# Performance work log

Measured on AMD Instinct MI355X. Metric: run time of the kernel, lower is better.

The kernel has to match this reference:

```python
"""Hybrid diffusion / flow-matching backbone: one inference step over DEPTH shared-weight layers.

Each layer: adaLN-modulated RMSNorm -> single combined input projection partitioned into
(2-D neighbourhood attention q/k/v | RWKV-7 r/k/v | Hyena x0/x1/v | 3 branch gates) ->
three parallel token mixers -> each branch projected to D_MODEL, merged by per-channel sigmoid
gates -> one output projection -> gated residual; then adaLN-modulated RMSNorm -> squared-ReLU MLP
-> gated residual. One final RMSNorm.

Inputs:
  x_prompt  (BATCH, SEQ, D_MODEL)          context tokens of new requests (modulated by c_ctx)
  x_sample  (DEC_BATCH, DEC_SEQ, D_MODEL)  noisy latent tokens, grid of width GRID_W
  cache_k, cache_v (DEC_BATCH, DEPTH, PAST_LEN, N_HEADS_A, HEAD_DIM_A) cached context keys / values
  state_wkv (DEC_BATCH, DEPTH, 2, N_HEADS_R, HEAD_DIM_R, HEAD_DIM_R) cached final context scan
            states of the RWKV-7 mixer, axis 2 = (forward, backward), state layout (value, key)
  c (DEC_BATCH, D_MODEL) conditioning vectors; c_ctx (D_MODEL,) learned context modulation vector
  followed by the weights (stacked over DEPTH).
Returns the tuple
  (y_prompt (BATCH, SEQ, D_MODEL),
   y_sample (DEC_BATCH, DEC_SEQ, D_MODEL),
   new_cache_k (BATCH, DEPTH, SEQ, N_HEADS_A, HEAD_DIM_A),
   new_cache_v (BATCH, DEPTH, SEQ, N_HEADS_A, HEAD_DIM_A),
   new_state_wkv (BATCH, DEPTH, 2, N_HEADS_R, HEAD_DIM_R, HEAD_DIM_R)).
"""
import math
import jax, jax.numpy as jnp
from jax import lax
import numpy as np

D_MODEL = 2048
BATCH = 32
SEQ = 256
DEPTH = 4
DEC_BATCH = 4
DEC_SEQ = 2048
PAST_LEN = 256

GRID_W = 64
WIN_R = 8
WIN_C = 16
N_HEADS_A = 16
HEAD_DIM_A = 64
W_A = N_HEADS_A * HEAD_DIM_A
Q_BLOCK = 128
N_HEADS_R = 16
HEAD_DIM_R = 64
W_R = N_HEADS_R * HEAD_DIM_R
LORA_W = 64
LORA_A = 64
LORA_G = 128
GN_EPS = 64e-5
W_C = 1024
POS_BANDS = 16
POS_EMB = 1 + 2 * POS_BANDS
FILTER_HIDDEN = 64
HY_TARGET = 1e-2
HY_FAST = 0.3
HY_SLOW = 1.5
D_FF = 4 * D_MODEL
N_MOD = 6
N_IN = 3 * W_A + 3 * W_R + 3 * W_C + 3 * D_MODEL
NORM_EPS = 1e-6
NEG_INF = -1e30


def rms_norm(x, g):
    xf = x.astype(jnp.float32)
    y = xf * lax.rsqrt(jnp.mean(xf * xf, -1, keepdims=True) + NORM_EPS)
    return (y * g.astype(jnp.float32)).astype(x.dtype)


def ada_modulation(cvec, w_mod, b_mod):
    m = jax.nn.silu(cvec) @ w_mod + b_mod
    return jnp.split(m[:, None, :], N_MOD, axis=-1)


def short_conv3(x, w, b):
    xp = jnp.pad(x, ((0, 0), (1, 1), (0, 0)))
    return xp[:, :-2] * w[0] + xp[:, 1:-1] * w[1] + xp[:, 2:] * w[2] + b


def attn_context(q, k, v):
    B, S, H, dh = q.shape
    nb = S // Q_BLOCK
    qb = jnp.moveaxis(q.reshape(B, nb, Q_BLOCK, H, dh), 1, 0)
    scale = HEAD_DIM_A ** -0.5

    def block(qi):
        s = jnp.einsum('bqhd,bkhd->bhqk', qi, k).astype(jnp.float32) * scale
        p = jax.nn.softmax(s, axis=-1).astype(v.dtype)
        return jnp.einsum('bhqk,bkhd->bqhd', p, v)

    o = lax.map(block, qb)
    return jnp.moveaxis(o, 0, 1).reshape(B, S, H * dh)


def na_indices(rows):
    wr = min(WIN_R, rows)
    r = np.arange(rows)
    r0 = np.clip(r - wr // 2, 0, rows - wr)
    key_rows = r0[:, None] + np.arange(wr)[None, :]
    dr = key_rows - r[:, None] + (WIN_R - 1)
    cq = np.arange(GRID_W)
    c0 = np.clip(cq - WIN_C // 2, 0, GRID_W - WIN_C)
    ck = np.arange(GRID_W)
    col_ok = (ck[None, :] >= c0[:, None]) & (ck[None, :] < c0[:, None] + WIN_C)
    dc = np.clip(ck[None, :] - cq[:, None], -(WIN_C - 1), WIN_C - 1) + (WIN_C - 1)
    mask = np.broadcast_to(col_ok[:, None, :], (GRID_W, wr, GRID_W)).reshape(GRID_W, wr * GRID_W)
    return wr, key_rows, dr, dc, mask


def attn_latent(q, k, v, k_ctx, v_ctx, rpb):
    B, L, H, dh = q.shape
    rows = L // GRID_W
    wr, key_rows, dr, dc, mask = na_indices(rows)
    nl = wr * GRID_W
    qg = q.reshape(B, rows, GRID_W, H, dh)
    kg = k.reshape(B, rows, GRID_W, H, dh)[:, key_rows].reshape(B, rows, nl, H, dh)
    vg = v.reshape(B, rows, GRID_W, H, dh)[:, key_rows].reshape(B, rows, nl, H, dh)
    scale = HEAD_DIM_A ** -0.5
    s_loc = jnp.einsum('brqhd,brkhd->bhrqk', qg, kg).astype(jnp.float32) * scale
    bias = rpb[:, dr[:, None, :, None], dc[None, :, None, :]]
    bias = bias.reshape(H, rows, GRID_W, nl).astype(jnp.float32)
    s_loc = jnp.where(mask, s_loc + bias[None], NEG_INF)
    s_ctx = jnp.einsum('brqhd,bkhd->bhrqk', qg, k_ctx).astype(jnp.float32) * scale
    p = jax.nn.softmax(jnp.concatenate([s_loc, s_ctx], -1), axis=-1).astype(v.dtype)
    o = (jnp.einsum('bhrqk,brkhd->brqhd', p[..., :nl], vg)
         + jnp.einsum('bhrqk,bkhd->brqhd', p[..., nl:], v_ctx))
    return o.reshape(B, L, H * dh)


def wkv_step(S, inp):
    r_t, w_t, k_t, v_t, kk_t, b_t = inp
    sa = jnp.einsum('behvk,behk->behv', S, -kk_t)
    S = S * w_t[..., None, :] + sa[..., None] * b_t[..., None, :] + v_t[..., None] * k_t[..., None, :]
    y = jnp.einsum('behvk,behk->behv', S, r_t)
    return S, y


def rwkv_branch(h, rkv, S0, lp):
    B, L, _ = h.shape
    f32 = jnp.float32
    heads = lambda t: t.reshape(t.shape[:-1] + (N_HEADS_R, HEAD_DIM_R))
    rkv = short_conv3(rkv, lp['wkv_conv_w'], lp['wkv_conv_b']).astype(f32)
    r, k, v = [heads(t) for t in jnp.split(rkv, 3, -1)]
    kk = k * heads(lp['wkv_k_k'].astype(f32))
    kk = kk * lax.rsqrt(jnp.sum(kk * kk, -1, keepdims=True) + 1e-12)
    lw = jnp.tanh(jnp.einsum('bld,edr->bler', h, lp['wkv_w1']).astype(f32))
    w_log = lp['wkv_w0'].astype(f32) + jnp.einsum('bler,erc->blec', lw, lp['wkv_w2'].astype(f32))
    decay = heads(jnp.exp(-jnp.exp(-jax.nn.softplus(-w_log) - 0.5)))
    la = jnp.einsum('bld,edr->bler', h, lp['wkv_a1']).astype(f32)
    a = heads(jax.nn.sigmoid(lp['wkv_a0'].astype(f32)
                             + jnp.einsum('bler,erc->blec', la, lp['wkv_a2'].astype(f32))))
    k_dir = k[:, :, None] * (1.0 + (a - 1.0) * heads(lp['wkv_k_a'].astype(f32)))
    kk_dir = jnp.broadcast_to(kk[:, :, None], a.shape)
    r_dir = jnp.broadcast_to(r[:, :, None], a.shape)
    v_dir = jnp.broadcast_to(v[:, :, None], a.shape)

    def orient(t):
        return jnp.stack([t[:, :, 0], jnp.flip(t[:, :, 1], 1)], 2)

    xs = tuple(jnp.moveaxis(orient(t), 1, 0)
               for t in (r_dir, decay, k_dir, v_dir, kk_dir, kk_dir * a))
    S_fin, ys = lax.scan(wkv_step, S0.astype(f32), xs)
    ys = jnp.moveaxis(ys, 0, 1)
    y = ys[:, :, 0] + jnp.flip(ys[:, :, 1], 1)
    mu = jnp.mean(y, -1, keepdims=True)
    var = jnp.mean(jnp.square(y - mu), -1, keepdims=True)
    yn = ((y - mu) * lax.rsqrt(var + GN_EPS)).reshape(B, L, W_R)
    yn = yn * lp['wkv_gn_g'].astype(f32) + lp['wkv_gn_b'].astype(f32)
    bonus = (jnp.sum(r * k * lp['wkv_r_k'].astype(f32), -1, keepdims=True) * v).reshape(B, L, W_R)
    g = (jax.nn.sigmoid(h @ lp['wkv_g1']) @ lp['wkv_g2']).astype(f32)
    return ((yn + bonus) * g).astype(h.dtype), S_fin


def hyena_pos_features(L):
    t = np.linspace(0.0, 1.0, L, dtype=np.float32)[:, None]
    w = 2.0 * np.pi * np.arange(L, dtype=np.float32)[:, None] / L
    f = np.linspace(1e-4, POS_BANDS - 1, POS_BANDS, dtype=np.float32)[None, :]
    z = np.concatenate([t, np.cos(f * w), -np.sin(f * w)], -1).astype(np.float32)
    dist = (np.abs(np.arange(L) - L // 2).astype(np.float32) / L)[:, None]
    deltas = np.abs(np.linspace(math.log(HY_TARGET) / HY_SLOW, math.log(HY_TARGET) / HY_FAST,
                                W_C, dtype=np.float32))[None, :]
    window = np.exp(-dist * deltas).astype(np.float32)
    return z, window


def hyena_branch(u, lp):
    B, L, _ = u.shape
    f32 = jnp.float32
    u = short_conv3(u, lp['hy_conv_w'], lp['hy_conv_b'])
    x0, x1, vv = jnp.split(u, 3, -1)
    z_pos, window = hyena_pos_features(L)
    freq = lp['hy_freq'].astype(f32)
    t = jnp.sin(freq * (z_pos @ lp['hy_f1'].astype(f32) + lp['hy_fb1'].astype(f32)))
    t = jnp.sin(freq * (t @ lp['hy_f2'].astype(f32) + lp['hy_fb2'].astype(f32)))
    filt = (t @ lp['hy_f3'].astype(f32)) * window
    filt = filt / (jnp.sum(jnp.abs(filt), 0, keepdims=True) + 1e-6)
    z = (vv * x1).astype(f32)
    n = 2 * L
    y = jnp.fft.irfft(jnp.fft.rfft(z, n=n, axis=1) * jnp.fft.rfft(filt, n=n, axis=0)[None],
                      n=n, axis=1)[:, L // 2: L // 2 + L]
    y = y + z * lp['hy_d'].astype(f32)
    return (x0.astype(f32) * y).astype(u.dtype)


def trunk_layer(x, cvec, lp, ctx_k=None, ctx_v=None, S0=None):
    B, L, _ = x.shape
    sh1, sc1, ga1, sh2, sc2, ga2 = ada_modulation(cvec, lp['w_mod'], lp['b_mod'])
    h = rms_norm(x, lp['ln1']) * (1.0 + sc1) + sh1
    proj = h @ lp['w_in']
    s1 = 3 * W_A
    s2 = s1 + 3 * W_R
    s3 = s2 + 3 * W_C
    qkv, rkv, hyu, gl = jnp.split(proj, [s1, s2, s3], -1)
    q, k, v = [t.reshape(B, L, N_HEADS_A, HEAD_DIM_A) for t in jnp.split(qkv, 3, -1)]
    if ctx_k is None:
        o_a = attn_context(q, k, v)
        S0 = jnp.zeros((B, 2, N_HEADS_R, HEAD_DIM_R, HEAD_DIM_R), jnp.float32)
    else:
        o_a = attn_latent(q, k, v, ctx_k, ctx_v, lp['rpb'])
    o_r, S_fin = rwkv_branch(h, rkv, S0, lp)
    o_c = hyena_branch(hyu, lp)
    g_a, g_r, g_c = jnp.split(jax.nn.sigmoid(gl), 3, -1)
    merged = g_a * (o_a @ lp['w_pa']) + g_r * (o_r @ lp['w_pr']) + g_c * (o_c @ lp['w_pc'])
    x = x + ga1 * (merged @ lp['w_out'])
    h2 = rms_norm(x, lp['ln2']) * (1.0 + sc2) + sh2
    f = jnp.square(jax.nn.relu(h2 @ lp['w_ff1'] + lp['b_ff1'])) @ lp['w_ff2'] + lp['b_ff2']
    x = x + ga2 * f
    return x, k, v, S_fin.astype(x.dtype)


def setup_inputs(seed: int = 0) -> dict:
    key = jax.random.key(seed)
    keys = iter(jax.random.split(key, 96))

    def nrm(shape, scale):
        return scale * jax.random.normal(next(keys), shape, jnp.float32)

    D = D_MODEL
    inp = {}
    inp['x_prompt'] = nrm((BATCH, SEQ, D), 1.0)
    inp['x_sample'] = nrm((DEC_BATCH, DEC_SEQ, D), 1.0)
    inp['cache_k'] = nrm((DEC_BATCH, DEPTH, PAST_LEN, N_HEADS_A, HEAD_DIM_A), 1.0)
    inp['cache_v'] = nrm((DEC_BATCH, DEPTH, PAST_LEN, N_HEADS_A, HEAD_DIM_A), 1.0)
    inp['state_wkv'] = nrm((DEC_BATCH, DEPTH, 2, N_HEADS_R, HEAD_DIM_R, HEAD_DIM_R), 0.5)
    inp['c'] = nrm((DEC_BATCH, D), 1.0)
    inp['c_ctx'] = nrm((D,), 1.0)
    inp['ln1_g'] = 1.0 + nrm((DEPTH, D), 0.01)
    inp['ln2_g'] = 1.0 + nrm((DEPTH, D), 0.01)
    inp['w_mod'] = nrm((DEPTH, D, N_MOD * D), 0.5 * D ** -0.5)
    inp['b_mod'] = nrm((DEPTH, N_MOD * D), 0.01)
    inp['w_in'] = nrm((DEPTH, D, N_IN), D ** -0.5)
    inp['rpb'] = nrm((DEPTH, N_HEADS_A, 2 * WIN_R - 1, 2 * WIN_C - 1), 0.1)
    inp['wkv_conv_w'] = nrm((DEPTH, 3, 3 * W_R), 0.5)
    inp['wkv_conv_b'] = nrm((DEPTH, 3 * W_R), 0.01)
    inp['wkv_w0'] = -1.0 + nrm((DEPTH, 2, W_R), 0.5)
    inp['wkv_w1'] = nrm((DEPTH, 2, D, LORA_W), D ** -0.5)
    inp['wkv_w2'] = nrm((DEPTH, 2, LORA_W, W_R), 0.1 * LORA_W ** -0.5)
    inp['wkv_a0'] = nrm((DEPTH, 2, W_R), 0.1)
    inp['wkv_a1'] = nrm((DEPTH, 2, D, LORA_A), D ** -0.5)
    inp['wkv_a2'] = nrm((DEPTH, 2, LORA_A, W_R), 0.1 * LORA_A ** -0.5)
    inp['wkv_g1'] = nrm((DEPTH, D, LORA_G), D ** -0.5)
    inp['wkv_g2'] = nrm((DEPTH, LORA_G, W_R), LORA_G ** -0.5)
    inp['wkv_k_k'] = 1.0 + nrm((DEPTH, W_R), 0.1)
    inp['wkv_k_a'] = 1.0 + nrm((DEPTH, W_R), 0.1)
    inp['wkv_r_k'] = nrm((DEPTH, N_HEADS_R, HEAD_DIM_R), 0.1)
    inp['wkv_gn_g'] = 1.0 + nrm((DEPTH, W_R), 0.01)
    inp['wkv_gn_b'] = nrm((DEPTH, W_R), 0.01)
    inp['hy_conv_w'] = nrm((DEPTH, 3, 3 * W_C), 0.5)
    inp['hy_conv_b'] = nrm((DEPTH, 3 * W_C), 0.01)
    inp['hy_f1'] = nrm((DEPTH, POS_EMB, FILTER_HIDDEN), POS_EMB ** -0.5)
    inp['hy_fb1'] = nrm((DEPTH, FILTER_HIDDEN), 0.1)
    inp['hy_f2'] = nrm((DEPTH, FILTER_HIDDEN, FILTER_HIDDEN), FILTER_HIDDEN ** -0.5)
    inp['hy_fb2'] = nrm((DEPTH, FILTER_HIDDEN), 0.1)
    inp['hy_freq'] = 1.0 + nrm((DEPTH, FILTER_HIDDEN), 0.1)
    inp['hy_f3'] = nrm((DEPTH, FILTER_HIDDEN, W_C), FILTER_HIDDEN ** -0.5)
    inp['hy_d'] = nrm((DEPTH, W_C), 1.0)
    inp['w_pa'] = nrm((DEPTH, W_A, D), W_A ** -0.5)
    inp['w_pr'] = nrm((DEPTH, W_R, D), W_R ** -0.5)
    inp['w_pc'] = nrm((DEPTH, W_C, D), W_C ** -0.5)
    inp['w_out'] = nrm((DEPTH, D, D), D ** -0.5)
    inp['w_ff1'] = nrm((DEPTH, D, D_FF), D ** -0.5)
    inp['b_ff1'] = nrm((DEPTH, D_FF), 0.01)
    inp['w_ff2'] = nrm((DEPTH, D_FF, D), D_FF ** -0.5)
    inp['b_ff2'] = nrm((DEPTH, D), 0.01)
    inp['final_g'] = 1.0 + nrm((D,), 0.01)
    return inp


def reference(x_prompt, x_sample, cache_k, cache_v, state_wkv, c, c_ctx,
              ln1_g, ln2_g, w_mod, b_mod, w_in, rpb,
              wkv_conv_w, wkv_conv_b, wkv_w0, wkv_w1, wkv_w2, wkv_a0, wkv_a1, wkv_a2,
              wkv_g1, wkv_g2, wkv_k_k, wkv_k_a, wkv_r_k, wkv_gn_g, wkv_gn_b,
              hy_conv_w, hy_conv_b, hy_f1, hy_fb1, hy_f2, hy_fb2, hy_freq, hy_f3, hy_d,
              w_pa, w_pr, w_pc, w_out, w_ff1, b_ff1, w_ff2, b_ff2, final_g):
    stacked = {
        'ln1': ln1_g, 'ln2': ln2_g, 'w_mod': w_mod, 'b_mod': b_mod, 'w_in': w_in, 'rpb': rpb,
        'wkv_conv_w': wkv_conv_w, 'wkv_conv_b': wkv_conv_b, 'wkv_w0': wkv_w0, 'wkv_w1': wkv_w1,
        'wkv_w2': wkv_w2, 'wkv_a0': wkv_a0, 'wkv_a1': wkv_a1, 'wkv_a2': wkv_a2,
        'wkv_g1': wkv_g1, 'wkv_g2': wkv_g2, 'wkv_k_k': wkv_k_k, 'wkv_k_a': wkv_k_a,
        'wkv_r_k': wkv_r_k, 'wkv_gn_g': wkv_gn_g, 'wkv_gn_b': wkv_gn_b,
        'hy_conv_w': hy_conv_w, 'hy_conv_b': hy_conv_b, 'hy_f1': hy_f1, 'hy_fb1': hy_fb1,
        'hy_f2': hy_f2, 'hy_fb2': hy_fb2, 'hy_freq': hy_freq, 'hy_f3': hy_f3, 'hy_d': hy_d,
        'w_pa': w_pa, 'w_pr': w_pr, 'w_pc': w_pc, 'w_out': w_out,
        'w_ff1': w_ff1, 'b_ff1': b_ff1, 'w_ff2': w_ff2, 'b_ff2': b_ff2,
    }
    yp = x_prompt
    ys = x_sample
    c_context = c_ctx[None, :]
    ks, vs, ss = [], [], []
    for l in range(DEPTH):
        lp = {name: arr[l] for name, arr in stacked.items()}
        yp, k_l, v_l, s_l = trunk_layer(yp, c_context, lp)
        ks.append(k_l)
        vs.append(v_l)
        ss.append(s_l)
        ys = trunk_layer(ys, c, lp, cache_k[:, l], cache_v[:, l], state_wkv[:, l])[0]
    y_prompt = rms_norm(yp, final_g)
    y_sample = rms_norm(ys, final_g)
    new_cache_k = jnp.stack(ks, 1)
    new_cache_v = jnp.stack(vs, 1)
    new_state_wkv = jnp.stack(ss, 1)
    return (y_prompt, y_sample, new_cache_k, new_cache_v, new_state_wkv)
```

## Files before the change

kernel.hip:

```cpp
#include <hip/hip_runtime.h>
#include <cstdio>
#include <cstdint>

#ifndef MK_MULTI
#define MK_MULTI 0
#endif

#define GAS __attribute__((address_space(1)))
#define LAS __attribute__((address_space(3)))
typedef unsigned short bf16;
typedef short bf16x8 __attribute__((ext_vector_type(8)));
typedef short s16x4 __attribute__((ext_vector_type(4)));
typedef float f32x4 __attribute__((ext_vector_type(4)));
typedef float f32x2 __attribute__((ext_vector_type(2)));
typedef float f32x16 __attribute__((ext_vector_type(16)));
typedef unsigned u32x4 __attribute__((ext_vector_type(4)));
typedef unsigned u32x2 __attribute__((ext_vector_type(2)));
typedef __bf16 bf16x2_t __attribute__((ext_vector_type(2)));

constexpr int D = 2048, DEPTH = 4, NPR = 8192  , M = 16384, DFF = 8192;
constexpr int NPROJ = 15872;
constexpr int COL_K = 1024, COL_V = 2048, COL_R = 3072, COL_X0 = 6144, COL_X1 = 7168, COL_VV = 8192, COL_GL = 9216, COL_LW = 15360, COL_G1A = 15488;
constexpr int L_P = 256, L_S = 2048;

enum { I_XP = 0, I_XS, I_CK, I_CV, I_ST, I_C, I_CCTX, I_LN1, I_LN2, I_WMOD, I_BMOD, I_WIN, I_RPB, I_CW, I_CB, I_W0, I_W1, I_W2, I_A0, I_A1, I_A2, I_G1, I_G2,
       I_KK, I_KA, I_RK, I_GNG, I_GNB, I_HCW, I_HCB, I_F1, I_FB1, I_F2, I_FB2, I_FREQ, I_F3, I_HD, I_WPA, I_WPR, I_WPC, I_WOUT, I_FF1, I_BFF1, I_FF2, I_BFF2, I_FING, N_INPUTS };

constexpr size_t OUT_X = 0, OUT_CK = 33554432, OUT_CV = 67108864, OUT_ST = 100663296, OUT_TOTAL = 117440512;

constexpr size_t MiB = 1u << 20;
constexpr size_t WS_CTL = 0, CTL_ZERO_BYTES = 1 * MiB;
constexpr size_t WS_WIN = 2 * MiB;
constexpr size_t WS_W2T = 250 * MiB;
constexpr size_t WS_WP = 260 * MiB;
constexpr size_t WS_WOUT = 308 * MiB;
constexpr size_t WS_WFF1 = 340 * MiB;
constexpr size_t WS_WFF2 = 468 * MiB;
constexpr size_t WS_H = 596 * MiB;
constexpr size_t WS_A = 660 * MiB;
constexpr size_t WS_PROJ = 724 * MiB;
constexpr size_t WS_OALL = 1220 * MiB;
constexpr size_t WS_DEC = 1316 * MiB;
constexpr size_t WS_G = 1444 * MiB;
constexpr size_t WS_TIL = 1476 * MiB;
constexpr size_t WS_CK = 1764 * MiB;
constexpr size_t WS_CV = 1772 * MiB;
constexpr size_t WS_FS = 1780 * MiB;
constexpr size_t WS_FP = 1797 * MiB;
constexpr size_t WS_ZT = 1800 * MiB;
constexpr size_t WS_MOD = 1832 * MiB;
constexpr size_t WS_T2 = 1833 * MiB;
constexpr size_t WS_BONUS = 1837 * MiB;
constexpr size_t WS_TINV = 1838 * MiB;
constexpr size_t WS_Q = WS_TINV;
constexpr size_t WS_WTB = 1870 * MiB;
constexpr size_t WS_END = 1874 * MiB;
constexpr int TILP = 576;
constexpr int LPS = 2120, LPP = 328;

constexpr int CW_BAR = 4096;
constexpr int CW_FNORM = 32768;

constexpr int LDS_SCRATCH = 131072, LDSCTL_OFF = 131072, LDS_BYTES = 147456;

#define LDS_WAIT() asm volatile("s_waitcnt lgkmcnt(0)" ::: "memory")
#define VM_WAIT() asm volatile("s_waitcnt vmcnt(0)" ::: "memory")
__device__ __forceinline__ unsigned cvtpk(float lo, float hi) { f32x2 v = {lo, hi}; bf16x2_t b = __builtin_convertvector(v, bf16x2_t); return __builtin_bit_cast(unsigned, b); }
__device__ __forceinline__ bf16 f2bf(float f) { return (bf16)(cvtpk(f, 0.f) & 0xffffu); }
__device__ __forceinline__ float bf2f(bf16 b) { return __uint_as_float(((unsigned)b) << 16); }
__device__ __forceinline__ float bflo(unsigned w) { return __uint_as_float(w << 16); }
__device__ __forceinline__ float bfhi(unsigned w) { return __uint_as_float(w & 0xffff0000u); }
#define DPPF(v, ctrl) __int_as_float(__builtin_amdgcn_update_dpp(0, __float_as_int(v), (ctrl), 0xf, 0xf, false))
__device__ __forceinline__ float wave_sum(float v) {
    v += DPPF(v, 0xB1); v += DPPF(v, 0x4E); v += DPPF(v, 0x141); v += DPPF(v, 0x140);
    const float a = __int_as_float(__builtin_amdgcn_readlane(__float_as_int(v), 0)), b = __int_as_float(__builtin_amdgcn_readlane(__float_as_int(v), 16)),
                c = __int_as_float(__builtin_amdgcn_readlane(__float_as_int(v), 32)), d = __int_as_float(__builtin_amdgcn_readlane(__float_as_int(v), 48));
    return (a + b) + (c + d);
}
__device__ __forceinline__ float xor32(float v, int lane) { return __int_as_float(__builtin_amdgcn_ds_bpermute((lane ^ 32) << 2, __float_as_int(v))); }
__device__ __forceinline__ int lane_id() { return (int)__builtin_amdgcn_mbcnt_hi(~0u, __builtin_amdgcn_mbcnt_lo(~0u, 0u)); }
__device__ __forceinline__ float sigmoidf_(float x) { return 1.0f / (1.0f + __expf(-x)); }

#define XB_TMO      128
#define XB_XCNT(j)  (256  + 64 * (j))
#define XB_XSUB(j)  (1280 + 64 * (j))
#define XB_XGEN(j)  (2304 + 64 * (j))
#define XB_TOP      3328
#define XB_TOPGEN   3392
#define XCD_BAR_WORDS 3456
#define XB_SPIN_CAP (1u << 20)
__device__ __forceinline__ unsigned xb_ld(unsigned* p)              { return __hip_atomic_load(p, __ATOMIC_RELAXED, __HIP_MEMORY_SCOPE_AGENT); }
__device__ __forceinline__ unsigned xb_add(unsigned* p, unsigned v) { return __hip_atomic_fetch_add(p, v, __ATOMIC_RELAXED, __HIP_MEMORY_SCOPE_AGENT); }
__device__ __forceinline__ unsigned xb_xcc_id() { return (unsigned)__builtin_amdgcn_s_getreg((3 << 11) | 20) & 0xFu; }
#define XB_SPIN(cond, bar) do { unsigned _sp = 0; while (cond) { __builtin_amdgcn_s_sleep(1); \
    if ((++_sp & 255u) == 0u) { if (xb_ld(&(bar)[XB_TMO])) break; if (_sp > XB_SPIN_CAP) { atomicAdd(&(bar)[XB_TMO], 1u); break; } } } } while (0)
struct XcdBarrier { unsigned* bar; unsigned x; volatile LAS unsigned* st; int wave; };
__device__ __forceinline__ XcdBarrier xcd_barrier_post(unsigned* bar, volatile LAS unsigned* st, int wave) {
    XcdBarrier b; b.bar = bar; b.x = xb_xcc_id(); b.st = st; b.wave = wave;
    if (wave == 0 && lane_id() == 0) (void)xb_add(&bar[XB_XCNT(b.x)], 1u);
    return b;
}
__device__ __forceinline__ void xcd_barrier_complete(unsigned* bar, unsigned x, unsigned& nloc, unsigned& nx) {
    const unsigned G = gridDim.x * gridDim.y * gridDim.z;
    unsigned sum, cnt, mine, sp = 0u;
    for (;;) {
        sum = 0u; cnt = 0u; mine = 0u;
#pragma unroll
        for (unsigned j = 0; j < 16; ++j) { const unsigned c = xb_ld(&bar[XB_XCNT(j)]); sum += c; cnt += (c > 0u) ? 1u : 0u; mine = (j == x) ? c : mine; }
        if (sum == G) break;
        __builtin_amdgcn_s_sleep(1);
        if ((++sp & 255u) == 0u) { if (xb_ld(&bar[XB_TMO])) break; if (sp > XB_SPIN_CAP) { atomicAdd(&bar[XB_TMO], 1u); break; } }
    }
    nloc = mine > 0u ? mine : 1u; nx = cnt > 0u ? cnt : 1u;
}
__device__ __forceinline__ void xcd_barrier(const XcdBarrier& b) {
    asm volatile("s_waitcnt vmcnt(0)" ::: "memory");
    __syncthreads();
    if (b.wave == 0 && lane_id() == 0) {
        unsigned* bar = b.bar; asm volatile("" : "+s"(bar));
        __builtin_amdgcn_s_waitcnt(0);
        unsigned nloc = b.st[0], nx = b.st[1];
        if (nloc == 0u) { xcd_barrier_complete(bar, b.x, nloc, nx); b.st[0] = nloc; b.st[1] = nx; }
        const unsigned old = xb_add(&bar[XB_XSUB(b.x)], 1u);
        const unsigned gen = old / nloc;
        if (old + 1u == (gen + 1u) * nloc) {
            __builtin_amdgcn_fence(__ATOMIC_RELEASE, "agent");
            asm volatile("s_waitcnt vmcnt(0)" ::: "memory");
            const unsigned og = xb_add(&bar[XB_TOP], 1u);
            const unsigned tg = og / nx;
            if (og + 1u == (tg + 1u) * nx) xb_add(&bar[XB_TOPGEN], 1u);
            else XB_SPIN(xb_ld(&bar[XB_TOPGEN]) == tg, bar);
            __builtin_amdgcn_fence(__ATOMIC_ACQUIRE, "agent");
            xb_add(&bar[XB_XGEN(b.x)], 1u);
            asm volatile("s_waitcnt vmcnt(0)" ::: "memory");
        } else {
            XB_SPIN(xb_ld(&bar[XB_XGEN(b.x)]) == gen, bar);
            __builtin_amdgcn_fence(__ATOMIC_ACQUIRE, "agent");
            asm volatile("s_waitcnt vmcnt(0)" ::: "memory");
        }
    }
    __syncthreads();
}

struct Args { const float* in[N_INPUTS]; float* out; unsigned char* ws; int ph_lo, ph_hi; };
struct Frame {
    LAS unsigned char* lds;
    int tid, lane, wave, G, bid;
};
constexpr int LDS_ARGT = 131072 + 1024;
__device__ __forceinline__ const float* INP(const Frame& F, int k) {
    const LAS unsigned* t = (const LAS unsigned*)(F.lds + LDS_ARGT) + 2 * k;
    const unsigned lo = __builtin_amdgcn_readfirstlane(t[0]), hi = __builtin_amdgcn_readfirstlane(t[1]);
    return (const float*)(((unsigned long long)hi << 32) | lo);
}
__device__ __forceinline__ float* OUTP(const Frame& F) { return (float*)INP(F, 46); }
__device__ __forceinline__ unsigned char* WSP(const Frame& F) { return (unsigned char*)INP(F, 47); }

namespace pg8 {
constexpr int BM = 256, BK = 64, HALF = 128, HTB = HALF * BK * 2, STAGE_BYTES = 8 * HTB, NXCD = 8, WGM = 4;
__host__ __device__ __forceinline__ int lds_byte(int r, int c) { const int st = (r >> 4) * 2 + (c >> 5), rr = r & 15, cc = c & 31, ob = rr * 64 + cc * 2; return st * 1024 + (ob ^ (((ob >> 9) & 1) << 5)); }
__host__ __device__ __forceinline__ void stage_rc(int b, int& R, int& C) { const int st = b / 1024, sb = b % 1024, swz = sb ^ (((sb >> 9) & 1) << 5); R = (st >> 1) * 16 + swz / 64; C = (st & 1) * 32 + (swz % 64) / 2; }
__host__ __device__ __forceinline__ int perm32(int rho) { const int n = rho >> 4, i = rho & 15; return 8 * (i >> 2) + 4 * n + (i & 3); }

struct Unit { int pm, pn, br; };
struct Gemm { const bf16* A; const bf16* Bt; int lda, ldb, K; int a_br_stride  , a_pair_off  , b_br_tiles  ; };

struct Order {
    int nM, nN, nwg, G, c, nbr;
    __device__ void init(int Mrows, int N, int G_, int c_, int nbr_) { nM = Mrows / BM; nN = N / BM; nwg = nM * nN; G = G_; c = c_; nbr = nbr_; }
    __device__ bool next(int i, Unit& u) const {
        const int it = i / nbr; u.br = i - it * nbr;
        const long L = (long)it * G + c; if (L >= nwg) return false;
        int wgid = (int)L; { const int q = nwg / NXCD, r = nwg % NXCD, xcd = wgid % NXCD, off = wgid / NXCD; wgid = (xcd < r ? xcd * (q + 1) : r * (q + 1) + (xcd - r) * q) + off; }
        const int nig = WGM * nN, gid = wgid / nig, fm = gid * WGM, gsz = (nM - fm) < WGM ? (nM - fm) : WGM;
        u.pm = fm + ((wgid % nig) % gsz); u.pn = (wgid % nig) / gsz; return true;
    }
};
struct Order5 {
    Order o;
    __device__ void init(int Mrows, int G_, int c_) { o.init(Mrows, 20 * BM, G_, c_, 1); }
    __device__ bool next(int i, Unit& u) const { if (!o.next(i, u)) return false; u.br = u.pn >> 2; u.pn &= 3; return true; }
};

template <class Epi, class Sched>
__device__ __forceinline__ void gemm_phase(LAS unsigned char* lds, const Gemm g, const Sched& S, const Epi& E, int wave) {
    int tid = wave * 64 + lane_id(); asm volatile("" : "+v"(tid));
    const int wid = __builtin_amdgcn_readfirstlane(tid >> 6), lane = tid & 63, wr = wid >> 2, wc = wid & 3, fr = lane & 15, fq = lane >> 4;
    const int K = g.K; int nt = K / BK; asm volatile("" : "+s"(nt));
    unsigned voffA[2], voffB[2];
#pragma unroll
    for (int i = 0; i < 2; ++i) { int R, C; stage_rc(tid * 16 + i * 8192, R, C); const int Rb = Epi::PERM ? ((R & ~31) + perm32(R & 31)) : R;
        voffA[i] = (unsigned)(R * g.lda + C) * 2u; voffB[i] = (unsigned)(Rb * g.ldb + C) * 2u; }
    const size_t kstep = (size_t)(BK * 2);
    const size_t hstepA = (size_t)HALF * g.lda * 2, hstepB = (size_t)HALF * g.ldb * 2;
    const unsigned ldsw = (unsigned)wid * 1024u;
    const int aoff = lds_byte(wr * 64 + fr, fq * 8), boff = lds_byte(wc * 32 + fr, fq * 8);
#define PG8_APTR(u) ((const char*)g.A + ((size_t)(u).pm * 256 * g.lda + (size_t)(u).br * g.a_br_stride + (size_t)((u).br >> 1) * g.a_pair_off) * 2)
#define PG8_BPTR(u) ((const char*)g.Bt + ((size_t)((u).br * g.b_br_tiles + (u).pn) * 256 * g.ldb) * 2)
#define PG8_SA(b, h) (((b) * 2 + (h)) * HTB)
#define PG8_SB(b, h) ((4 + (b) * 2 + (h)) * HTB)
#define PG8_STAGE(bufoff, gbase, voff) do { _Pragma("unroll") for (int _i = 0; _i < 2; ++_i) \
        __builtin_amdgcn_global_load_lds((const unsigned*)((const char*)(gbase) + (voff)[_i]), (LAS unsigned*)(lds + (bufoff) + ldsw + _i * 8192), 16, 0, 0); } while (0)
#define PG8_LDA(dst, b, h) do { _Pragma("unroll") for (int m = 0; m < 4; ++m) _Pragma("unroll") for (int k = 0; k < 2; ++k) dst[m][k] = *(const LAS bf16x8*)(lds + PG8_SA(b, h) + aoff + m * 2048 + k * 1024); } while (0)
#define PG8_LDB(dst, b, h) do { _Pragma("unroll") for (int n = 0; n < 2; ++n) _Pragma("unroll") for (int k = 0; k < 2; ++k) dst[n][k] = *(const LAS bf16x8*)(lds + PG8_SB(b, h) + boff + n * 2048 + k * 1024); } while (0)
#define PG8_MMA(ai, bj, At, Bt) do { __builtin_amdgcn_s_setprio(1); _Pragma("unroll") for (int m = 0; m < 4; ++m) _Pragma("unroll") for (int n = 0; n < 2; ++n) _Pragma("unroll") for (int k = 0; k < 2; ++k) \
        acc[ai][bj][m][n] = __builtin_amdgcn_mfma_f32_16x16x32_bf16(Bt[n][k], At[m][k], acc[ai][bj][m][n], 0, 0, 0); __builtin_amdgcn_s_setprio(0); } while (0)
#define PG8_WAIT_V(n) asm volatile("s_waitcnt vmcnt(" #n ")" ::: "memory")
#define PG8_WAIT_L(n) asm volatile("s_waitcnt lgkmcnt(" #n ")" ::: "memory")
#define PG8_BAR __builtin_amdgcn_s_barrier()
#define PG8_SCHED __builtin_amdgcn_sched_barrier(0)
    Unit cur, nxt; int ui = 0;
    if (!S.next(0, cur)) return;
    f32x4 acc[2][2][4][2];
#pragma unroll
    for (int a = 0; a < 2; ++a)
#pragma unroll
        for (int b = 0; b < 2; ++b)
#pragma unroll
            for (int m = 0; m < 4; ++m)
#pragma unroll
                for (int n = 0; n < 2; ++n) acc[a][b][m][n] = (f32x4){0.f, 0.f, 0.f, 0.f};
    bf16x8 At[4][2], B0[2][2], B1[2][2];
    const char* cA = PG8_APTR(cur); const char* cB = PG8_BPTR(cur);
    PG8_STAGE(PG8_SB(0, 0), cB, voffB); PG8_STAGE(PG8_SB(0, 1), cB + hstepB, voffB); PG8_STAGE(PG8_SA(0, 0), cA, voffA); PG8_STAGE(PG8_SA(0, 1), cA + hstepA, voffA);
    if (wr == 1) PG8_BAR;
    PG8_WAIT_V(2); PG8_BAR;
    PG8_STAGE(PG8_SB(1, 0), cB + kstep, voffB); PG8_STAGE(PG8_SA(1, 0), cA + kstep, voffA); PG8_STAGE(PG8_SB(1, 1), cB + hstepB + kstep, voffB);
    PG8_WAIT_V(6); PG8_BAR;
    for (;;) {
        const bool has_next = S.next(ui + 1, nxt);
        const char* nA = has_next ? PG8_APTR(nxt) : cA; const char* nB = has_next ? PG8_BPTR(nxt) : cB;
#pragma unroll 1
        for (int t = 0; t < nt; t += 2) {
            const bool last = (t == nt - 2);
            const char* a1 = cA + (size_t)(t + 1) * kstep;
            const char* a2 = last ? nA : cA + (size_t)(t + 2) * kstep; const char* b2 = last ? nB : cB + (size_t)(t + 2) * kstep;
            const char* a3 = a2 + kstep; const char* b3 = b2 + kstep;
            PG8_LDB(B0, 0, 0); PG8_LDB(B1, 0, 1); PG8_SCHED; PG8_LDA(At, 0, 0); PG8_STAGE(PG8_SA(1, 1), a1 + hstepA, voffA);
            PG8_WAIT_V(8); PG8_WAIT_L(0); PG8_BAR; PG8_MMA(0, 0, At, B0); PG8_MMA(0, 1, At, B1); PG8_BAR; PG8_SCHED;
            PG8_LDA(At, 0, 1); PG8_STAGE(PG8_SB(0, 0), b2, voffB); PG8_STAGE(PG8_SB(0, 1), b2 + hstepB, voffB); PG8_STAGE(PG8_SA(0, 0), a2, voffA);
            PG8_WAIT_V(8); PG8_WAIT_L(0); PG8_BAR; PG8_MMA(1, 0, At, B0); PG8_MMA(1, 1, At, B1); PG8_BAR; PG8_SCHED;
            PG8_LDB(B0, 1, 0); PG8_LDB(B1, 1, 1); PG8_SCHED; PG8_LDA(At, 1, 0); PG8_STAGE(PG8_SA(0, 1), a2 + hstepA, voffA);
            PG8_WAIT_V(8); PG8_WAIT_L(0); PG8_BAR; PG8_MMA(0, 0, At, B0); PG8_MMA(0, 1, At, B1); PG8_BAR; PG8_SCHED;
            PG8_LDA(At, 1, 1); PG8_STAGE(PG8_SB(1, 0), b3, voffB); PG8_STAGE(PG8_SB(1, 1), b3 + hstepB, voffB); PG8_STAGE(PG8_SA(1, 0), a3, voffA);
            PG8_WAIT_V(8); PG8_WAIT_L(0); PG8_BAR; PG8_MMA(1, 0, At, B0); PG8_MMA(1, 1, At, B1); PG8_BAR; PG8_SCHED;
        }
        if (wr == 0) PG8_BAR;
        E(acc, cur, wr, wc, fr, fq);
        if (!has_next) break;
#pragma unroll
        for (int a = 0; a < 2; ++a)
#pragma unroll
            for (int b = 0; b < 2; ++b)
#pragma unroll
                for (int m = 0; m < 4; ++m)
#pragma unroll
                    for (int n = 0; n < 2; ++n) acc[a][b][m][n] = (f32x4){0.f, 0.f, 0.f, 0.f};
        cur = nxt; cA = nA; cB = nB; ++ui;
        if (wr == 1) PG8_BAR;
    }
    PG8_WAIT_V(0);
    PG8_BAR;
#undef PG8_APTR
#undef PG8_BPTR
#undef PG8_SA
#undef PG8_SB
#undef PG8_STAGE
#undef PG8_LDA
#undef PG8_LDB
#undef PG8_MMA
#undef PG8_WAIT_V
#undef PG8_WAIT_L
#undef PG8_BAR
#undef PG8_SCHED
}

__device__ __forceinline__ float mrow_sel(int row) { return 0.f; }
__device__ __forceinline__ int modrow(int row) { return row < NPR ? 0 : 1 + ((row - NPR) >> 11); }

struct EpiProj {
    static constexpr bool PERM = true;
    bf16* proj; float* outk; float* outv; int layer;
    __device__ __forceinline__ void operator()(const f32x4 (&acc)[2][2][4][2], const Unit& u, int wr, int wc, int fr, int fq) const {
        { int t_ = lane_id(); asm volatile("" : "+v"(t_)); fr = t_ & 15; fq = (t_ >> 4) & 3; }
        const int row0 = u.pm * BM + wr * 64 + fr, colb = u.pn * BM + wc * 32 + 8 * fq;
        const int mode = (u.pn == 60) ? 1 : (u.pn == 61 ? 2 : ((u.pn >= 36) ? 3 : 0));
        const bool kv = (u.pm < 32) && (u.pn >= 4) && (u.pn < 12);
#pragma unroll
        for (int ai = 0; ai < 2; ++ai)
#pragma unroll
            for (int m = 0; m < 4; ++m) {
                const int row = row0 + ai * HALF + m * 16;
                bf16* rowp = proj + (size_t)row * NPROJ + colb;
#pragma unroll
                for (int bj = 0; bj < 2; ++bj) {
                    f32x4 v0 = acc[ai][bj][m][0], v1 = acc[ai][bj][m][1];
                    if (mode == 1) { if (colb + bj * HALF < COL_G1A) {
#pragma unroll
                        for (int j = 0; j < 4; ++j) { v0[j] = tanhf(v0[j]); v1[j] = tanhf(v1[j]); } } }
                    else if (mode == 3) {
#pragma unroll
                        for (int j = 0; j < 4; ++j) { v0[j] = sigmoidf_(v0[j]); v1[j] = sigmoidf_(v1[j]); } }
                    else if (mode == 2) { const bool act = (colb + bj * HALF) < 15744;
#pragma unroll
                        for (int j = 0; j < 4; ++j) { v0[j] = act ? sigmoidf_(v0[j]) : 0.f; v1[j] = act ? sigmoidf_(v1[j]) : 0.f; } }
                    u32x4 w; w.x = cvtpk(v0[0], v0[1]); w.y = cvtpk(v0[2], v0[3]); w.z = cvtpk(v1[0], v1[1]); w.w = cvtpk(v1[2], v1[3]);
                    *(u32x4*)(rowp + bj * HALF) = w;
                    if (kv) { const int col = colb + bj * HALF; float* ob = (u.pn < 8) ? outk : outv; const int ch = col - ((u.pn < 8) ? COL_K : COL_V);
                        float* dst = ob + ((size_t)(((row >> 8) * 4 + layer) * 256 + (row & 255))) * 1024 + ch;
                        *(f32x4*)dst = v0; *(f32x4*)(dst + 4) = v1; }
                }
            }
    }
};
struct EpiLora2 {
    static constexpr bool PERM = true;
    bf16* dec; bf16* abuf; bf16* gbuf; const float* w0; const float* a0;
    __device__ __forceinline__ void operator()(const f32x4 (&acc)[2][2][4][2], const Unit& u, int wr, int wc, int fr, int fq) const {
        { int t_ = lane_id(); asm volatile("" : "+v"(t_)); fr = t_ & 15; fq = (t_ >> 4) & 3; }
        const int row0 = u.pm * BM + wr * 64 + fr, colb = u.pn * BM + wc * 32 + 8 * fq;
        const int br = u.br, e = br & 1;
        const float* bsrc = (br < 2) ? w0 + e * 1024 : a0 + e * 1024;
#pragma unroll
        for (int bj = 0; bj < 2; ++bj)
#pragma unroll
            for (int n = 0; n < 2; ++n) {
                const int ch = colb + bj * HALF + 4 * n;
                f32x4 b0 = (f32x4){0.f, 0.f, 0.f, 0.f};
                if (br < 4) b0 = *(const f32x4*)(bsrc + ch);
#pragma unroll
                for (int ai = 0; ai < 2; ++ai)
#pragma unroll
                    for (int m = 0; m < 4; ++m) {
                        const int row = row0 + ai * HALF + m * 16;
                        f32x4 v0 = acc[ai][bj][m][n] + b0;
                        if (br < 2) {
#pragma unroll
                            for (int j = 0; j < 4; ++j) v0[j] = -0.6065306597126334f * sigmoidf_(v0[j]);
                            *(u32x2*)(dec + ((size_t)row * 2 + e) * 1024 + ch) = (u32x2){cvtpk(v0[0], v0[1]), cvtpk(v0[2], v0[3])};
                        } else {
                            if (br < 4) {
#pragma unroll
                                for (int j = 0; j < 4; ++j) v0[j] = sigmoidf_(v0[j]); }
                            bf16* dst = (br < 4) ? abuf + ((size_t)row * 2 + e) * 1024 + ch : gbuf + (size_t)row * 1024 + ch;
                            *(u32x2*)dst = (u32x2){cvtpk(v0[0], v0[1]), cvtpk(v0[2], v0[3])};
                        }
                        __builtin_amdgcn_sched_barrier(0);
                    }
            }
    }
};
struct EpiMerge {
    static constexpr bool PERM = true;
    const bf16* proj; bf16* merged;
    __device__ __forceinline__ void operator()(const f32x4 (&acc)[2][2][4][2], const Unit& u, int wr, int wc, int fr, int fq) const {
        { int t_ = lane_id(); asm volatile("" : "+v"(t_)); fr = t_ & 15; fq = (t_ >> 4) & 3; }
        const int row0 = u.pm * BM + wr * 64 + fr, colb = u.pn * BM + wc * 32 + 8 * fq;
        const int br = u.br;
#pragma unroll
        for (int ai = 0; ai < 2; ++ai)
#pragma unroll
            for (int m = 0; m < 4; ++m) {
                const int row = row0 + ai * HALF + m * 16;
#pragma unroll
                for (int bj = 0; bj < 2; ++bj) {
                    const int col = colb + bj * HALF;
                    const u32x4 gw = *(const u32x4*)(proj + (size_t)row * NPROJ + COL_GL + br * 2048 + col);
                    bf16* dst = merged + (size_t)row * D + col;
                    f32x4 v0 = acc[ai][bj][m][0], v1 = acc[ai][bj][m][1];
                    v0[0] *= bflo(gw.x); v0[1] *= bfhi(gw.x); v0[2] *= bflo(gw.y); v0[3] *= bfhi(gw.y);
                    v1[0] *= bflo(gw.z); v1[1] *= bfhi(gw.z); v1[2] *= bflo(gw.w); v1[3] *= bfhi(gw.w);
                    if (br > 0) { const u32x4 pw = *(const u32x4*)dst;
                        v0[0] += bflo(pw.x); v0[1] += bfhi(pw.x); v0[2] += bflo(pw.y); v0[3] += bfhi(pw.y);
                        v1[0] += bflo(pw.z); v1[1] += bfhi(pw.z); v1[2] += bflo(pw.w); v1[3] += bfhi(pw.w); }
                    u32x4 w; w.x = cvtpk(v0[0], v0[1]); w.y = cvtpk(v0[2], v0[3]); w.z = cvtpk(v1[0], v1[1]); w.w = cvtpk(v1[2], v1[3]);
                    *(u32x4*)dst = w;
                }
            }
    }
};
struct EpiResid {
    static constexpr bool PERM = false;
    float* x; const float* gate;   const float* bias; float gscale;
    __device__ __forceinline__ void operator()(const f32x4 (&acc)[2][2][4][2], const Unit& u, int wr, int wc, int fr, int fq) const {
        { int t_ = lane_id(); asm volatile("" : "+v"(t_)); fr = t_ & 15; fq = (t_ >> 4) & 3; }
        const int row0 = u.pm * BM + wr * 64 + fr, col0 = u.pn * BM + wc * 32 + 4 * fq;
        const int mr = modrow(u.pm * BM);
        const float* gp = gate + (size_t)mr * 12288;
        f32x4 gv[2][2], bv[2][2];
#pragma unroll
        for (int bj = 0; bj < 2; ++bj)
#pragma unroll
            for (int n = 0; n < 2; ++n) { gv[bj][n] = *(const f32x4*)(gp + col0 + bj * HALF + n * 16) * gscale;
                bv[bj][n] = bias ? *(const f32x4*)(bias + col0 + bj * HALF + n * 16) : (f32x4){0.f, 0.f, 0.f, 0.f}; }
#pragma unroll
        for (int ai = 0; ai < 2; ++ai)
#pragma unroll
            for (int m = 0; m < 4; ++m) { float* rowp = x + (size_t)(row0 + ai * HALF + m * 16) * D + col0;
#pragma unroll
                for (int bj = 0; bj < 2; ++bj)
#pragma unroll
                    for (int n = 0; n < 2; ++n) { f32x4* p = (f32x4*)(rowp + bj * HALF + n * 16); const f32x4 xo = *p; *p = xo + gv[bj][n] * (acc[ai][bj][m][n] + bv[bj][n]); }
                asm volatile("" ::: "memory"); }
    }
};
struct EpiFF1 {
    static constexpr bool PERM = true;
    bf16* U; const float* bias;
    __device__ __forceinline__ void operator()(const f32x4 (&acc)[2][2][4][2], const Unit& u, int wr, int wc, int fr, int fq) const {
        { int t_ = lane_id(); asm volatile("" : "+v"(t_)); fr = t_ & 15; fq = (t_ >> 4) & 3; }
        const int row0 = u.pm * BM + wr * 64 + fr, colb = u.pn * BM + wc * 32 + 8 * fq;
        f32x4 bv[2][2];
#pragma unroll
        for (int bj = 0; bj < 2; ++bj)
#pragma unroll
            for (int n = 0; n < 2; ++n) bv[bj][n] = *(const f32x4*)(bias + colb + bj * HALF + 4 * n);
#pragma unroll
        for (int ai = 0; ai < 2; ++ai)
#pragma unroll
            for (int m = 0; m < 4; ++m) { bf16* rowp = U + (size_t)(row0 + ai * HALF + m * 16) * DFF + colb;
#pragma unroll
                for (int bj = 0; bj < 2; ++bj) { f32x4 v0 = acc[ai][bj][m][0] + bv[bj][0], v1 = acc[ai][bj][m][1] + bv[bj][1];
#pragma unroll
                    for (int j = 0; j < 4; ++j) { const float a = fmaxf(v0[j], 0.f), b = fmaxf(v1[j], 0.f); v0[j] = a * a; v1[j] = b * b; }
                    u32x4 w; w.x = cvtpk(v0[0], v0[1]); w.y = cvtpk(v0[2], v0[3]); w.z = cvtpk(v1[0], v1[1]); w.w = cvtpk(v1[2], v1[3]);
                    *(u32x4*)(rowp + bj * HALF) = w; } }
    }
};
}

__device__ __forceinline__ void transpose_item(const float* W, int K, int N, bf16* WT, int ldk, int row_off, LAS bf16* scr, int item, int lane) {
    const int nblk = N / 64, kb = item / nblk, nb = item % nblk, k0 = 32 * kb, n = 64 * nb + lane;
    const float* src = W + (size_t)k0 * N + n;
    float v[32];
#pragma unroll
    for (int i = 0; i < 32; ++i) v[i] = src[(size_t)i * N];
    bf16* dst = WT + (size_t)(row_off + n) * ldk + k0;
#pragma unroll
    for (int q = 0; q < 4; ++q) *(u32x4*)(dst + 8 * q) = (u32x4){cvtpk(v[8 * q], v[8 * q + 1]), cvtpk(v[8 * q + 2], v[8 * q + 3]), cvtpk(v[8 * q + 4], v[8 * q + 5]), cvtpk(v[8 * q + 6], v[8 * q + 7])};
    (void)scr; (void)K;
}

__device__ __forceinline__ void convert_layer(const Frame& F, int l, LAS bf16* scr, int gw, int NGW) {
    unsigned char* ws = WSP(F);
        bf16* WinT = (bf16*)(ws + WS_WIN) + (size_t)l * NPROJ * D;
        {   const int n_items = (D / 32) * (15360 / 64); const float* W = INP(F, I_WIN) + (size_t)l * D * 15360;
            for (int it = gw; it < n_items; it += NGW) transpose_item(W, D, 15360, WinT, D, 0, scr, it, F.lane); }
        for (int e = 0; e < 2; ++e) {
            const int n_items = (D / 32);
            const float* W1 = INP(F, I_W1) + ((size_t)l * 2 + e) * D * 64; const float* A1 = INP(F, I_A1) + ((size_t)l * 2 + e) * D * 64;
            for (int it = gw; it < n_items; it += NGW) { transpose_item(W1, D, 64, WinT, D, COL_LW + e * 64, scr, it, F.lane); transpose_item(A1, D, 64, WinT, D, COL_LW + 128 + e * 64, scr, it, F.lane); }
        }
        {   const int n_items = (D / 32) * 2; const float* W = INP(F, I_G1) + (size_t)l * D * 128;
            for (int it = gw; it < n_items; it += NGW) transpose_item(W, D, 128, WinT, D, COL_LW + 256, scr, it, F.lane); }
        for (int i = gw * 64 + F.lane; i < 128 * D / 8; i += NGW * 64) ((u32x4*)(WinT + (size_t)15744 * D))[i] = (u32x4){0u, 0u, 0u, 0u};
        for (int br = 0; br < 3; ++br) { const float* W = INP(F, I_WPA + br) + (size_t)l * 1024 * D; bf16* WT = (bf16*)(ws + WS_WP) + ((size_t)l * 3 + br) * D * 1024;
            const int n_items = (1024 / 32) * (D / 64);
            for (int it = gw; it < n_items; it += NGW) transpose_item(W, 1024, D, WT, 1024, 0, scr, it, F.lane); }
        {   const float* W = INP(F, I_WOUT) + (size_t)l * D * D; bf16* WT = (bf16*)(ws + WS_WOUT) + (size_t)l * D * D; const int n_items = (D / 32) * (D / 64);
            for (int it = gw; it < n_items; it += NGW) transpose_item(W, D, D, WT, D, 0, scr, it, F.lane); }
        {   const float* W = INP(F, I_FF1) + (size_t)l * D * DFF; bf16* WT = (bf16*)(ws + WS_WFF1) + (size_t)l * D * DFF; const int n_items = (D / 32) * (DFF / 64);
            for (int it = gw; it < n_items; it += NGW) transpose_item(W, D, DFF, WT, D, 0, scr, it, F.lane); }
        {   const float* W = INP(F, I_FF2) + (size_t)l * D * DFF; bf16* WT = (bf16*)(ws + WS_WFF2) + (size_t)l * D * DFF; const int n_items = (DFF / 32) * (D / 64);
            for (int it = gw; it < n_items; it += NGW) transpose_item(W, DFF, D, WT, DFF, 0, scr, it, F.lane); }
        {   bf16* W2T = (bf16*)(ws + WS_W2T) + (size_t)l * 5120 * 128;
            const float* w2 = INP(F, I_W2) + (size_t)l * 2 * 64 * 1024; const float* a2 = INP(F, I_A2) + (size_t)l * 2 * 64 * 1024; const float* g2 = INP(F, I_G2) + (size_t)l * 128 * 1024;
            for (int it = gw; it < 32 * 6; it += NGW) { const int m = it / 32, sub = it % 32;
                const float* W = m == 0 ? w2 : (m == 1 ? w2 + 65536 : (m == 2 ? a2 : (m == 3 ? a2 + 65536 : (m == 4 ? g2 : g2 + 65536))));
                const int br = m < 4 ? m : 4, koff = m < 4 ? 64 * (m & 1) : (m == 4 ? 0 : 64);
                transpose_item(W, 64, 1024, W2T + (size_t)br * 1024 * 128 + koff, 128, 0, scr, sub, F.lane); }
            for (int i = gw * 64 + F.lane; i < 4096 * 8; i += NGW * 64) { const int n = i >> 3, k8 = (i & 7) * 8, br = n >> 10;
                *(u32x4*)(W2T + (size_t)n * 128 + ((br & 1) ? 0 : 64) + k8) = (u32x4){0u, 0u, 0u, 0u}; }
        }
    }

__device__ __forceinline__ void prologue0(const Frame& F, const Args& a) {
    unsigned char* ws = WSP(F);
    LAS bf16* scr = (LAS bf16*)(F.lds + F.wave * 16384);
    const int gw = F.bid * 8 + F.wave, NGW = F.G * 8;
    convert_layer(F, 0, scr, gw, NGW);
    {   const float* ck = INP(F, I_CK); const float* cv = INP(F, I_CV); bf16* ok = (bf16*)(ws + WS_CK); bf16* ov = (bf16*)(ws + WS_CV);
        const int n4 = 4 * 4 * 256 * 1024 / 4;
        for (int i = gw * 64 + F.lane; i < n4; i += NGW * 64) { const f32x4 x = ((const f32x4*)ck)[i], y = ((const f32x4*)cv)[i];
            ((u32x2*)ok)[i] = (u32x2){cvtpk(x[0], x[1]), cvtpk(x[2], x[3])}; ((u32x2*)ov)[i] = (u32x2){cvtpk(y[0], y[1]), cvtpk(y[2], y[3])}; }
    }
    {   LAS float* sv = (LAS float*)(F.lds + 65536);
        __syncthreads();
        for (int i = F.tid; i < 5 * D; i += 512) { const int r = i / D, d = i - r * D; const float x = (r == 0) ? INP(F, I_CCTX)[d] : INP(F, I_C)[(r - 1) * D + d]; sv[i] = x / (1.0f + __expf(-x)); }
        __syncthreads();
        float* PART = (float*)(ws + WS_Q);
        const int n_items = DEPTH * 48 * 8;
        for (int it = gw; it < n_items; it += NGW) {
            const int l = it / 384, rem = it % 384, jc = rem >> 3, ds = rem & 7, j4 = jc * 256 + 4 * F.lane;
            const float* W = INP(F, I_WMOD) + (size_t)l * D * 12288 + (size_t)(ds * 256) * 12288 + j4;
            f32x4 acc[5];
#pragma unroll
            for (int r = 0; r < 5; ++r) acc[r] = (f32x4){0.f, 0.f, 0.f, 0.f};
#pragma unroll 4
            for (int d = 0; d < 256; d += 4) {
                f32x4 w[4];
#pragma unroll
                for (int q = 0; q < 4; ++q) w[q] = *(const f32x4*)(W + (size_t)(d + q) * 12288);
#pragma unroll
                for (int r = 0; r < 5; ++r) { const f32x4 s = *(const LAS f32x4*)(sv + r * D + ds * 256 + d);
#pragma unroll
                    for (int q = 0; q < 4; ++q) acc[r] += w[q] * s[q]; }
            }
#pragma unroll
            for (int r = 0; r < 5; ++r) *(f32x4*)(PART + (((size_t)ds * 4 + l) * 5 + r) * 12288 + j4) = acc[r];
        }
        __syncthreads();
    }
    {   float* T2 = (float*)(ws + WS_T2);
        const int n_items = DEPTH * (L_S + L_P);
        for (int it = gw; it < n_items; it += NGW) {
            const int l = it / (L_S + L_P), rr = it % (L_S + L_P), sel = rr < L_S ? 0 : 1, t = sel ? rr - L_S : rr, L = sel ? L_P : L_S;
            float zf = 0.f;
            {   const float tt = (float)t / (float)(L - 1);
                const float w = (6.283185307179586f * (float)t) / (float)L;
                const int band = (F.lane - 1) & 15;
                const float f = 1e-4f + (float)band * ((15.0f - 1e-4f) / 15.0f);
                const float fw = f * w;
                const double rd = (double)fw - 6.283185307179586 * rint((double)fw * 0.15915494309189535);
                const float rf = (float)rd;
                zf = (F.lane == 0) ? tt : (F.lane <= 16 ? __cosf(rf) : -__sinf(rf));
            }
            const float* f1 = INP(F, I_F1) + (size_t)l * 33 * 64; const float* f2 = INP(F, I_F2) + (size_t)l * 64 * 64;
            const float fq = INP(F, I_FREQ)[l * 64 + F.lane];
            float s = INP(F, I_FB1)[l * 64 + F.lane];
            for (int i = 0; i < 33; ++i) s += __int_as_float(__builtin_amdgcn_readlane(__float_as_int(zf), i)) * f1[i * 64 + F.lane];
            float x = fq * s; { const double rd = (double)x - 6.283185307179586 * rint((double)x * 0.15915494309189535); x = (float)rd; }
            const float t1 = __sinf(x);
            float s2 = INP(F, I_FB2)[l * 64 + F.lane];
            for (int i = 0; i < 64; ++i) s2 += __int_as_float(__builtin_amdgcn_readlane(__float_as_int(t1), i)) * f2[i * 64 + F.lane];
            float y = fq * s2; { const double rd = (double)y - 6.283185307179586 * rint((double)y * 0.15915494309189535); y = (float)rd; }
            T2[(((size_t)l * 2 + sel) * L_S + t) * 64 + F.lane] = __sinf(y);
        }
    }
    {   bf16* FS = (bf16*)(ws + WS_FS); bf16* FP = (bf16*)(ws + WS_FP);
        for (int i = gw * 64 + F.lane; i < DEPTH * 1024 * 72; i += NGW * 64) { const int row = i / 72, p = i % 72; const int m = p < 32 ? p : p - 32 + 32;
            FS[(size_t)row * LPS + (p < 32 ? p : L_S + p)] = 0; FP[(size_t)row * LPP + (p < 32 ? p : L_P + p)] = 0; (void)m; }
    }
}

__device__ __forceinline__ void prologue1(const Frame& F, const Args& a) {
    unsigned char* ws = WSP(F);
    const int gw = F.bid * 8 + F.wave, NGW = F.G * 8;
    {   const float* PART = (const float*)(ws + WS_Q); float* MOD = (float*)(ws + WS_MOD);
        for (int i = (F.bid * 8 + F.wave) * 64 + F.lane; i < DEPTH * 5 * 12288 / 4; i += F.G * 8 * 64) {
            const int l = i / (5 * 3072), j4 = (i % 3072) * 4;
            f32x4 s = *(const f32x4*)(INP(F, I_BMOD) + l * 12288 + j4);
#pragma unroll
            for (int ds = 0; ds < 8; ++ds) s += ((const f32x4*)PART)[(size_t)ds * (DEPTH * 5 * 3072) + i];
            ((f32x4*)MOD)[i] = s; }
    }
    const float* T2 = (const float*)(ws + WS_T2);
    float* FNORM = (float*)(ws + WS_CTL) + CW_FNORM;
    const int items_s = DEPTH * 16 * (L_S / 64), items_p = DEPTH * 16 * (L_P / 64);
    for (int it = gw; it < items_s + items_p; it += NGW) {
        int sel, l, cg, tc;
        if (it < items_s) { sel = 0; l = it / (16 * 32); cg = (it / 32) % 16; tc = it % 32; } else { const int r = it - items_s; sel = 1; l = r / (16 * 4); cg = (r / 4) % 16; tc = r % 4; }
        const int L = sel ? L_P : L_S, c = cg * 64 + F.lane;
        const float* f3 = INP(F, I_F3) + (size_t)l * 64 * 1024 + c;
        float w3[64];
#pragma unroll
        for (int j = 0; j < 64; ++j) w3[j] = f3[(size_t)j * 1024];
        const float delta = fabsf(-3.0701134573253946f + (float)c * ((-15.350567286626973f + 3.0701134573253946f) / 1023.0f));
        bf16* dst = sel ? (bf16*)(ws + WS_FP) + ((size_t)l * 1024 + c) * LPP : (bf16*)(ws + WS_FS) + ((size_t)l * 1024 + c) * LPS;
        float asum = 0.f;
        for (int tt = 0; tt < 64; ++tt) {
            const int t = tc * 64 + tt;
            const float tv = T2[(((size_t)l * 2 + sel) * L_S + t) * 64 + F.lane];
            float s = 0.f;
#pragma unroll
            for (int j = 0; j < 64; ++j) s += __int_as_float(__builtin_amdgcn_readlane(__float_as_int(tv), j)) * w3[j];
            const float dist = fabsf((float)(t - L / 2)) / (float)L;
            const float fv = s * __expf(-dist * delta);
            asum += fabsf(fv);
            dst[32 + (L - 1 - t)] = f2bf(fv);
        }
        atomicAdd(FNORM + ((size_t)l * 2 + sel) * 1024 + c, asum);
    }
}

__device__ __forceinline__ void norm_phase(const Frame& F, const float* xp, const float* xs, float* xcopy, const float* g, const float* mod, int i_sh, int i_sc, bf16* hout) {
    const int gw = F.bid * 8 + F.wave, NGW = F.G * 8;
    for (int row = gw; row < M; row += NGW) {
        const float* xr = row < NPR ? xp + (size_t)row * D : xs + (size_t)(row - NPR) * D;
        const float* mr = mod + (size_t)pg8::modrow(row) * 12288;
        f32x4 v[8]; float ss = 0.f;
#pragma unroll
        for (int j = 0; j < 8; ++j) { v[j] = ((const f32x4*)xr)[F.lane + 64 * j]; ss += (v[j][0] * v[j][0] + v[j][1] * v[j][1]) + (v[j][2] * v[j][2] + v[j][3] * v[j][3]); }
        const float rstd = 1.0f / sqrtf(wave_sum(ss) * (1.0f / D) + 1e-6f);
        if (xcopy) {
#pragma unroll
            for (int j = 0; j < 8; ++j) ((f32x4*)(xcopy + (size_t)row * D))[F.lane + 64 * j] = v[j]; }
#pragma unroll
        for (int j = 0; j < 8; ++j) {
            const f32x4 gg = ((const f32x4*)g)[F.lane + 64 * j], sc = ((const f32x4*)(mr + i_sc * D))[F.lane + 64 * j], sh = ((const f32x4*)(mr + i_sh * D))[F.lane + 64 * j];
            const f32x4 o = v[j] * rstd * gg * (1.0f + sc) + sh;
            ((u32x2*)(hout + (size_t)row * D))[F.lane + 64 * j] = (u32x2){cvtpk(o[0], o[1]), cvtpk(o[2], o[3])};
        }
    }
}
__device__ __forceinline__ void final_norm_phase(const Frame& F, float* x, const float* g) {
    const int gw = F.bid * 8 + F.wave, NGW = F.G * 8;
    for (int row = gw; row < M; row += NGW) {
        float* xr = x + (size_t)row * D;
        f32x4 v[8]; float ss = 0.f;
#pragma unroll
        for (int j = 0; j < 8; ++j) { v[j] = ((const f32x4*)xr)[F.lane + 64 * j]; ss += (v[j][0] * v[j][0] + v[j][1] * v[j][1]) + (v[j][2] * v[j][2] + v[j][3] * v[j][3]); }
        const float rstd = 1.0f / sqrtf(wave_sum(ss) * (1.0f / D) + 1e-6f);
#pragma unroll
        for (int j = 0; j < 8; ++j) { const f32x4 gg = ((const f32x4*)g)[F.lane + 64 * j]; ((f32x4*)xr)[F.lane + 64 * j] = v[j] * rstd * gg; }
    }
}

__device__ __forceinline__ s16x4 vtr(const LAS unsigned char* p) { return __builtin_bit_cast(s16x4, __builtin_amdgcn_ds_read_tr16_b64_v4i16((LAS s16x4*)p)); }

struct AttnState { float m, l; f32x16 o[2]; };

__device__ __forceinline__ void attn_loadk(bf16x8 (&kf)[2][4], const bf16* kbase, size_t kstride, int lane) {
    const bf16* kp = kbase + (size_t)(lane & 31) * kstride + 8 * (lane >> 5);
#pragma unroll
    for (int kt = 0; kt < 2; ++kt)
#pragma unroll
        for (int ks = 0; ks < 4; ++ks) kf[kt][ks] = *(const bf16x8*)(kp + (size_t)(32 * kt) * kstride + 16 * ks);
}
template <bool HASB, class BIAS>
__device__ __forceinline__ void attend64(AttnState& st, const bf16x8 (&qf)[4], bf16x8 (&kf)[2][4], const bf16* knext, size_t knstride, const LAS unsigned char* vb, const BIAS& bias, int lane) {
    constexpr int NT = 2;
    const int h = lane >> 5;
    f32x16 s[NT];
#pragma unroll
    for (int kt = 0; kt < NT; ++kt) {
        f32x16 acc;
#pragma unroll
        for (int i = 0; i < 16; ++i) acc[i] = 0.f;
#pragma unroll
        for (int ks = 0; ks < 4; ++ks) acc = __builtin_amdgcn_mfma_f32_32x32x16_bf16(kf[kt][ks], qf[ks], acc, 0, 0, 0);
        s[kt] = acc;
    }
    if (knext) attn_loadk(kf, knext, knstride, lane);
    float gm = -3.0e38f;
#pragma unroll
    for (int kt = 0; kt < NT; ++kt)
#pragma unroll
        for (int i = 0; i < 16; ++i) {
            float v = s[kt][i] * 0.125f;
            if (HASB) v = bias(kt, (i & 3) + 8 * (i >> 2) + 4 * h, v);
            s[kt][i] = v; gm = fmaxf(gm, v);
        }
    gm = fmaxf(gm, xor32(gm, lane));
    const float mnew = fmaxf(st.m, gm);
    const float alpha = __expf(st.m - mnew);
    float ps = 0.f;
#pragma unroll
    for (int kt = 0; kt < NT; ++kt)
#pragma unroll
        for (int i = 0; i < 16; ++i) { const float p = __expf(s[kt][i] - mnew); s[kt][i] = p; ps += p; }
    st.l = st.l * alpha + ps; st.m = mnew;
#pragma unroll
    for (int i = 0; i < 16; ++i) { st.o[0][i] *= alpha; st.o[1][i] *= alpha; }
    const int i16 = lane & 15, tq = i16 >> 2, tp = i16 & 3, blk = (lane >> 4) & 1;
#pragma unroll
    for (int kt = 0; kt < NT; ++kt) {
#pragma unroll
        for (int ss = 0; ss < 2; ++ss) {
            u32x4 pw; pw.x = cvtpk(s[kt][8 * ss + 0], s[kt][8 * ss + 1]); pw.y = cvtpk(s[kt][8 * ss + 2], s[kt][8 * ss + 3]); pw.z = cvtpk(s[kt][8 * ss + 4], s[kt][8 * ss + 5]); pw.w = cvtpk(s[kt][8 * ss + 6], s[kt][8 * ss + 7]);
            const bf16x8 pf = __builtin_bit_cast(bf16x8, pw);
#pragma unroll
            for (int dt = 0; dt < 2; ++dt) {
                const LAS unsigned char* p0 = vb + kt * 4096 + (16 * ss + 4 * h + tq) * 128 + (dt * 32 + 16 * blk + 4 * tp) * 2;
                const s16x4 lo = vtr(p0), hi = vtr(p0 + 8 * 128);
                const bf16x8 vf = __builtin_shufflevector(lo, hi, 0, 1, 2, 3, 4, 5, 6, 7);
                st.o[dt] = __builtin_amdgcn_mfma_f32_32x32x16_bf16(vf, pf, st.o[dt], 0, 0, 0);
            }
        }
    }
}

__device__ __forceinline__ void attn_store(const AttnState& st, bf16* orow  , int lane) {
    const int h = lane >> 5;
    const float lt = st.l + xor32(st.l, lane);
    const float inv = 1.0f / lt;
#pragma unroll
    for (int dt = 0; dt < 2; ++dt)
#pragma unroll
        for (int g = 0; g < 4; ++g) {
            const u32x2 w = (u32x2){cvtpk(st.o[dt][4 * g] * inv, st.o[dt][4 * g + 1] * inv), cvtpk(st.o[dt][4 * g + 2] * inv, st.o[dt][4 * g + 3] * inv)};
            *(u32x2*)(orow + dt * 32 + 8 * g + 4 * h) = w;
        }
}

__device__ __forceinline__ void attention_phase(const Frame& F, const Args& a, int layer) {
    unsigned char* ws = WSP(F);
    const bf16* proj = (const bf16*)(ws + WS_PROJ);
    bf16* oall = (bf16*)(ws + WS_OALL);
    const int lane = F.lane, w = F.wave, r = lane & 31, h = lane >> 5;
    LAS unsigned char* lds = F.lds;
    LAS float* rpbl = (LAS float*)(lds + 122880);
    for (int u = F.bid; u < 1024; u += F.G) {
        __syncthreads();
        if (u < 512) {
            const int b = u >> 4, hd = u & 15;
            const int tok0 = b * 256;
            for (int i = F.tid; i < 256 * 8; i += 512) { const int key = i >> 3, pc = i & 7;
                *(LAS u32x4*)(lds + key * 128 + pc * 16) = *(const u32x4*)(proj + (size_t)(tok0 + key) * NPROJ + COL_V + hd * 64 + pc * 8); }
            __syncthreads();
            bf16x8 qf[4];
            { const bf16* qp = proj + (size_t)(tok0 + 32 * w + r) * NPROJ + hd * 64 + 8 * h;
#pragma unroll
              for (int ks = 0; ks < 4; ++ks) qf[ks] = *(const bf16x8*)(qp + 16 * ks); }
            AttnState st; st.m = -3.0e38f; st.l = 0.f;
#pragma unroll
            for (int i = 0; i < 16; ++i) { st.o[0][i] = 0.f; st.o[1][i] = 0.f; }
            const bf16* kbase = proj + (size_t)tok0 * NPROJ + COL_K + hd * 64;
            bf16x8 kf[2][4];
            attn_loadk(kf, kbase, (size_t)NPROJ, lane);
#pragma unroll 1
            for (int kg = 0; kg < 4; ++kg)
                attend64<false>(st, qf, kf, kg < 3 ? kbase + (size_t)(64 * (kg + 1)) * NPROJ : nullptr, (size_t)NPROJ, lds + kg * 8192, [&](int, int, float v) { return v; }, lane);
            attn_store(st, oall + (size_t)(tok0 + 32 * w + r) * 3072 + hd * 64, lane);
        } else {
            const int uu = u - 512, b = uu >> 7, hd = (uu >> 3) & 15, rg = uu & 7;
            const int tokb = NPR + b * 2048;
            int rlo = 4 * rg - 4; rlo = rlo < 0 ? 0 : (rlo > 24 ? 24 : rlo);
            int rhi0 = 4 * rg + 3 - 4; rhi0 = rhi0 < 0 ? 0 : (rhi0 > 24 ? 24 : rhi0); const int nr = rhi0 + 8 - rlo;
            for (int i = F.tid; i < nr * 64 * 8; i += 512) { const int key = i >> 3, pc = i & 7;
                *(LAS u32x4*)(lds + key * 128 + pc * 16) = *(const u32x4*)(proj + (size_t)(tokb + rlo * 64 + key) * NPROJ + COL_V + hd * 64 + pc * 8); }
            const bf16* cv = (const bf16*)(ws + WS_CV) + ((size_t)(b * 4 + layer) * 256) * 1024 + hd * 64;
            const bf16* ck = (const bf16*)(ws + WS_CK) + ((size_t)(b * 4 + layer) * 256) * 1024 + hd * 64;
            for (int i = F.tid; i < 256 * 8; i += 512) { const int key = i >> 3, pc = i & 7;
                *(LAS u32x4*)(lds + 90112 + key * 128 + pc * 16) = *(const u32x4*)(cv + (size_t)key * 1024 + pc * 8); }
            for (int i = F.tid; i < 465; i += 512) rpbl[i] = INP(F, I_RPB)[((size_t)layer * 16 + hd) * 465 + i];
            __syncthreads();
            const int qrow = 4 * rg + (w >> 1), qc = (w & 1) * 32 + r;
            int r0 = qrow - 4; r0 = r0 < 0 ? 0 : (r0 > 24 ? 24 : r0);
            int c0 = qc - 8; c0 = c0 < 0 ? 0 : (c0 > 48 ? 48 : c0);
            const int qtok = tokb + qrow * 64 + (w & 1) * 32 + r;
            bf16x8 qf[4];
            { const bf16* qp = proj + (size_t)qtok * NPROJ + hd * 64 + 8 * h;
#pragma unroll
              for (int ks = 0; ks < 4; ++ks) qf[ks] = *(const bf16x8*)(qp + 16 * ks); }
            AttnState st; st.m = -3.0e38f; st.l = 0.f;
#pragma unroll
            for (int i = 0; i < 16; ++i) { st.o[0][i] = 0.f; st.o[1][i] = 0.f; }
            const bf16* kloc = proj + (size_t)tokb * NPROJ + COL_K + hd * 64;
            bf16x8 kf[2][4];
            attn_loadk(kf, kloc + (size_t)(r0 * 64) * NPROJ, (size_t)NPROJ, lane);
#pragma unroll 1
            for (int grp = 0; grp < 12; ++grp) {
                const bf16* knext = grp < 7 ? kloc + (size_t)((r0 + grp + 1) * 64) * NPROJ : (grp < 11 ? ck + (size_t)((grp - 7) * 64) * 1024 : nullptr);
                const size_t knstride = grp < 7 ? (size_t)NPROJ : (size_t)1024;
                if (grp < 8) { const int kr = r0 + grp;
                    attend64<true>(st, qf, kf, knext, knstride, lds + ((kr - rlo) * 64) * 128,
                        [&](int kt, int kin, float v) { const int kc = kt * 32 + kin; const bool ok = (kc >= c0) && (kc < c0 + 16);
                            const int dr = kr - qrow + 7, dc = kc - qc + 15; const int idx = ok ? dr * 31 + dc : 0; return ok ? v + rpbl[idx] : -1.0e30f; }, lane);
                } else attend64<false>(st, qf, kf, knext, knstride, lds + 90112 + (grp - 8) * 8192, [&](int, int, float v) { return v; }, lane);
            }
            attn_store(st, oall + (size_t)qtok * 3072 + hd * 64, lane);
        }
    }
    __syncthreads();
}

__device__ __forceinline__ float row_sum16(float v) { v += DPPF(v, 0xB1); v += DPPF(v, 0x4E); v += DPPF(v, 0x141); v += DPPF(v, 0x140); return v; }
__device__ __forceinline__ f32x4 unpack4(u32x2 w) { return (f32x4){bflo(w.x), bfhi(w.x), bflo(w.y), bfhi(w.y)}; }
__device__ __forceinline__ u32x2 pack4(f32x4 v) { return (u32x2){cvtpk(v[0], v[1]), cvtpk(v[2], v[3])}; }
__device__ __forceinline__ void rwkv_tinv_unit(const Frame& F, int unit) {
    unsigned char* ws = WSP(F);
    const bf16* til = (const bf16*)(ws + WS_TIL);
    bf16* tinv = (bf16*)(ws + WS_TINV);
    int lane = lane_id(); asm volatile("" : "+v"(lane));
    const int r = lane & 31, h = lane >> 5;
    LAS float* Lw = (LAS float*)(F.lds + F.wave * 16384);
    {
        const int run = unit >> 5, e = (unit >> 4) & 1, hd = unit & 15;
        const size_t tok = (size_t)(run * 32 + (e ? 31 - r : r));
        const bf16* rowp = til + (tok * 16 + hd) * TILP + e * 256 + 8 * h;
        f32x16 acc;
#pragma unroll
        for (int i = 0; i < 16; ++i) acc[i] = 0.f;
        bf16x8 bfr[4], afr[4];
#pragma unroll
        for (int ks = 0; ks < 4; ++ks) { afr[ks] = *(const bf16x8*)(rowp + 16 * ks); bfr[ks] = *(const bf16x8*)(rowp + 64 + 16 * ks); }
#pragma unroll
        for (int ks = 0; ks < 4; ++ks) acc = __builtin_amdgcn_mfma_f32_32x32x16_bf16(bfr[ks], afr[ks], acc, 0, 0, 0);
#pragma unroll
        for (int g = 0; g < 4; ++g) { const int j0 = 8 * g + 4 * h; f32x4 v;
#pragma unroll
            for (int q = 0; q < 4; ++q) v[q] = (j0 + q < r) ? acc[4 * g + q] : 0.f;
            *(LAS f32x4*)(Lw + r * 36 + j0) = v; }
        LDS_WAIT(); asm volatile("" ::: "memory");
        float X[32];
#pragma unroll
        for (int i = 0; i < 32; ++i) {
            float s = (i == r) ? 1.f : 0.f;
#pragma unroll
            for (int jq = 0; jq < (i + 3) / 4; ++jq) { const f32x4 lv = *(const LAS f32x4*)(Lw + i * 36 + 4 * jq);
#pragma unroll
                for (int q = 0; q < 4; ++q) if (4 * jq + q < i) s += lv[q] * X[4 * jq + q]; }
            X[i] = s;
        }
        if (h == 0) { bf16* o = tinv + (size_t)unit * 1024 + r;
#pragma unroll
            for (int i = 0; i < 32; ++i) o[i * 32] = f2bf(X[i]); }
        LDS_WAIT(); asm volatile("" ::: "memory");
    }
}

__device__ __forceinline__ f32x4 exp4(f32x4 x) { return (f32x4){__expf(x[0]), __expf(x[1]), __expf(x[2]), __expf(x[3])}; }
__device__ __forceinline__ f32x4 rcp4(f32x4 x) { return (f32x4){__builtin_amdgcn_rcpf(x[0]), __builtin_amdgcn_rcpf(x[1]), __builtin_amdgcn_rcpf(x[2]), __builtin_amdgcn_rcpf(x[3])}; }
__device__ __forceinline__ void rwkv_prep_phase(const Frame& F, const Args& a, int layer) {
    unsigned char* ws = WSP(F);
    const bf16* proj = (const bf16*)(ws + WS_PROJ);
    const bf16* abuf = (const bf16*)(ws + WS_A);
    const bf16* logw = (const bf16*)(ws + WS_DEC);
    bf16* til = (bf16*)(ws + WS_TIL);
    float* bonus = (float*)(ws + WS_BONUS);
    float* wtb = (float*)(ws + WS_WTB);
    const float* cw = INP(F, I_CW) + (size_t)layer * 3 * 3072; const float* cb = INP(F, I_CB) + (size_t)layer * 3072;
    for (int item = F.wave * F.G + F.bid; item < 2048; item += 8 * F.G) {
        int lane = lane_id(); asm volatile("" : "+v"(lane));
        const int run = item >> 2, tok0 = run * 32, cg = item & 3, c4 = cg * 256 + 4 * lane, head = cg * 4 + (lane >> 4), hl = 4 * (lane & 15);
        const int t0 = tok0 < NPR ? (tok0 & 255) : ((tok0 - NPR) & 2047), L = tok0 < NPR ? L_P : L_S;
        const f32x4 kkw = *(const f32x4*)(INP(F, I_KK) + layer * 1024 + c4), kaw = *(const f32x4*)(INP(F, I_KA) + layer * 1024 + c4), rkw = *(const f32x4*)(INP(F, I_RK) + layer * 1024 + c4);
        f32x4 tot1 = (f32x4){0.f, 0.f, 0.f, 0.f};
#pragma unroll 1
        for (int q = 0; q < 4; ++q) { f32x4 t[8];
#pragma unroll
          for (int i = 0; i < 8; ++i) t[i] = unpack4(*(const u32x2*)(logw + ((size_t)(tok0 + 8 * q + i) * 2 + 1) * 1024 + c4));
#pragma unroll
          for (int i = 0; i < 8; ++i) tot1 += t[i]; }
        f32x4 pre0 = (f32x4){0.f, 0.f, 0.f, 0.f}, pre1 = pre0, e0prev = (f32x4){1.f, 1.f, 1.f, 1.f};
        const bf16* pbase = proj + (size_t)tok0 * NPROJ + COL_R + c4;
#pragma unroll 1
        for (int ch = 0; ch < 8; ++ch) {
            const float* cwp = cw; const float* cbp = cb; asm volatile("" : "+s"(cwp), "+s"(cbp));
            f32x4 w[3][3], bs[3];
#pragma unroll
            for (int s = 0; s < 3; ++s) { bs[s] = *(const f32x4*)(cbp + s * 1024 + c4);
#pragma unroll
                for (int tp = 0; tp < 3; ++tp) w[s][tp] = *(const f32x4*)(cwp + tp * 3072 + s * 1024 + c4); }
            u32x2 rows[6][3], av[4][2]; f32x4 lw[4][2];
#pragma unroll
            for (int i = 0; i < 6; ++i) { const int tt = ch * 4 + i - 1, t = t0 + tt; const bool ok = (t >= 0) && (t < L);
#pragma unroll
                for (int s = 0; s < 3; ++s) rows[i][s] = ok ? *(const u32x2*)(pbase + (long)tt * NPROJ + s * 1024) : (u32x2){0u, 0u}; }
#pragma unroll
            for (int i = 0; i < 4; ++i) { const size_t tok = (size_t)(tok0 + ch * 4 + i); av[i][0] = *(const u32x2*)(abuf + (tok * 2 + 0) * 1024 + c4); av[i][1] = *(const u32x2*)(abuf + (tok * 2 + 1) * 1024 + c4);
                lw[i][0] = unpack4(*(const u32x2*)(logw + (tok * 2 + 0) * 1024 + c4)); lw[i][1] = unpack4(*(const u32x2*)(logw + (tok * 2 + 1) * 1024 + c4)); }
#pragma unroll
            for (int i = 0; i < 4; ++i) {
                const size_t tok = (size_t)(tok0 + ch * 4 + i);
                f32x4 x[3];
#pragma unroll
                for (int s = 0; s < 3; ++s) x[s] = unpack4(rows[i][s]) * w[s][0] + unpack4(rows[i + 1][s]) * w[s][1] + unpack4(rows[i + 2][s]) * w[s][2] + bs[s];
                const f32x4 rr = x[0], k0 = x[1], vv = x[2];
                f32x4 kk = k0 * kkw;
                const float ssq = row_sum16((kk[0] * kk[0] + kk[1] * kk[1]) + (kk[2] * kk[2] + kk[3] * kk[3]));
                kk = kk * (1.0f / sqrtf(ssq + 1e-12f));
                const f32x4 a0 = unpack4(av[i][0]), a1 = unpack4(av[i][1]);
                const f32x4 kd0 = k0 * (1.0f + (a0 - 1.0f) * kaw), kd1 = k0 * (1.0f + (a1 - 1.0f) * kaw);
                const f32x4 rk = rr * k0 * rkw;
                const float bsum = row_sum16((rk[0] + rk[1]) + (rk[2] + rk[3]));
                pre0 += lw[i][0];
                const f32x4 e0 = exp4(pre0), ie0 = rcp4(e0);
                const f32x4 l1 = tot1 - pre1; pre1 += lw[i][1];
                const f32x4 e1 = exp4(l1), ie1 = rcp4(e1), e1prev = exp4(l1 - lw[i][1]);
                bf16* o = til + (tok * 16 + head) * TILP + hl;
                *(u32x2*)(o) = pack4(-kk * e0prev); *(u32x2*)(o + 64) = pack4(kk * a0 * ie0); *(u32x2*)(o + 128) = pack4(kd0 * ie0); *(u32x2*)(o + 192) = pack4(rr * e0);
                *(u32x2*)(o + 256) = pack4(-kk * e1prev); *(u32x2*)(o + 320) = pack4(kk * a1 * ie1); *(u32x2*)(o + 384) = pack4(kd1 * ie1); *(u32x2*)(o + 448) = pack4(rr * e1);
                *(u32x2*)(o + 512) = pack4(vv);
                e0prev = e0;
                if ((lane & 15) == 0) bonus[tok * 16 + head] = bsum;
            }
        }
        *(f32x4*)(wtb + (((size_t)run * 2 + 0) * 16 + head) * 64 + hl) = exp4(pre0);
        *(f32x4*)(wtb + (((size_t)run * 2 + 1) * 16 + head) * 64 + hl) = exp4(tot1);
        asm volatile("s_waitcnt vmcnt(0)" ::: "memory");
#pragma unroll 1
        for (int uu = 0; uu < 8; ++uu) rwkv_tinv_unit(F, (run << 5) | ((uu & 1) << 4) | (cg * 4 + (uu >> 1)));
    }
}

__device__ __forceinline__ bf16x8 packf(const f32x16& x, int s) {
    u32x4 p; p.x = cvtpk(x[8 * s + 0], x[8 * s + 1]); p.y = cvtpk(x[8 * s + 2], x[8 * s + 3]); p.z = cvtpk(x[8 * s + 4], x[8 * s + 5]); p.w = cvtpk(x[8 * s + 6], x[8 * s + 7]);
    return __builtin_bit_cast(bf16x8, p);
}
#define MFMA32(a, b, c) __builtin_amdgcn_mfma_f32_32x32x16_bf16((a), (b), (c), 0, 0, 0)

#define TR8(F0, F1, F2, F3, A, O0, O1, O2, O3) do { s16x4 l0_, h0_, l1_, h1_, l2_, h2_, l3_, h3_; \
    asm volatile("ds_read_b64_tr_b16 %0, %8 offset:%9\n\tds_read_b64_tr_b16 %1, %8 offset:%9+1024\n\tds_read_b64_tr_b16 %2, %8 offset:%10\n\tds_read_b64_tr_b16 %3, %8 offset:%10+1024\n\t" \
                 "ds_read_b64_tr_b16 %4, %8 offset:%11\n\tds_read_b64_tr_b16 %5, %8 offset:%11+1024\n\tds_read_b64_tr_b16 %6, %8 offset:%12\n\tds_read_b64_tr_b16 %7, %8 offset:%12+1024\n\ts_waitcnt lgkmcnt(0)" \
                 : "=&v"(l0_), "=&v"(h0_), "=&v"(l1_), "=&v"(h1_), "=&v"(l2_), "=&v"(h2_), "=&v"(l3_), "=&v"(h3_) : "v"(A), "n"(O0), "n"(O1), "n"(O2), "n"(O3)); \
    F0 = __builtin_shufflevector(l0_, h0_, 0, 1, 2, 3, 4, 5, 6, 7); F1 = __builtin_shufflevector(l1_, h1_, 0, 1, 2, 3, 4, 5, 6, 7); \
    F2 = __builtin_shufflevector(l2_, h2_, 0, 1, 2, 3, 4, 5, 6, 7); F3 = __builtin_shufflevector(l3_, h3_, 0, 1, 2, 3, 4, 5, 6, 7); } while (0)
#define TR4(F0, F1, A, O0, O1) do { s16x4 l0_, h0_, l1_, h1_; \
    asm volatile("ds_read_b64_tr_b16 %0, %4 offset:%5\n\tds_read_b64_tr_b16 %1, %4 offset:%5+1024\n\tds_read_b64_tr_b16 %2, %4 offset:%6\n\tds_read_b64_tr_b16 %3, %4 offset:%6+1024\n\ts_waitcnt lgkmcnt(0)" \
                 : "=&v"(l0_), "=&v"(h0_), "=&v"(l1_), "=&v"(h1_) : "v"(A), "n"(O0), "n"(O1)); \
    F0 = __builtin_shufflevector(l0_, h0_, 0, 1, 2, 3, 4, 5, 6, 7); F1 = __builtin_shufflevector(l1_, h1_, 0, 1, 2, 3, 4, 5, 6, 7); } while (0)
template <int V> struct IC { static constexpr int value = V; };
__device__ __forceinline__ void hyena_post_phase(const Frame& F, const Args& a, int layer, LAS bf16* tl, int gw, int NGW);
constexpr int CS_BUF = 23552, CS_AT = 0, CS_BT = 4096, CS_KT = 8192, CS_RT = 12288, CS_VV = 16384, CS_TI = 20480, CS_WT = 22528;
__device__ __forceinline__ void rwkv_cscan_phase(const Frame& F, const Args& a, int layer) {
    if (F.wave >= 2) {
        if (F.wave < 6) { LAS bf16* sl = (LAS bf16*)(F.lds + 4 * CS_BUF + (F.wave - 2) * 8704);
            hyena_post_phase(F, a, layer, sl, F.bid * 4 + (F.wave - 2), F.G * 4); }
        if (layer + 1 < DEPTH) convert_layer(F, layer + 1, nullptr, F.bid * 6 + (F.wave - 2), F.G * 6);
        return; }
    unsigned char* ws = WSP(F);
    const bf16* til = (const bf16*)(ws + WS_TIL);
    const bf16* tinv = (const bf16*)(ws + WS_TINV);
    const float* wtb = (const float*)(ws + WS_WTB);
    float* Y = (float*)(ws + WS_H);
    const int lane = F.lane, r = lane & 31, h = lane >> 5;
    const int i16 = lane & 15, tq = i16 >> 2, tp = i16 & 3, blk = (lane >> 4) & 1;
    LAS unsigned char* lbase = F.lds + F.wave * (2 * CS_BUF);
    const int slot = F.wave * F.G + F.bid, nslot = 2 * F.G;
    const int nsamp = 256;
    for (int item = slot; item < 2304; item += (slot < nsamp) ? 2304 : (nslot - nsamp)) {
        const bool sample = item < 256; const int hc = sample ? item : item - 256, chain = hc >> 1, vt = hc & 1;
        const int hd = chain & 15, e = (chain >> 4) & 1, b = chain >> 5;
        const int NC = sample ? (L_S / 32) : (L_P / 32), tokb = sample ? NPR + b * L_S : b * L_P;
        f32x16 ST[2];
        if (sample) { const float* s0 = INP(F, I_ST) + ((((size_t)b * 4 + layer) * 2 + e) * 16 + hd) * 4096;
#pragma unroll
            for (int kt = 0; kt < 2; ++kt)
#pragma unroll
                for (int g = 0; g < 4; ++g) { const f32x4 v = *(const f32x4*)(s0 + (32 * vt + r) * 64 + 32 * kt + 8 * g + 4 * h);
                    ST[kt][4 * g] = v[0]; ST[kt][4 * g + 1] = v[1]; ST[kt][4 * g + 2] = v[2]; ST[kt][4 * g + 3] = v[3]; }
        } else {
#pragma unroll
            for (int kt = 0; kt < 2; ++kt)
#pragma unroll
                for (int i = 0; i < 16; ++i) ST[kt][i] = 0.f;
        }
#define CS_DMA(C, BUFP) do { const int run_ = (tokb >> 5) + (e ? NC - 1 - (C) : (C)); int ln_ = lane_id(); asm volatile("" : "+v"(ln_));     \
            _Pragma("unroll") for (int i_ = 0; i_ < 4; ++i_) { const int q_ = ln_ + 64 * i_, p_ = q_ >> 3, cc_ = q_ & 7; \
                const bf16* g_ = til + ((size_t)(run_ * 32 + (e ? 31 - p_ : p_)) * 16 + hd) * TILP + e * 256 + 8 * cc_; \
                __builtin_amdgcn_global_load_lds((const unsigned*)(g_), (LAS unsigned*)((BUFP) + CS_AT + i_ * 1024), 16, 0, 0); \
                __builtin_amdgcn_global_load_lds((const unsigned*)(g_ + 64), (LAS unsigned*)((BUFP) + CS_BT + i_ * 1024), 16, 0, 0); \
                __builtin_amdgcn_global_load_lds((const unsigned*)(g_ + 128), (LAS unsigned*)((BUFP) + CS_KT + i_ * 1024), 16, 0, 0); \
                __builtin_amdgcn_global_load_lds((const unsigned*)(g_ + 192), (LAS unsigned*)((BUFP) + CS_RT + i_ * 1024), 16, 0, 0); \
                __builtin_amdgcn_global_load_lds((const unsigned*)(g_ - e * 256 + 512), (LAS unsigned*)((BUFP) + CS_VV + i_ * 1024), 16, 0, 0); } \
            const size_t unit_ = ((size_t)run_ * 2 + e) * 16 + hd; \
            _Pragma("unroll") for (int i_ = 0; i_ < 2; ++i_) __builtin_amdgcn_global_load_lds((const unsigned*)(tinv + unit_ * 1024 + (ln_ + 64 * i_) * 8), (LAS unsigned*)((BUFP) + CS_TI + i_ * 1024), 16, 0, 0); \
            __builtin_amdgcn_global_load_lds((const unsigned*)(wtb + unit_ * 64 + (ln_ & 15) * 4), (LAS unsigned*)((BUFP) + CS_WT), 16, 0, 0); } while (0)
        CS_DMA(0, lbase);
        auto chunk = [&](auto bi_, int c) __attribute__((always_inline)) {
            constexpr int BI = decltype(bi_)::value;
            const LAS unsigned char* B = lbase + BI * CS_BUF;
            if (c == 0) asm volatile("s_waitcnt vmcnt(0)" ::: "memory");
            else asm volatile("s_waitcnt vmcnt(16)" ::: "memory");
            if (c + 1 < NC) CS_DMA(c + 1, lbase + (1 - BI) * CS_BUF);
            bf16x8 nkaF[2], nbrF[2], nkrF[2];
#define CS_NMAT(OUTF, OFFA, OFFB, STRICT) do { f32x16 n_; _Pragma("unroll") for (int i = 0; i < 16; ++i) n_[i] = 0.f; \
                    _Pragma("unroll") for (int ks = 0; ks < 4; ++ks) { const int o = r * 128 + (16 * ks + 8 * h) * 2; \
                        n_ = MFMA32(*(const LAS bf16x8*)(B + (OFFA) + o), *(const LAS bf16x8*)(B + (OFFB) + o), n_); } \
                    _Pragma("unroll") for (int i = 0; i < 16; ++i) { const int row = (i & 3) + 8 * (i >> 2) + 4 * h; n_[i] = ((STRICT) ? (row < r) : (row <= r)) ? n_[i] : 0.f; } \
                    OUTF[0] = packf(n_, 0); OUTF[1] = packf(n_, 1); } while (0)
            CS_NMAT(nkaF, CS_KT, CS_AT, true);
            CS_NMAT(nbrF, CS_BT, CS_RT, false);
            CS_NMAT(nkrF, CS_KT, CS_RT, false);
#undef CS_NMAT
            const unsigned tra = (unsigned)(size_t)(B) + (4 * h + tq) * 128 + (16 * blk + 4 * tp) * 2 + vt * 64;
            const unsigned trk = (unsigned)(size_t)(B) + (4 * h + tq) * 128 + (16 * blk + 4 * tp) * 2;
            bf16x8 vvF[2], btF[2][2], ktF[2][2];
            {   s16x4 t_[20];
                asm volatile("ds_read_b64_tr_b16 %0, %20 offset:%22\n\tds_read_b64_tr_b16 %1, %20 offset:%22+1024\n\tds_read_b64_tr_b16 %2, %20 offset:%22+2048\n\tds_read_b64_tr_b16 %3, %20 offset:%22+3072\n\t"
                             "ds_read_b64_tr_b16 %4, %21 offset:%23\n\tds_read_b64_tr_b16 %5, %21 offset:%23+1024\n\tds_read_b64_tr_b16 %6, %21 offset:%23+2048\n\tds_read_b64_tr_b16 %7, %21 offset:%23+3072\n\t"
                             "ds_read_b64_tr_b16 %8, %21 offset:%23+64\n\tds_read_b64_tr_b16 %9, %21 offset:%23+64+1024\n\tds_read_b64_tr_b16 %10, %21 offset:%23+64+2048\n\tds_read_b64_tr_b16 %11, %21 offset:%23+64+3072\n\t"
                             "ds_read_b64_tr_b16 %12, %21 offset:%24\n\tds_read_b64_tr_b16 %13, %21 offset:%24+1024\n\tds_read_b64_tr_b16 %14, %21 offset:%24+2048\n\tds_read_b64_tr_b16 %15, %21 offset:%24+3072\n\t"
                             "ds_read_b64_tr_b16 %16, %21 offset:%24+64\n\tds_read_b64_tr_b16 %17, %21 offset:%24+64+1024\n\tds_read_b64_tr_b16 %18, %21 offset:%24+64+2048\n\tds_read_b64_tr_b16 %19, %21 offset:%24+64+3072\n\ts_waitcnt lgkmcnt(0)"
                             : "=&v"(t_[0]), "=&v"(t_[1]), "=&v"(t_[2]), "=&v"(t_[3]), "=&v"(t_[4]), "=&v"(t_[5]), "=&v"(t_[6]), "=&v"(t_[7]), "=&v"(t_[8]), "=&v"(t_[9]),
                               "=&v"(t_[10]), "=&v"(t_[11]), "=&v"(t_[12]), "=&v"(t_[13]), "=&v"(t_[14]), "=&v"(t_[15]), "=&v"(t_[16]), "=&v"(t_[17]), "=&v"(t_[18]), "=&v"(t_[19])
                             : "v"(tra), "v"(trk), "n"(CS_VV), "n"(CS_BT), "n"(CS_KT));
#define CS_FR(I) (bf16x8)__builtin_shufflevector(t_[I], t_[I + 1], 0, 1, 2, 3, 4, 5, 6, 7)
                vvF[0] = CS_FR(0); vvF[1] = CS_FR(2); btF[0][0] = CS_FR(4); btF[0][1] = CS_FR(6); btF[1][0] = CS_FR(8); btF[1][1] = CS_FR(10);
                ktF[0][0] = CS_FR(12); ktF[0][1] = CS_FR(14); ktF[1][0] = CS_FR(16); ktF[1][1] = CS_FR(18);
#undef CS_FR
            }
#define CS_APERM(OFF, KT, S) ({ const LAS unsigned char* p_ = B + (OFF) + r * 128 + (32 * (KT) + 16 * (S) + 4 * h) * 2; \
                const u32x2 lo_ = *(const LAS u32x2*)p_, hi_ = *(const LAS u32x2*)(p_ + 16); __builtin_bit_cast(bf16x8, (u32x4){lo_.x, lo_.y, hi_.x, hi_.y}); })
            bf16x8 uF[2];
            f32x16 rhsB, yC, stK[2];
#pragma unroll
            for (int i = 0; i < 16; ++i) { rhsB[i] = 0.f; yC[i] = 0.f; stK[0][i] = 0.f; stK[1][i] = 0.f; }
#pragma unroll
            for (int s = 0; s < 2; ++s) { rhsB = MFMA32(nkaF[s], vvF[s], rhsB); yC = MFMA32(nkrF[s], vvF[s], yC); stK[0] = MFMA32(ktF[0][s], vvF[s], stK[0]); stK[1] = MFMA32(ktF[1][s], vvF[s], stK[1]); }
            {   f32x16 rhs = rhsB;
#pragma unroll
                for (int kt = 0; kt < 2; ++kt)
#pragma unroll
                    for (int s = 0; s < 2; ++s) rhs = MFMA32(CS_APERM(CS_AT, kt, s), packf(ST[kt], s), rhs);
                f32x16 u;
#pragma unroll
                for (int i = 0; i < 16; ++i) u[i] = 0.f;
#pragma unroll
                for (int s = 0; s < 2; ++s) { const LAS unsigned char* p_ = B + CS_TI + r * 64 + (16 * s + 4 * h) * 2;
                    const u32x2 lo_ = *(const LAS u32x2*)p_, hi_ = *(const LAS u32x2*)(p_ + 16);
                    u = MFMA32(__builtin_bit_cast(bf16x8, (u32x4){lo_.x, lo_.y, hi_.x, hi_.y}), packf(rhs, s), u); }
                uF[0] = packf(u, 0); uF[1] = packf(u, 1);
            }
            {   const int run = (tokb >> 5) + (e ? NC - 1 - c : c);
                f32x16 y = yC;
#pragma unroll
                for (int kt = 0; kt < 2; ++kt)
#pragma unroll
                    for (int s = 0; s < 2; ++s) y = MFMA32(CS_APERM(CS_RT, kt, s), packf(ST[kt], s), y);
#pragma unroll
                for (int s = 0; s < 2; ++s) y = MFMA32(nbrF[s], uF[s], y);
#pragma unroll
                for (int i = 0; i < 16; ++i) { const int p = (i & 3) + 8 * (i >> 2) + 4 * h; const size_t tok = (size_t)(run * 32 + (e ? 31 - p : p));
                    Y[((size_t)e * M + tok) * 1024 + hd * 64 + 32 * vt + r] = y[i]; }
            }
#pragma unroll
            for (int kt = 0; kt < 2; ++kt) {
                f32x4 wt[4];
#pragma unroll
                for (int g = 0; g < 4; ++g) wt[g] = *(const LAS f32x4*)(B + CS_WT + (32 * kt + 8 * g + 4 * h) * 4);
#pragma unroll
                for (int s = 0; s < 2; ++s) ST[kt] = MFMA32(btF[kt][s], uF[s], ST[kt]);
#pragma unroll
                for (int i = 0; i < 16; ++i) ST[kt][i] = (ST[kt][i] + stK[kt][i]) * wt[i >> 2][i & 3];
            }
        };
#pragma unroll 1
        for (int c2 = 0; c2 < NC; c2 += 2) { chunk(IC<0>{}, c2); chunk(IC<1>{}, c2 + 1); }
#undef CS_APERM
#undef CS_DMA
        if (!sample) { float* so = OUTP(F) + OUT_ST + ((((size_t)b * 4 + layer) * 2 + e) * 16 + hd) * 4096;
#pragma unroll
            for (int kt = 0; kt < 2; ++kt)
#pragma unroll
                for (int g = 0; g < 4; ++g) *(f32x4*)(so + (32 * vt + r) * 64 + 32 * kt + 8 * g + 4 * h) = (f32x4){ST[kt][4 * g], ST[kt][4 * g + 1], ST[kt][4 * g + 2], ST[kt][4 * g + 3]};
        }
    }
    asm volatile("s_waitcnt vmcnt(0)" ::: "memory");
}

__device__ __forceinline__ void rwkv_post_phase(const Frame& F, const Args& a, int layer) {
    unsigned char* ws = WSP(F);
    const float* Y = (const float*)(ws + WS_H);
    const bf16* til = (const bf16*)(ws + WS_TIL); const bf16* gbuf = (const bf16*)(ws + WS_G); const float* bonus = (const float*)(ws + WS_BONUS);
    bf16* oall = (bf16*)(ws + WS_OALL);
    const int lane = F.lane;
    for (int item = F.wave * F.G + F.bid; item < 2048; item += 8 * F.G) {
        const int tok0 = (item >> 2) * 32, cg = item & 3, c4 = cg * 256 + 4 * lane, head = cg * 4 + (lane >> 4), hl = 4 * (lane & 15);
        const f32x4 gng = *(const f32x4*)(INP(F, I_GNG) + layer * 1024 + c4), gnb = *(const f32x4*)(INP(F, I_GNB) + layer * 1024 + c4);
#pragma unroll 1
        for (int ch = 0; ch < 4; ++ch) {
            f32x4 y0[8], y1[8]; u32x2 vw[8], gw[8]; float bn[8];
#pragma unroll
            for (int i = 0; i < 8; ++i) { const size_t tok = (size_t)(tok0 + ch * 8 + i);
                y0[i] = *(const f32x4*)(Y + tok * 1024 + c4); y1[i] = *(const f32x4*)(Y + ((size_t)M + tok) * 1024 + c4);
                vw[i] = *(const u32x2*)(til + (tok * 16 + head) * TILP + 512 + hl); gw[i] = *(const u32x2*)(gbuf + tok * 1024 + c4); bn[i] = bonus[tok * 16 + head]; }
#pragma unroll
            for (int i = 0; i < 8; ++i) { const size_t tok = (size_t)(tok0 + ch * 8 + i);
                const f32x4 y = y0[i] + y1[i];
                const float mu = row_sum16((y[0] + y[1]) + (y[2] + y[3])) * (1.0f / 64.0f);
                const f32x4 dd = y - mu;
                const float var = row_sum16((dd[0] * dd[0] + dd[1] * dd[1]) + (dd[2] * dd[2] + dd[3] * dd[3])) * (1.0f / 64.0f);
                const f32x4 yn = dd * (1.0f / sqrtf(var + 64e-5f)) * gng + gnb;
                const f32x4 o = (yn + bn[i] * unpack4(vw[i])) * unpack4(gw[i]);
                *(u32x2*)(oall + tok * 3072 + 1024 + c4) = pack4(o);
            }
        }
    }
}

__device__ __forceinline__ void hyena_prep_phase(const Frame& F, const Args& a, int layer) {
    unsigned char* ws = WSP(F);
    const bf16* proj = (const bf16*)(ws + WS_PROJ);
    bf16* zT = (bf16*)(ws + WS_ZT);
    const float* cw = INP(F, I_HCW) + (size_t)layer * 3 * 3072; const float* cb = INP(F, I_HCB) + (size_t)layer * 3072;
    const int gw = F.bid * 8 + F.wave, NGW = F.G * 8, lane = F.lane, tsub = lane >> 4, cq = lane & 15;
    LAS bf16* tl = (LAS bf16*)(F.lds + F.wave * 16384);
    for (int it = gw; it < 256 * 16; it += NGW) {
        const int tt0 = (it >> 4) * 64, c0 = (it & 15) * 64, c4 = c0 + 4 * cq;
        const int t0 = tt0 < NPR ? (tt0 & 255) : ((tt0 - NPR) & 2047), L = tt0 < NPR ? L_P : L_S;
        f32x4 w1[3], w2[3];
#pragma unroll
        for (int tp = 0; tp < 3; ++tp) { w1[tp] = *(const f32x4*)(cw + tp * 3072 + 1024 + c4); w2[tp] = *(const f32x4*)(cw + tp * 3072 + 2048 + c4); }
        const f32x4 b1 = *(const f32x4*)(cb + 1024 + c4), b2 = *(const f32x4*)(cb + 2048 + c4);
        const bf16* px = proj + (size_t)tt0 * NPROJ + COL_X1 + c4;
#pragma unroll 1
        for (int hf = 0; hf < 2; ++hf) {
            u32x2 xr[8][3], vr[8][3];
#pragma unroll
            for (int i = 0; i < 8; ++i) { const int tt = 4 * (hf * 8 + i) + tsub;
#pragma unroll
                for (int d = 0; d < 3; ++d) { const int t = t0 + tt + d - 1; const bool ok = (t >= 0) && (t < L); const bf16* p = px + (long)(tt + d - 1) * NPROJ;
                    xr[i][d] = ok ? *(const u32x2*)p : (u32x2){0u, 0u}; vr[i][d] = ok ? *(const u32x2*)(p + 1024) : (u32x2){0u, 0u}; } }
#pragma unroll
            for (int i = 0; i < 8; ++i) { const int tt = 4 * (hf * 8 + i) + tsub;
                const f32x4 x1c = unpack4(xr[i][0]) * w1[0] + unpack4(xr[i][1]) * w1[1] + unpack4(xr[i][2]) * w1[2] + b1;
                const f32x4 vvc = unpack4(vr[i][0]) * w2[0] + unpack4(vr[i][1]) * w2[1] + unpack4(vr[i][2]) * w2[2] + b2;
                *(LAS u32x2*)(tl + tt * 68 + 4 * cq) = pack4(x1c * vvc); }
        }
        LDS_WAIT(); asm volatile("" ::: "memory");
#pragma unroll
        for (int j = 0; j < 8; ++j) { const int id = lane + 64 * j, ch = id >> 3, tg = id & 7; const LAS bf16* s = tl + (8 * tg) * 68 + ch;
            u32x4 o; o.x = (unsigned)s[0] | ((unsigned)s[68] << 16); o.y = (unsigned)s[2 * 68] | ((unsigned)s[3 * 68] << 16); o.z = (unsigned)s[4 * 68] | ((unsigned)s[5 * 68] << 16); o.w = (unsigned)s[6 * 68] | ((unsigned)s[7 * 68] << 16);
            *(u32x4*)(zT + (size_t)(c0 + ch) * M + tt0 + 8 * tg) = o; }
        LDS_WAIT(); asm volatile("" ::: "memory");
    }
}

__device__ __forceinline__ void hyena_conv_phase(const Frame& F, const Args& a, int layer) {
    unsigned char* ws = WSP(F);
    bf16* zT = (bf16*)(ws + WS_ZT);
    const float* FNORM = (const float*)(ws + WS_CTL) + CW_FNORM;
    const int lane = F.lane, w = F.wave, r = lane & 31, h = lane >> 5;
    LAS unsigned char* lds = F.lds;
    for (int u = F.bid; u < 2048; u += F.G) {
        const bool sample = u < 1024; const int c = u & 1023;
        const int L = sample ? L_S : L_P, LP = sample ? LPS : LPP, FCS = LP * 2;
        const int ZROW = (L + 448) * 2, ZOFF = 2 * FCS;
        const int NB = sample ? 4 : 32, tokb = sample ? NPR : 0;
        const bf16* fsrc = sample ? (const bf16*)(ws + WS_FS) + ((size_t)layer * 1024 + c) * LPS : (const bf16*)(ws + WS_FP) + ((size_t)layer * 1024 + c) * LPP;
        __syncthreads();
        for (int i = F.tid; i < LP / 8; i += 512) *(LAS u32x4*)(lds + i * 16) = *(const u32x4*)(fsrc + i * 8);
        for (int i = F.tid; i < LP; i += 512) *(LAS bf16*)(lds + FCS + i * 2) = (i + 1 < LP) ? fsrc[i + 1] : (bf16)0;
        { const int cpr = L / 8;
          for (int i = F.tid; i < NB * cpr; i += 512) { const int b = i / cpr, q = i - b * cpr;
              *(LAS u32x4*)(lds + ZOFF + b * ZROW + 448 + q * 16) = *(const u32x4*)(zT + (size_t)c * M + tokb + b * L + q * 8); }
          if (sample) for (int i = F.tid; i < NB * 56; i += 512) { const int b = i / 56, q = i - b * 56;
              *(LAS u32x4*)(lds + ZOFF + b * ZROW + (q < 28 ? q * 16 : 448 + L * 2 + (q - 28) * 16)) = (u32x4){0u, 0u, 0u, 0u}; } }
        __syncthreads();
        const int nbl = sample ? 2 : 5;
        const int I0 = sample ? 8 * w : w;
        const int b = r & (NB - 1), I = I0 + (r >> nbl);
        int dlo = (sample ? I0 - 63 : I0 - 7), dhi = (sample ? I0 + 7 : I0);
        const int dmax = L / 64;
        dlo = dlo < -dmax ? -dmax : dlo; dhi = dhi > dmax ? dmax : dhi;
        f32x16 acc;
#pragma unroll
        for (int i = 0; i < 16; ++i) acc[i] = 0.f;
        const LAS unsigned char* zb = lds + ZOFF + b * ZROW + (224 + 8 * h) * 2;
#pragma unroll 2
        for (int d = dlo; d <= dhi; ++d) {
#pragma unroll
            for (int ks = 0; ks < 2; ++ks) {
                const int st = (L / 2 - 1) - 32 * d - r + 16 * ks + 8 * h + 32;
                const int par = st & 1;
                const LAS unsigned* ap = (const LAS unsigned*)(lds + par * FCS + (st - par) * 2);
                const u32x4 aw = (u32x4){ap[0], ap[1], ap[2], ap[3]};
                const bf16x8 af = __builtin_bit_cast(bf16x8, aw);
                const bf16x8 bfr = *(const LAS bf16x8*)(zb + (32 * (I - d) + 16 * ks) * 2);
                acc = __builtin_amdgcn_mfma_f32_32x32x16_bf16(af, bfr, acc, 0, 0, 0);
            }
        }
        const float inv = 1.0f / (FNORM[((size_t)layer * 2 + (sample ? 0 : 1)) * 1024 + c] + 1e-6f);
        const float dco = INP(F, I_HD)[layer * 1024 + c];
        __syncthreads();
#pragma unroll
        for (int g = 0; g < 4; ++g) {
            const int t = 32 * I + 8 * g + 4 * h;
            const LAS bf16* zp = (const LAS bf16*)(lds + ZOFF + b * ZROW + (224 + t) * 2);
            float o[4];
#pragma unroll
            for (int j = 0; j < 4; ++j) o[j] = acc[4 * g + j] * inv + bf2f(zp[j]) * dco;
            *(u32x2*)(zT + (size_t)c * M + tokb + b * L + t) = (u32x2){cvtpk(o[0], o[1]), cvtpk(o[2], o[3])};
        }
    }
    __syncthreads();
}

__device__ __forceinline__ void hyena_post_phase(const Frame& F, const Args& a, int layer, LAS bf16* tl, int gw, int NGW) {
    unsigned char* ws = WSP(F);
    const bf16* proj = (const bf16*)(ws + WS_PROJ);
    const bf16* yT = (const bf16*)(ws + WS_ZT);
    bf16* oall = (bf16*)(ws + WS_OALL);
    const float* cw = INP(F, I_HCW) + (size_t)layer * 3 * 3072; const float* cb = INP(F, I_HCB) + (size_t)layer * 3072;
    const int lane = F.lane, tsub = lane >> 4, cq = lane & 15;
    for (int it = gw; it < 256 * 16; it += NGW) {
        const int tt0 = (it >> 4) * 64, c0 = (it & 15) * 64, c4 = c0 + 4 * cq;
        const int t0 = tt0 < NPR ? (tt0 & 255) : ((tt0 - NPR) & 2047), L = tt0 < NPR ? L_P : L_S;
        {   u32x4 tmp[8];
#pragma unroll
            for (int j = 0; j < 8; ++j) { const int id = lane + 64 * j, ch = id >> 3, tg = id & 7; tmp[j] = *(const u32x4*)(yT + (size_t)(c0 + ch) * M + tt0 + 8 * tg); }
#pragma unroll
            for (int j = 0; j < 8; ++j) { const int id = lane + 64 * j, ch = id >> 3, tg = id & 7; LAS unsigned* d = (LAS unsigned*)(tl + ch * 68 + 8 * tg);
                d[0] = tmp[j].x; d[1] = tmp[j].y; d[2] = tmp[j].z; d[3] = tmp[j].w; } }
        LDS_WAIT(); asm volatile("" ::: "memory");
        f32x4 w0[3];
#pragma unroll
        for (int tp = 0; tp < 3; ++tp) w0[tp] = *(const f32x4*)(cw + tp * 3072 + c4);
        const f32x4 b0 = *(const f32x4*)(cb + c4);
        const bf16* px = proj + (size_t)tt0 * NPROJ + COL_X0 + c4;
#pragma unroll 1
        for (int hf = 0; hf < 2; ++hf) {
            u32x2 xr[8][3];
#pragma unroll
            for (int i = 0; i < 8; ++i) { const int tt = 4 * (hf * 8 + i) + tsub;
#pragma unroll
                for (int d = 0; d < 3; ++d) { const int t = t0 + tt + d - 1; const bool ok = (t >= 0) && (t < L); xr[i][d] = ok ? *(const u32x2*)(px + (long)(tt + d - 1) * NPROJ) : (u32x2){0u, 0u}; } }
#pragma unroll
            for (int i = 0; i < 8; ++i) { const int tt = 4 * (hf * 8 + i) + tsub;
                const f32x4 x0c = unpack4(xr[i][0]) * w0[0] + unpack4(xr[i][1]) * w0[1] + unpack4(xr[i][2]) * w0[2] + b0;
                const f32x4 yv = (f32x4){bf2f(tl[(4 * cq + 0) * 68 + tt]), bf2f(tl[(4 * cq + 1) * 68 + tt]), bf2f(tl[(4 * cq + 2) * 68 + tt]), bf2f(tl[(4 * cq + 3) * 68 + tt])};
                *(u32x2*)(oall + (size_t)(tt0 + tt) * 3072 + 2048 + c4) = pack4(x0c * yv); }
        }
        LDS_WAIT(); asm volatile("" ::: "memory");
    }
}

constexpr int NPL = 11, PH_LAYER0 = 2, PH_FINAL = PH_LAYER0 + DEPTH * NPL, N_PHASES = PH_FINAL + 1;

__global__ void __launch_bounds__(512, 2) mega(Args args) {
    extern __shared__ __attribute__((aligned(16))) unsigned char lds_raw[];
    Frame F;
    F.lds = (LAS unsigned char*)lds_raw;
    F.tid = threadIdx.x; F.lane = F.tid & 63; F.wave = __builtin_amdgcn_readfirstlane(F.tid >> 6);
    F.G = gridDim.x; F.bid = blockIdx.x;
    for (int u = F.tid; u < (LDS_BYTES - LDSCTL_OFF) / 4; u += 512) ((LAS unsigned*)(F.lds + LDSCTL_OFF))[u] = 0u;
    __syncthreads();
    if (F.tid < 48) { const unsigned long long p = F.tid < 46 ? (unsigned long long)args.in[F.tid] : (F.tid == 46 ? (unsigned long long)args.out : (unsigned long long)args.ws);
        ((LAS unsigned*)(F.lds + LDS_ARGT))[2 * F.tid] = (unsigned)p; ((LAS unsigned*)(F.lds + LDS_ARGT))[2 * F.tid + 1] = (unsigned)(p >> 32); }
    __syncthreads();
    unsigned char* ws = WSP(F);
    unsigned* ctl = (unsigned*)(ws + WS_CTL);
    int lo = args.ph_lo, hi = args.ph_hi;
    const bool single = (hi - lo) > 1;
    XcdBarrier bar; bar.bar = ctl + CW_BAR; bar.x = 0; bar.st = (volatile LAS unsigned*)(F.lds + LDSCTL_OFF + 64); bar.wave = F.wave;
    if (single) bar = xcd_barrier_post(ctl + CW_BAR, (volatile LAS unsigned*)(F.lds + LDSCTL_OFF + 64), F.wave);
#ifndef MK_EN
#define MK_EN 0xFFFFFF
#endif
#define IN(k) (lo <= (k) && (k) < hi)
#define EN(b) ((MK_EN >> (b)) & 1)
#ifndef MK_DUP
#define MK_DUP -1
#endif
#define REPS(k) ((MK_DUP == (k)) ? 2 : 1)
#define FRESH() do { F.lane = lane_id(); asm volatile("" : "+v"(F.lane), "+s"(F.bid), "+s"(F.wave), "+s"(F.G)); F.tid = F.wave * 64 + F.lane; } while (0)
#define SEAM(k) do { if (IN(k) && IN((k) + 1)) xcd_barrier(bar); } while (0)

    if (EN(20) && IN(0)) { FRESH(); prologue0(F, args); SEAM(0); }
    if (EN(21) && IN(1)) { FRESH(); prologue1(F, args); SEAM(1); }

    bf16* Hb = (bf16*)(ws + WS_H); bf16* proj = (bf16*)(ws + WS_PROJ); bf16* oall = (bf16*)(ws + WS_OALL);
    float* x = OUTP(F);
#pragma unroll 1
    for (int l = 0; l < DEPTH; ++l) {
        const int pb = PH_LAYER0 + l * NPL;
        asm volatile("" : "+s"(lo), "+s"(hi));
        const float* mod = (const float*)(ws + WS_MOD) + (size_t)l * 5 * 12288;
        if (EN(0) && IN(pb + 0)) { FRESH();
            norm_phase(F, l == 0 ? INP(F, I_XP) : x, l == 0 ? INP(F, I_XS) : x + (size_t)NPR * D, l == 0 ? x : nullptr, INP(F, I_LN1) + l * D, mod, 0, 1, Hb);
            SEAM(pb + 0);
        }
        if (EN(1) && IN(pb + 1)) { FRESH();
            pg8::Gemm g{Hb, (const bf16*)(ws + WS_WIN) + (size_t)l * NPROJ * D, D, D, D, 0, 0, 0};
            pg8::Order S; S.init(M, NPROJ, F.G, F.bid, 1);
            pg8::EpiProj E{proj, x + OUT_CK, x + OUT_CV, l};
            pg8::gemm_phase(F.lds, g, S, E, F.wave);
            SEAM(pb + 1);
        }
        if (EN(2) && IN(pb + 2)) { FRESH();
            {   pg8::Gemm g{proj + COL_LW, (const bf16*)(ws + WS_W2T) + (size_t)l * 5120 * 128, NPROJ, 128, 128, 0, 128, 4};
                pg8::Order5 S; S.init(M, F.G, F.bid);
                pg8::EpiLora2 E{(bf16*)(ws + WS_DEC), (bf16*)(ws + WS_A), (bf16*)(ws + WS_G), INP(F, I_W0) + l * 2048, INP(F, I_A0) + l * 2048};
                pg8::gemm_phase(F.lds, g, S, E, F.wave); }
            FRESH(); attention_phase(F, args, l);
            FRESH(); hyena_prep_phase(F, args, l);
            SEAM(pb + 2);
        }
        if (EN(3) && IN(pb + 3)) { FRESH(); rwkv_prep_phase(F, args, l); FRESH(); hyena_conv_phase(F, args, l); SEAM(pb + 3); }
        if (EN(4) && IN(pb + 4)) { FRESH(); rwkv_cscan_phase(F, args, l); SEAM(pb + 4); }
        if (EN(5) && IN(pb + 5)) { FRESH(); rwkv_post_phase(F, args, l); SEAM(pb + 5); }
        if (EN(6) && IN(pb + 6)) { FRESH();
            pg8::Gemm g{oall, (const bf16*)(ws + WS_WP) + (size_t)l * 3 * D * 1024, 3072, 1024, 1024, 1024, 0, 8};
            pg8::Order S; S.init(M, D, F.G, F.bid, 3);
            pg8::EpiMerge E{proj, Hb};
            pg8::gemm_phase(F.lds, g, S, E, F.wave);
            SEAM(pb + 6);
        }
        if (EN(7) && IN(pb + 7)) { FRESH();
            pg8::Gemm g{Hb, (const bf16*)(ws + WS_WOUT) + (size_t)l * D * D, D, D, D, 0, 0, 0};
            pg8::Order S; S.init(M, D, F.G, F.bid, 1);
            pg8::EpiResid E{x, mod + 2 * D, nullptr, 1.0f};
            pg8::gemm_phase(F.lds, g, S, E, F.wave);
            SEAM(pb + 7);
        }
        if (EN(8) && IN(pb + 8)) { FRESH(); norm_phase(F, x, x + (size_t)NPR * D, nullptr, INP(F, I_LN2) + l * D, mod, 3, 4, Hb); SEAM(pb + 8); }
        if (EN(9) && IN(pb + 9)) { FRESH();
            pg8::Gemm g{Hb, (const bf16*)(ws + WS_WFF1) + (size_t)l * D * DFF, D, D, D, 0, 0, 0};
            pg8::Order S; S.init(M, DFF, F.G, F.bid, 1);
            pg8::EpiFF1 E{proj, INP(F, I_BFF1) + l * DFF};
            pg8::gemm_phase(F.lds, g, S, E, F.wave);
            SEAM(pb + 9);
        }
        if (EN(10) && IN(pb + 10)) { FRESH();
            pg8::Gemm g{proj, (const bf16*)(ws + WS_WFF2) + (size_t)l * D * DFF, DFF, DFF, DFF, 0, 0, 0};
            pg8::Order S; S.init(M, D, F.G, F.bid, 1);
            pg8::EpiResid E{x, mod + 5 * D, INP(F, I_BFF2) + l * D, 1.0f};
            pg8::gemm_phase(F.lds, g, S, E, F.wave);
            SEAM(pb + 10);
        }
    }
    asm volatile("" : "+s"(lo), "+s"(hi));
    if (EN(22) && IN(PH_FINAL)) { FRESH(); final_norm_phase(F, OUTP(F), INP(F, I_FING)); }
#undef IN
#undef SEAM
}

extern "C" void kernel_launch(void* const* d_in, const int* in_sizes, int n_in, void* d_out, int out_size, void* d_ws, size_t ws_size, hipStream_t stream) {
    static int grid = 0;
    if (grid == 0) {
        if (n_in != N_INPUTS || (size_t)out_size != OUT_TOTAL || ws_size < WS_END) { fprintf(stderr, "kernel_launch: unexpected shapes: n_in %d out %d ws %zu\n", n_in, out_size, ws_size); grid = -1; return; }
        int dev = 0, cus = 0, per_cu = 0;
        if (hipGetDevice(&dev) != hipSuccess || hipDeviceGetAttribute(&cus, hipDeviceAttributeMultiprocessorCount, dev) != hipSuccess) { grid = -1; return; }
        if (hipFuncSetAttribute((const void*)mega, hipFuncAttributeMaxDynamicSharedMemorySize, LDS_BYTES) != hipSuccess) { fprintf(stderr, "kernel_launch: hipFuncSetAttribute failed\n"); grid = -1; return; }
        if (hipOccupancyMaxActiveBlocksPerMultiprocessor(&per_cu, (const void*)mega, 512, LDS_BYTES) != hipSuccess || per_cu < 1) { fprintf(stderr, "kernel_launch: occupancy query says %d\n", per_cu); }
        (void)hipGetLastError();
        grid = cus;
    }
    if (grid < 0) return;
    (void)hipMemsetAsync((char*)d_ws + WS_CTL, 0, CTL_ZERO_BYTES, stream);
    Args a{};
    for (int i = 0; i < N_INPUTS; ++i) a.in[i] = (const float*)d_in[i];
    a.out = (float*)d_out; a.ws = (unsigned char*)d_ws;
#if MK_MULTI
    for (int ph = 0; ph < N_PHASES; ++ph) { a.ph_lo = ph; a.ph_hi = ph + 1; hipLaunchKernelGGL(mega, dim3(grid), dim3(512), LDS_BYTES, stream, a); }
#else
    a.ph_lo = 0; a.ph_hi = N_PHASES;
    hipLaunchKernelGGL(mega, dim3(grid), dim3(512), LDS_BYTES, stream, a);
#endif
    const hipError_t le = hipPeekAtLastError();
    if (le != hipSuccess) fprintf(stderr, "kernel_launch: launch failed: %s\n", hipGetErrorName(le));
}
```

Before: 12.55 ms.

## Keep residual stream in bf16, chain merge accumulation, overlap modulation with projection

The residual stream moves from fp32 in the output buffer to a bf16 workspace copy, which roughly halves residual read and write traffic in the norm and residual epilogues. The gated branch merge now accumulates in registers across branches by rescaling with gate ratios, instead of reading back and rewriting the merged buffer for every branch. Next-layer modulation partials are computed by idle workgroups during the projection GEMM tail. Smaller edits include fast rcp-based sigmoid and tanh, nontemporal loads, rsq, a reworked LoRA epilogue with wider stores, and Hyena filter-norm partial sums. The bf16 residual and the divide-by-gate rescaling both reduce numerical precision.

```diff
diff --git a/kernel.hip b/kernel.hip
--- a/kernel.hip
+++ b/kernel.hip
@@ -30,6 +30,7 @@
 
 constexpr size_t MiB = 1u << 20;
 constexpr size_t WS_CTL = 0, CTL_ZERO_BYTES = 1 * MiB;
+constexpr size_t WS_FNP = 1 * MiB;
 constexpr size_t WS_WIN = 2 * MiB;
 constexpr size_t WS_W2T = 250 * MiB;
 constexpr size_t WS_WP = 260 * MiB;
@@ -41,6 +42,7 @@
 constexpr size_t WS_PROJ = 724 * MiB;
 constexpr size_t WS_OALL = 1220 * MiB;
 constexpr size_t WS_DEC = 1316 * MiB;
+constexpr size_t WS_X = 1380 * MiB;
 constexpr size_t WS_G = 1444 * MiB;
 constexpr size_t WS_TIL = 1476 * MiB;
 constexpr size_t WS_CK = 1764 * MiB;
@@ -79,7 +81,8 @@
 }
 __device__ __forceinline__ float xor32(float v, int lane) { return __int_as_float(__builtin_amdgcn_ds_bpermute((lane ^ 32) << 2, __float_as_int(v))); }
 __device__ __forceinline__ int lane_id() { return (int)__builtin_amdgcn_mbcnt_hi(~0u, __builtin_amdgcn_mbcnt_lo(~0u, 0u)); }
-__device__ __forceinline__ float sigmoidf_(float x) { return 1.0f / (1.0f + __expf(-x)); }
+__device__ __forceinline__ float sigmoidf_(float x) { return __builtin_amdgcn_rcpf(1.0f + __expf(-x)); }
+__device__ __forceinline__ float tanhf_(float x) { return 1.0f - 2.0f * __builtin_amdgcn_rcpf(1.0f + __expf(2.0f * x)); }
 
 #define XB_TMO      128
 #define XB_XCNT(j)  (256  + 64 * (j))
@@ -151,7 +154,7 @@
 __device__ __forceinline__ const float* INP(const Frame& F, int k) {
     const LAS unsigned* t = (const LAS unsigned*)(F.lds + LDS_ARGT) + 2 * k;
     const unsigned lo = __builtin_amdgcn_readfirstlane(t[0]), hi = __builtin_amdgcn_readfirstlane(t[1]);
-    return (const float*)(((unsigned long long)hi << 32) | lo);
+    return (const float*)(const GAS float*)(((unsigned long long)hi << 32) | lo);
 }
 __device__ __forceinline__ float* OUTP(const Frame& F) { return (float*)INP(F, 46); }
 __device__ __forceinline__ unsigned char* WSP(const Frame& F) { return (unsigned char*)INP(F, 47); }
@@ -168,6 +171,7 @@
 struct Order {
     int nM, nN, nwg, G, c, nbr;
     __device__ void init(int Mrows, int N, int G_, int c_, int nbr_) { nM = Mrows / BM; nN = N / BM; nwg = nM * nN; G = G_; c = c_; nbr = nbr_; }
+    __device__ int nbr_() const { return nbr; }
     __device__ bool next(int i, Unit& u) const {
         const int it = i / nbr; u.br = i - it * nbr;
         const long L = (long)it * G + c; if (L >= nwg) return false;
@@ -179,6 +183,7 @@
 struct Order5 {
     Order o;
     __device__ void init(int Mrows, int G_, int c_) { o.init(Mrows, 20 * BM, G_, c_, 1); }
+    __device__ int nbr_() const { return 1; }
     __device__ bool next(int i, Unit& u) const { if (!o.next(i, u)) return false; u.br = u.pn >> 2; u.pn &= 3; return true; }
 };
 
@@ -248,6 +253,7 @@
         if (wr == 0) PG8_BAR;
         E(acc, cur, wr, wc, fr, fq);
         if (!has_next) break;
+        if (!Epi::CHAIN || cur.br == S.nbr_() - 1) {
 #pragma unroll
         for (int a = 0; a < 2; ++a)
 #pragma unroll
@@ -256,6 +262,7 @@
                 for (int m = 0; m < 4; ++m)
 #pragma unroll
                     for (int n = 0; n < 2; ++n) acc[a][b][m][n] = (f32x4){0.f, 0.f, 0.f, 0.f};
+        }
         cur = nxt; cA = nA; cB = nB; ++ui;
         if (wr == 1) PG8_BAR;
     }
@@ -275,11 +282,11 @@
 #undef PG8_SCHED
 }
 
-__device__ __forceinline__ float mrow_sel(int row) { return 0.f; }
+__device__ __forceinline__ float gclamp(float g) { return fmaxf(g, 1e-20f); }
 __device__ __forceinline__ int modrow(int row) { return row < NPR ? 0 : 1 + ((row - NPR) >> 11); }
 
 struct EpiProj {
-    static constexpr bool PERM = true;
+    static constexpr bool PERM = true; static constexpr bool CHAIN = false;
     bf16* proj; float* outk; float* outv; int layer;
     __device__ __forceinline__ void operator()(const f32x4 (&acc)[2][2][4][2], const Unit& u, int wr, int wc, int fr, int fq) const {
         { int t_ = lane_id(); asm volatile("" : "+v"(t_)); fr = t_ & 15; fq = (t_ >> 4) & 3; }
@@ -297,7 +304,7 @@
                     f32x4 v0 = acc[ai][bj][m][0], v1 = acc[ai][bj][m][1];
                     if (mode == 1) { if (colb + bj * HALF < COL_G1A) {
 #pragma unroll
-                        for (int j = 0; j < 4; ++j) { v0[j] = tanhf(v0[j]); v1[j] = tanhf(v1[j]); } } }
+                        for (int j = 0; j < 4; ++j) { v0[j] = tanhf_(v0[j]); v1[j] = tanhf_(v1[j]); } } }
                     else if (mode == 3) {
 #pragma unroll
                         for (int j = 0; j < 4; ++j) { v0[j] = sigmoidf_(v0[j]); v1[j] = sigmoidf_(v1[j]); } }
@@ -314,98 +321,121 @@
     }
 };
 struct EpiLora2 {
-    static constexpr bool PERM = true;
+    static constexpr bool PERM = true; static constexpr bool CHAIN = false;
     bf16* dec; bf16* abuf; bf16* gbuf; const float* w0; const float* a0;
     __device__ __forceinline__ void operator()(const f32x4 (&acc)[2][2][4][2], const Unit& u, int wr, int wc, int fr, int fq) const {
         { int t_ = lane_id(); asm volatile("" : "+v"(t_)); fr = t_ & 15; fq = (t_ >> 4) & 3; }
         const int row0 = u.pm * BM + wr * 64 + fr, colb = u.pn * BM + wc * 32 + 8 * fq;
         const int br = u.br, e = br & 1;
         const float* bsrc = (br < 2) ? w0 + e * 1024 : a0 + e * 1024;
-#pragma unroll
-        for (int bj = 0; bj < 2; ++bj)
-#pragma unroll
-            for (int n = 0; n < 2; ++n) {
-                const int ch = colb + bj * HALF + 4 * n;
-                f32x4 b0 = (f32x4){0.f, 0.f, 0.f, 0.f};
-                if (br < 4) b0 = *(const f32x4*)(bsrc + ch);
-#pragma unroll
-                for (int ai = 0; ai < 2; ++ai)
-#pragma unroll
-                    for (int m = 0; m < 4; ++m) {
-                        const int row = row0 + ai * HALF + m * 16;
-                        f32x4 v0 = acc[ai][bj][m][n] + b0;
-                        if (br < 2) {
-#pragma unroll
-                            for (int j = 0; j < 4; ++j) v0[j] = -0.6065306597126334f * sigmoidf_(v0[j]);
-                            *(u32x2*)(dec + ((size_t)row * 2 + e) * 1024 + ch) = (u32x2){cvtpk(v0[0], v0[1]), cvtpk(v0[2], v0[3])};
-                        } else {
-                            if (br < 4) {
-#pragma unroll
-                                for (int j = 0; j < 4; ++j) v0[j] = sigmoidf_(v0[j]); }
-                            bf16* dst = (br < 4) ? abuf + ((size_t)row * 2 + e) * 1024 + ch : gbuf + (size_t)row * 1024 + ch;
-                            *(u32x2*)dst = (u32x2){cvtpk(v0[0], v0[1]), cvtpk(v0[2], v0[3])};
-                        }
-                        __builtin_amdgcn_sched_barrier(0);
+        bf16* obase = (br < 2) ? dec + (size_t)e * 1024 : (br < 4 ? abuf + (size_t)e * 1024 : gbuf);
+        const size_t opitch = (br < 4) ? 2048 : 1024;
+#pragma unroll
+        for (int bj = 0; bj < 2; ++bj) {
+            const int ch = colb + bj * HALF;
+            f32x4 b0 = (f32x4){0.f, 0.f, 0.f, 0.f}, b1 = b0;
+            if (br < 4) { b0 = *(const f32x4*)(bsrc + ch); b1 = *(const f32x4*)(bsrc + ch + 4); }
+#pragma unroll
+            for (int ai = 0; ai < 2; ++ai)
+#pragma unroll
+                for (int m = 0; m < 4; ++m) {
+                    const int row = row0 + ai * HALF + m * 16;
+                    f32x4 v0 = acc[ai][bj][m][0] + b0, v1 = acc[ai][bj][m][1] + b1;
+                    if (br < 4) {
+#pragma unroll
+                        for (int j = 0; j < 4; ++j) { v0[j] = sigmoidf_(v0[j]); v1[j] = sigmoidf_(v1[j]); }
+                        if (br < 2) { v0 = v0 * -0.6065306597126334f; v1 = v1 * -0.6065306597126334f; }
                     }
-            }
+                    u32x4 w; w.x = cvtpk(v0[0], v0[1]); w.y = cvtpk(v0[2], v0[3]); w.z = cvtpk(v1[0], v1[1]); w.w = cvtpk(v1[2], v1[3]);
+                    *(u32x4*)(obase + (size_t)row * opitch + ch) = w;
+                    __builtin_amdgcn_sched_barrier(0);
+                }
+        }
     }
 };
 struct EpiMerge {
-    static constexpr bool PERM = true;
+    static constexpr bool PERM = true; static constexpr bool CHAIN = true;
     const bf16* proj; bf16* merged;
+    __device__ __forceinline__ void operator()(f32x4 (&acc)[2][2][4][2], const Unit& u, int wr, int wc, int fr, int fq) const {
+        { int t_ = lane_id(); asm volatile("" : "+v"(t_)); fr = t_ & 15; fq = (t_ >> 4) & 3; }
+        const int row0 = u.pm * BM + wr * 64 + fr, colb = u.pn * BM + wc * 32 + 8 * fq;
+        const int br = u.br;
+        const bf16* gbase = proj + (size_t)row0 * NPROJ + COL_GL + br * 2048 + colb;
+        if (br < 2) {
+#pragma unroll
+            for (int ai = 0; ai < 2; ++ai) {
+                u32x4 ga[4][2], gb[4][2];
+#pragma unroll
+                for (int m = 0; m < 4; ++m)
+#pragma unroll
+                    for (int bj = 0; bj < 2; ++bj) { const bf16* gp = gbase + (size_t)(ai * HALF + m * 16) * NPROJ + bj * HALF;
+                        ga[m][bj] = *(const u32x4*)gp; gb[m][bj] = *(const u32x4*)(gp + 2048); }
+#pragma unroll
+                for (int m = 0; m < 4; ++m)
+#pragma unroll
+                    for (int bj = 0; bj < 2; ++bj) {
+                        const u32x4 a = ga[m][bj], b = gb[m][bj];
+                        f32x4& v0 = acc[ai][bj][m][0]; f32x4& v1 = acc[ai][bj][m][1];
+                        v0[0] *= gclamp(bflo(a.x)) * __builtin_amdgcn_rcpf(gclamp(bflo(b.x))); v0[1] *= gclamp(bfhi(a.x)) * __builtin_amdgcn_rcpf(gclamp(bfhi(b.x)));
+                        v0[2] *= gclamp(bflo(a.y)) * __builtin_amdgcn_rcpf(gclamp(bflo(b.y))); v0[3] *= gclamp(bfhi(a.y)) * __builtin_amdgcn_rcpf(gclamp(bfhi(b.y)));
+                        v1[0] *= gclamp(bflo(a.z)) * __builtin_amdgcn_rcpf(gclamp(bflo(b.z))); v1[1] *= gclamp(bfhi(a.z)) * __builtin_amdgcn_rcpf(gclamp(bfhi(b.z)));
+                        v1[2] *= gclamp(bflo(a.w)) * __builtin_amdgcn_rcpf(gclamp(bflo(b.w))); v1[3] *= gclamp(bfhi(a.w)) * __builtin_amdgcn_rcpf(gclamp(bfhi(b.w)));
+                    }
+                asm volatile("" ::: "memory"); }
+        } else {
+#pragma unroll
+            for (int ai = 0; ai < 2; ++ai)
+#pragma unroll
+                for (int m = 0; m < 4; ++m) {
+                    const int row = row0 + ai * HALF + m * 16;
+#pragma unroll
+                    for (int bj = 0; bj < 2; ++bj) {
+                        const int col = colb + bj * HALF;
+                        const u32x4 gw = *(const u32x4*)(gbase + (size_t)(ai * HALF + m * 16) * NPROJ + bj * HALF);
+                        f32x4 v0 = acc[ai][bj][m][0], v1 = acc[ai][bj][m][1];
+                        v0[0] *= gclamp(bflo(gw.x)); v0[1] *= gclamp(bfhi(gw.x)); v0[2] *= gclamp(bflo(gw.y)); v0[3] *= gclamp(bfhi(gw.y));
+                        v1[0] *= gclamp(bflo(gw.z)); v1[1] *= gclamp(bfhi(gw.z)); v1[2] *= gclamp(bflo(gw.w)); v1[3] *= gclamp(bfhi(gw.w));
+                        u32x4 w; w.x = cvtpk(v0[0], v0[1]); w.y = cvtpk(v0[2], v0[3]); w.z = cvtpk(v1[0], v1[1]); w.w = cvtpk(v1[2], v1[3]);
+                        *(u32x4*)(merged + (size_t)row * D + col) = w;
+                    }
+                }
+        }
+    }
+};
+struct EpiResid {
+    static constexpr bool PERM = true; static constexpr bool CHAIN = false;
+    bf16* x; const float* gate;   const float* bias;
     __device__ __forceinline__ void operator()(const f32x4 (&acc)[2][2][4][2], const Unit& u, int wr, int wc, int fr, int fq) const {
         { int t_ = lane_id(); asm volatile("" : "+v"(t_)); fr = t_ & 15; fq = (t_ >> 4) & 3; }
         const int row0 = u.pm * BM + wr * 64 + fr, colb = u.pn * BM + wc * 32 + 8 * fq;
-        const int br = u.br;
-#pragma unroll
-        for (int ai = 0; ai < 2; ++ai)
-#pragma unroll
-            for (int m = 0; m < 4; ++m) {
-                const int row = row0 + ai * HALF + m * 16;
-#pragma unroll
-                for (int bj = 0; bj < 2; ++bj) {
-                    const int col = colb + bj * HALF;
-                    const u32x4 gw = *(const u32x4*)(proj + (size_t)row * NPROJ + COL_GL + br * 2048 + col);
-                    bf16* dst = merged + (size_t)row * D + col;
-                    f32x4 v0 = acc[ai][bj][m][0], v1 = acc[ai][bj][m][1];
-                    v0[0] *= bflo(gw.x); v0[1] *= bfhi(gw.x); v0[2] *= bflo(gw.y); v0[3] *= bfhi(gw.y);
-                    v1[0] *= bflo(gw.z); v1[1] *= bfhi(gw.z); v1[2] *= bflo(gw.w); v1[3] *= bfhi(gw.w);
-                    if (br > 0) { const u32x4 pw = *(const u32x4*)dst;
-                        v0[0] += bflo(pw.x); v0[1] += bfhi(pw.x); v0[2] += bflo(pw.y); v0[3] += bfhi(pw.y);
-                        v1[0] += bflo(pw.z); v1[1] += bfhi(pw.z); v1[2] += bflo(pw.w); v1[3] += bfhi(pw.w); }
-                    u32x4 w; w.x = cvtpk(v0[0], v0[1]); w.y = cvtpk(v0[2], v0[3]); w.z = cvtpk(v1[0], v1[1]); w.w = cvtpk(v1[2], v1[3]);
-                    *(u32x4*)dst = w;
-                }
-            }
-    }
-};
-struct EpiResid {
-    static constexpr bool PERM = false;
-    float* x; const float* gate;   const float* bias; float gscale;
-    __device__ __forceinline__ void operator()(const f32x4 (&acc)[2][2][4][2], const Unit& u, int wr, int wc, int fr, int fq) const {
-        { int t_ = lane_id(); asm volatile("" : "+v"(t_)); fr = t_ & 15; fq = (t_ >> 4) & 3; }
-        const int row0 = u.pm * BM + wr * 64 + fr, col0 = u.pn * BM + wc * 32 + 4 * fq;
         const int mr = modrow(u.pm * BM);
         const float* gp = gate + (size_t)mr * 12288;
         f32x4 gv[2][2], bv[2][2];
 #pragma unroll
         for (int bj = 0; bj < 2; ++bj)
 #pragma unroll
-            for (int n = 0; n < 2; ++n) { gv[bj][n] = *(const f32x4*)(gp + col0 + bj * HALF + n * 16) * gscale;
-                bv[bj][n] = bias ? *(const f32x4*)(bias + col0 + bj * HALF + n * 16) : (f32x4){0.f, 0.f, 0.f, 0.f}; }
-#pragma unroll
-        for (int ai = 0; ai < 2; ++ai)
-#pragma unroll
-            for (int m = 0; m < 4; ++m) { float* rowp = x + (size_t)(row0 + ai * HALF + m * 16) * D + col0;
-#pragma unroll
-                for (int bj = 0; bj < 2; ++bj)
-#pragma unroll
-                    for (int n = 0; n < 2; ++n) { f32x4* p = (f32x4*)(rowp + bj * HALF + n * 16); const f32x4 xo = *p; *p = xo + gv[bj][n] * (acc[ai][bj][m][n] + bv[bj][n]); }
-                asm volatile("" ::: "memory"); }
+            for (int n = 0; n < 2; ++n) { gv[bj][n] = *(const f32x4*)(gp + colb + bj * HALF + 4 * n);
+                bv[bj][n] = bias ? *(const f32x4*)(bias + colb + bj * HALF + 4 * n) : (f32x4){0.f, 0.f, 0.f, 0.f}; }
+        bf16* base = x + (size_t)row0 * D + colb;
+#pragma unroll
+        for (int ai = 0; ai < 2; ++ai) {
+            u32x4 xo[4][2];
+#pragma unroll
+            for (int m = 0; m < 4; ++m)
+#pragma unroll
+                for (int bj = 0; bj < 2; ++bj) xo[m][bj] = *(const u32x4*)(base + (size_t)(ai * HALF + m * 16) * D + bj * HALF);
+#pragma unroll
+            for (int m = 0; m < 4; ++m)
+#pragma unroll
+                for (int bj = 0; bj < 2; ++bj) { const u32x4 p = xo[m][bj];
+                    const f32x4 o0 = (f32x4){bflo(p.x), bfhi(p.x), bflo(p.y), bfhi(p.y)} + gv[bj][0] * (acc[ai][bj][m][0] + bv[bj][0]);
+                    const f32x4 o1 = (f32x4){bflo(p.z), bfhi(p.z), bflo(p.w), bfhi(p.w)} + gv[bj][1] * (acc[ai][bj][m][1] + bv[bj][1]);
+                    *(u32x4*)(base + (size_t)(ai * HALF + m * 16) * D + bj * HALF) = (u32x4){cvtpk(o0[0], o0[1]), cvtpk(o0[2], o0[3]), cvtpk(o1[0], o1[1]), cvtpk(o1[2], o1[3])}; }
+            asm volatile("" ::: "memory"); }
     }
 };
 struct EpiFF1 {
-    static constexpr bool PERM = true;
+    static constexpr bool PERM = true; static constexpr bool CHAIN = false;
     bf16* U; const float* bias;
     __device__ __forceinline__ void operator()(const f32x4 (&acc)[2][2][4][2], const Unit& u, int wr, int wc, int fr, int fq) const {
         { int t_ = lane_id(); asm volatile("" : "+v"(t_)); fr = t_ & 15; fq = (t_ >> 4) & 3; }
@@ -434,15 +464,16 @@
     const float* src = W + (size_t)k0 * N + n;
     float v[32];
 #pragma unroll
-    for (int i = 0; i < 32; ++i) v[i] = src[(size_t)i * N];
+    for (int i = 0; i < 32; ++i) v[i] = __builtin_nontemporal_load(src + (size_t)i * N);
     bf16* dst = WT + (size_t)(row_off + n) * ldk + k0;
 #pragma unroll
     for (int q = 0; q < 4; ++q) *(u32x4*)(dst + 8 * q) = (u32x4){cvtpk(v[8 * q], v[8 * q + 1]), cvtpk(v[8 * q + 2], v[8 * q + 3]), cvtpk(v[8 * q + 4], v[8 * q + 5]), cvtpk(v[8 * q + 6], v[8 * q + 7])};
     (void)scr; (void)K;
 }
 
-__device__ __forceinline__ void convert_layer(const Frame& F, int l, LAS bf16* scr, int gw, int NGW) {
+__device__ __forceinline__ void convert_layer(const Frame& F, int l, LAS bf16* scr, int gw, int NGW, int part) {
     unsigned char* ws = WSP(F);
+    if (part & 1) {
         bf16* WinT = (bf16*)(ws + WS_WIN) + (size_t)l * NPROJ * D;
         {   const int n_items = (D / 32) * (15360 / 64); const float* W = INP(F, I_WIN) + (size_t)l * D * 15360;
             for (int it = gw; it < n_items; it += NGW) transpose_item(W, D, 15360, WinT, D, 0, scr, it, F.lane); }
@@ -454,6 +485,17 @@
         {   const int n_items = (D / 32) * 2; const float* W = INP(F, I_G1) + (size_t)l * D * 128;
             for (int it = gw; it < n_items; it += NGW) transpose_item(W, D, 128, WinT, D, COL_LW + 256, scr, it, F.lane); }
         for (int i = gw * 64 + F.lane; i < 128 * D / 8; i += NGW * 64) ((u32x4*)(WinT + (size_t)15744 * D))[i] = (u32x4){0u, 0u, 0u, 0u};
+        {   bf16* W2T = (bf16*)(ws + WS_W2T) + (size_t)l * 5120 * 128;
+            const float* w2 = INP(F, I_W2) + (size_t)l * 2 * 64 * 1024; const float* a2 = INP(F, I_A2) + (size_t)l * 2 * 64 * 1024; const float* g2 = INP(F, I_G2) + (size_t)l * 128 * 1024;
+            for (int it = gw; it < 32 * 6; it += NGW) { const int m = it / 32, sub = it % 32;
+                const float* W = m == 0 ? w2 : (m == 1 ? w2 + 65536 : (m == 2 ? a2 : (m == 3 ? a2 + 65536 : (m == 4 ? g2 : g2 + 65536))));
+                const int br = m < 4 ? m : 4, koff = m < 4 ? 64 * (m & 1) : (m == 4 ? 0 : 64);
+                transpose_item(W, 64, 1024, W2T + (size_t)br * 1024 * 128 + koff, 128, 0, scr, sub, F.lane); }
+            for (int i = gw * 64 + F.lane; i < 4096 * 8; i += NGW * 64) { const int n = i >> 3, k8 = (i & 7) * 8, br = n >> 10;
+                *(u32x4*)(W2T + (size_t)n * 128 + ((br & 1) ? 0 : 64) + k8) = (u32x4){0u, 0u, 0u, 0u}; }
+        }
+    }
+    if (part & 2) {
         for (int br = 0; br < 3; ++br) { const float* W = INP(F, I_WPA + br) + (size_t)l * 1024 * D; bf16* WT = (bf16*)(ws + WS_WP) + ((size_t)l * 3 + br) * D * 1024;
             const int n_items = (1024 / 32) * (D / 64);
             for (int it = gw; it < n_items; it += NGW) transpose_item(W, 1024, D, WT, 1024, 0, scr, it, F.lane); }
@@ -463,54 +505,60 @@
             for (int it = gw; it < n_items; it += NGW) transpose_item(W, D, DFF, WT, D, 0, scr, it, F.lane); }
         {   const float* W = INP(F, I_FF2) + (size_t)l * D * DFF; bf16* WT = (bf16*)(ws + WS_WFF2) + (size_t)l * D * DFF; const int n_items = (DFF / 32) * (D / 64);
             for (int it = gw; it < n_items; it += NGW) transpose_item(W, DFF, D, WT, DFF, 0, scr, it, F.lane); }
-        {   bf16* W2T = (bf16*)(ws + WS_W2T) + (size_t)l * 5120 * 128;
-            const float* w2 = INP(F, I_W2) + (size_t)l * 2 * 64 * 1024; const float* a2 = INP(F, I_A2) + (size_t)l * 2 * 64 * 1024; const float* g2 = INP(F, I_G2) + (size_t)l * 128 * 1024;
-            for (int it = gw; it < 32 * 6; it += NGW) { const int m = it / 32, sub = it % 32;
-                const float* W = m == 0 ? w2 : (m == 1 ? w2 + 65536 : (m == 2 ? a2 : (m == 3 ? a2 + 65536 : (m == 4 ? g2 : g2 + 65536))));
-                const int br = m < 4 ? m : 4, koff = m < 4 ? 64 * (m & 1) : (m == 4 ? 0 : 64);
-                transpose_item(W, 64, 1024, W2T + (size_t)br * 1024 * 128 + koff, 128, 0, scr, sub, F.lane); }
-            for (int i = gw * 64 + F.lane; i < 4096 * 8; i += NGW * 64) { const int n = i >> 3, k8 = (i & 7) * 8, br = n >> 10;
-                *(u32x4*)(W2T + (size_t)n * 128 + ((br & 1) ? 0 : 64) + k8) = (u32x4){0u, 0u, 0u, 0u}; }
-        }
-    }
-
+    }
+}
+
+constexpr int MOD_NDS = 16;
+__device__ __forceinline__ void mod_partials(const Frame& F, int l0, int l1, int gw, int NGW) {
+    unsigned char* ws = WSP(F);
+    LAS float* sv = (LAS float*)(F.lds + 65536);
+    __syncthreads();
+    for (int i = F.tid; i < 5 * D; i += 512) { const int r = i / D, d = i - r * D; const float x = (r == 0) ? INP(F, I_CCTX)[d] : INP(F, I_C)[(r - 1) * D + d]; sv[i] = x / (1.0f + __expf(-x)); }
+    __syncthreads();
+    float* PART = (float*)(ws + WS_Q);
+    const int n_items = (l1 - l0) * 48 * MOD_NDS;
+    for (int it = gw; it < n_items; it += NGW) {
+        const int l = l0 + it / (48 * MOD_NDS), rem = it % (48 * MOD_NDS), jc = rem / MOD_NDS, ds = rem % MOD_NDS, j4 = jc * 256 + 4 * F.lane;
+        const float* W = INP(F, I_WMOD) + (size_t)l * D * 12288 + (size_t)(ds * (D / MOD_NDS)) * 12288 + j4;
+        f32x4 acc[5];
+#pragma unroll
+        for (int r = 0; r < 5; ++r) acc[r] = (f32x4){0.f, 0.f, 0.f, 0.f};
+#pragma unroll 4
+        for (int d = 0; d < D / MOD_NDS; d += 4) {
+            f32x4 w[4];
+#pragma unroll
+            for (int q = 0; q < 4; ++q) w[q] = __builtin_nontemporal_load((const f32x4*)(W + (size_t)(d + q) * 12288));
+#pragma unroll
+            for (int r = 0; r < 5; ++r) { const f32x4 s = *(const LAS f32x4*)(sv + r * D + ds * (D / MOD_NDS) + d);
+#pragma unroll
+                for (int q = 0; q < 4; ++q) acc[r] += w[q] * s[q]; }
+        }
+#pragma unroll
+        for (int r = 0; r < 5; ++r) *(f32x4*)(PART + (((size_t)ds * 4 + l) * 5 + r) * 12288 + j4) = acc[r];
+    }
+    __syncthreads();
+}
+__device__ __forceinline__ void mod_reduce(const Frame& F, int l0, int l1) {
+    unsigned char* ws = WSP(F);
+    const float* PART = (const float*)(ws + WS_Q); float* MOD = (float*)(ws + WS_MOD);
+    for (int i = l0 * 5 * 3072 + (F.bid * 8 + F.wave) * 64 + F.lane; i < l1 * 5 * 3072; i += F.G * 8 * 64) {
+        const int l = i / (5 * 3072), j4 = (i % 3072) * 4;
+        f32x4 s = *(const f32x4*)(INP(F, I_BMOD) + l * 12288 + j4);
+#pragma unroll
+        for (int ds = 0; ds < MOD_NDS; ++ds) s += ((const f32x4*)PART)[(size_t)ds * (DEPTH * 5 * 3072) + i];
+        ((f32x4*)MOD)[i] = s; }
+}
 __device__ __forceinline__ void prologue0(const Frame& F, const Args& a) {
     unsigned char* ws = WSP(F);
     LAS bf16* scr = (LAS bf16*)(F.lds + F.wave * 16384);
     const int gw = F.bid * 8 + F.wave, NGW = F.G * 8;
-    convert_layer(F, 0, scr, gw, NGW);
+    convert_layer(F, 0, scr, gw, NGW, 1);
     {   const float* ck = INP(F, I_CK); const float* cv = INP(F, I_CV); bf16* ok = (bf16*)(ws + WS_CK); bf16* ov = (bf16*)(ws + WS_CV);
         const int n4 = 4 * 4 * 256 * 1024 / 4;
         for (int i = gw * 64 + F.lane; i < n4; i += NGW * 64) { const f32x4 x = ((const f32x4*)ck)[i], y = ((const f32x4*)cv)[i];
             ((u32x2*)ok)[i] = (u32x2){cvtpk(x[0], x[1]), cvtpk(x[2], x[3])}; ((u32x2*)ov)[i] = (u32x2){cvtpk(y[0], y[1]), cvtpk(y[2], y[3])}; }
     }
-    {   LAS float* sv = (LAS float*)(F.lds + 65536);
-        __syncthreads();
-        for (int i = F.tid; i < 5 * D; i += 512) { const int r = i / D, d = i - r * D; const float x = (r == 0) ? INP(F, I_CCTX)[d] : INP(F, I_C)[(r - 1) * D + d]; sv[i] = x / (1.0f + __expf(-x)); }
-        __syncthreads();
-        float* PART = (float*)(ws + WS_Q);
-        const int n_items = DEPTH * 48 * 8;
-        for (int it = gw; it < n_items; it += NGW) {
-            const int l = it / 384, rem = it % 384, jc = rem >> 3, ds = rem & 7, j4 = jc * 256 + 4 * F.lane;
-            const float* W = INP(F, I_WMOD) + (size_t)l * D * 12288 + (size_t)(ds * 256) * 12288 + j4;
-            f32x4 acc[5];
-#pragma unroll
-            for (int r = 0; r < 5; ++r) acc[r] = (f32x4){0.f, 0.f, 0.f, 0.f};
-#pragma unroll 4
-            for (int d = 0; d < 256; d += 4) {
-                f32x4 w[4];
-#pragma unroll
-                for (int q = 0; q < 4; ++q) w[q] = *(const f32x4*)(W + (size_t)(d + q) * 12288);
-#pragma unroll
-                for (int r = 0; r < 5; ++r) { const f32x4 s = *(const LAS f32x4*)(sv + r * D + ds * 256 + d);
-#pragma unroll
-                    for (int q = 0; q < 4; ++q) acc[r] += w[q] * s[q]; }
-            }
-#pragma unroll
-            for (int r = 0; r < 5; ++r) *(f32x4*)(PART + (((size_t)ds * 4 + l) * 5 + r) * 12288 + j4) = acc[r];
-        }
-        __syncthreads();
-    }
+    mod_partials(F, 0, 1, gw, NGW);
     {   float* T2 = (float*)(ws + WS_T2);
         const int n_items = DEPTH * (L_S + L_P);
         for (int it = gw; it < n_items; it += NGW) {
@@ -546,73 +594,104 @@
 __device__ __forceinline__ void prologue1(const Frame& F, const Args& a) {
     unsigned char* ws = WSP(F);
     const int gw = F.bid * 8 + F.wave, NGW = F.G * 8;
-    {   const float* PART = (const float*)(ws + WS_Q); float* MOD = (float*)(ws + WS_MOD);
-        for (int i = (F.bid * 8 + F.wave) * 64 + F.lane; i < DEPTH * 5 * 12288 / 4; i += F.G * 8 * 64) {
-            const int l = i / (5 * 3072), j4 = (i % 3072) * 4;
-            f32x4 s = *(const f32x4*)(INP(F, I_BMOD) + l * 12288 + j4);
-#pragma unroll
-            for (int ds = 0; ds < 8; ++ds) s += ((const f32x4*)PART)[(size_t)ds * (DEPTH * 5 * 3072) + i];
-            ((f32x4*)MOD)[i] = s; }
-    }
+    mod_reduce(F, 0, 1);
     const float* T2 = (const float*)(ws + WS_T2);
-    float* FNORM = (float*)(ws + WS_CTL) + CW_FNORM;
-    const int items_s = DEPTH * 16 * (L_S / 64), items_p = DEPTH * 16 * (L_P / 64);
-    for (int it = gw; it < items_s + items_p; it += NGW) {
-        int sel, l, cg, tc;
-        if (it < items_s) { sel = 0; l = it / (16 * 32); cg = (it / 32) % 16; tc = it % 32; } else { const int r = it - items_s; sel = 1; l = r / (16 * 4); cg = (r / 4) % 16; tc = r % 4; }
-        const int L = sel ? L_P : L_S, c = cg * 64 + F.lane;
+    float* FNP = (float*)(ws + WS_FNP);
+    for (int it = gw; it < DEPTH * 16 * 32; it += NGW) {
+        const int l = it / (16 * 32), cg = (it / 32) % 16, pc = it % 32, c = cg * 64 + F.lane;
         const float* f3 = INP(F, I_F3) + (size_t)l * 64 * 1024 + c;
         float w3[64];
 #pragma unroll
         for (int j = 0; j < 64; ++j) w3[j] = f3[(size_t)j * 1024];
         const float delta = fabsf(-3.0701134573253946f + (float)c * ((-15.350567286626973f + 3.0701134573253946f) / 1023.0f));
-        bf16* dst = sel ? (bf16*)(ws + WS_FP) + ((size_t)l * 1024 + c) * LPP : (bf16*)(ws + WS_FS) + ((size_t)l * 1024 + c) * LPS;
-        float asum = 0.f;
-        for (int tt = 0; tt < 64; ++tt) {
-            const int t = tc * 64 + tt;
+        bf16* dst_s = (bf16*)(ws + WS_FS) + ((size_t)l * 1024 + c) * LPS; bf16* dst_p = (bf16*)(ws + WS_FP) + ((size_t)l * 1024 + c) * LPP;
+        float asum_s = 0.f, asum_p = 0.f;
+        for (int gg = pc * 72; gg < pc * 72 + 72; ++gg) {
+            const int sel = gg >= L_S ? 1 : 0, t = sel ? gg - L_S : gg, L = sel ? L_P : L_S;
             const float tv = T2[(((size_t)l * 2 + sel) * L_S + t) * 64 + F.lane];
             float s = 0.f;
 #pragma unroll
             for (int j = 0; j < 64; ++j) s += __int_as_float(__builtin_amdgcn_readlane(__float_as_int(tv), j)) * w3[j];
             const float dist = fabsf((float)(t - L / 2)) / (float)L;
             const float fv = s * __expf(-dist * delta);
-            asum += fabsf(fv);
-            dst[32 + (L - 1 - t)] = f2bf(fv);
-        }
-        atomicAdd(FNORM + ((size_t)l * 2 + sel) * 1024 + c, asum);
-    }
-}
-
-__device__ __forceinline__ void norm_phase(const Frame& F, const float* xp, const float* xs, float* xcopy, const float* g, const float* mod, int i_sh, int i_sc, bf16* hout) {
-    const int gw = F.bid * 8 + F.wave, NGW = F.G * 8;
-    for (int row = gw; row < M; row += NGW) {
-        const float* xr = row < NPR ? xp + (size_t)row * D : xs + (size_t)(row - NPR) * D;
-        const float* mr = mod + (size_t)pg8::modrow(row) * 12288;
-        f32x4 v[8]; float ss = 0.f;
-#pragma unroll
-        for (int j = 0; j < 8; ++j) { v[j] = ((const f32x4*)xr)[F.lane + 64 * j]; ss += (v[j][0] * v[j][0] + v[j][1] * v[j][1]) + (v[j][2] * v[j][2] + v[j][3] * v[j][3]); }
-        const float rstd = 1.0f / sqrtf(wave_sum(ss) * (1.0f / D) + 1e-6f);
-        if (xcopy) {
-#pragma unroll
-            for (int j = 0; j < 8; ++j) ((f32x4*)(xcopy + (size_t)row * D))[F.lane + 64 * j] = v[j]; }
-#pragma unroll
-        for (int j = 0; j < 8; ++j) {
-            const f32x4 gg = ((const f32x4*)g)[F.lane + 64 * j], sc = ((const f32x4*)(mr + i_sc * D))[F.lane + 64 * j], sh = ((const f32x4*)(mr + i_sh * D))[F.lane + 64 * j];
-            const f32x4 o = v[j] * rstd * gg * (1.0f + sc) + sh;
-            ((u32x2*)(hout + (size_t)row * D))[F.lane + 64 * j] = (u32x2){cvtpk(o[0], o[1]), cvtpk(o[2], o[3])};
-        }
-    }
-}
-__device__ __forceinline__ void final_norm_phase(const Frame& F, float* x, const float* g) {
-    const int gw = F.bid * 8 + F.wave, NGW = F.G * 8;
-    for (int row = gw; row < M; row += NGW) {
-        float* xr = x + (size_t)row * D;
-        f32x4 v[8]; float ss = 0.f;
-#pragma unroll
-        for (int j = 0; j < 8; ++j) { v[j] = ((const f32x4*)xr)[F.lane + 64 * j]; ss += (v[j][0] * v[j][0] + v[j][1] * v[j][1]) + (v[j][2] * v[j][2] + v[j][3] * v[j][3]); }
-        const float rstd = 1.0f / sqrtf(wave_sum(ss) * (1.0f / D) + 1e-6f);
-#pragma unroll
-        for (int j = 0; j < 8; ++j) { const f32x4 gg = ((const f32x4*)g)[F.lane + 64 * j]; ((f32x4*)xr)[F.lane + 64 * j] = v[j] * rstd * gg; }
+            if (sel) { asum_p += fabsf(fv); dst_p[32 + (L - 1 - t)] = f2bf(fv); } else { asum_s += fabsf(fv); dst_s[32 + (L - 1 - t)] = f2bf(fv); }
+        }
+        FNP[(((size_t)l * 2 + 0) * 1024 + c) * 32 + pc] = asum_s; FNP[(((size_t)l * 2 + 1) * 1024 + c) * 32 + pc] = asum_p;
+    }
+}
+
+template <bool XF32>
+__device__ __forceinline__ void norm_phase(const Frame& F, const void* xp, const void* xs, bf16* xcopy, const float* g, const float* mod, int i_sh, int i_sc, bf16* hout) {
+    const int gw = F.bid * 8 + F.wave, NGW = F.G * 8, lane = F.lane;
+    for (int rg = gw; rg < M / 8; rg += NGW) {
+        const int row0 = rg * 8;
+        const float* mr = mod + (size_t)pg8::modrow(row0) * 12288;
+        f32x4 gs[4][2], sh[4][2];
+#pragma unroll
+        for (int j = 0; j < 4; ++j)
+#pragma unroll
+            for (int q = 0; q < 2; ++q) { const int c = 512 * j + 8 * lane + 4 * q;
+                gs[j][q] = *(const f32x4*)(g + c) * (1.0f + *(const f32x4*)(mr + i_sc * D + c)); sh[j][q] = *(const f32x4*)(mr + i_sh * D + c); }
+#pragma unroll 2
+        for (int rr = 0; rr < 8; ++rr) {
+            const int row = row0 + rr;
+            f32x4 v[4][2]; float ss = 0.f;
+            if (XF32) {
+                const float* xr = row < NPR ? (const float*)xp + (size_t)row * D : (const float*)xs + (size_t)(row - NPR) * D;
+#pragma unroll
+                for (int j = 0; j < 4; ++j)
+#pragma unroll
+                    for (int q = 0; q < 2; ++q) v[j][q] = *(const f32x4*)(xr + 512 * j + 8 * lane + 4 * q);
+            } else {
+                const bf16* xr = (const bf16*)xp + (size_t)row * D;
+                u32x4 w[4];
+#pragma unroll
+                for (int j = 0; j < 4; ++j) w[j] = *(const u32x4*)(xr + 512 * j + 8 * lane);
+#pragma unroll
+                for (int j = 0; j < 4; ++j) { v[j][0] = (f32x4){bflo(w[j].x), bfhi(w[j].x), bflo(w[j].y), bfhi(w[j].y)}; v[j][1] = (f32x4){bflo(w[j].z), bfhi(w[j].z), bflo(w[j].w), bfhi(w[j].w)}; }
+            }
+#pragma unroll
+            for (int j = 0; j < 4; ++j)
+#pragma unroll
+                for (int q = 0; q < 2; ++q) ss += (v[j][q][0] * v[j][q][0] + v[j][q][1] * v[j][q][1]) + (v[j][q][2] * v[j][q][2] + v[j][q][3] * v[j][q][3]);
+            const float rstd = __builtin_amdgcn_rsqf(wave_sum(ss) * (1.0f / D) + 1e-6f);
+            if (XF32) {
+#pragma unroll
+                for (int j = 0; j < 4; ++j)
+                    *(u32x4*)(xcopy + (size_t)row * D + 512 * j + 8 * lane) = (u32x4){cvtpk(v[j][0][0], v[j][0][1]), cvtpk(v[j][0][2], v[j][0][3]), cvtpk(v[j][1][0], v[j][1][1]), cvtpk(v[j][1][2], v[j][1][3])}; }
+#pragma unroll
+            for (int j = 0; j < 4; ++j) {
+                const f32x4 o0 = v[j][0] * rstd * gs[j][0] + sh[j][0], o1 = v[j][1] * rstd * gs[j][1] + sh[j][1];
+                *(u32x4*)(hout + (size_t)row * D + 512 * j + 8 * lane) = (u32x4){cvtpk(o0[0], o0[1]), cvtpk(o0[2], o0[3]), cvtpk(o1[0], o1[1]), cvtpk(o1[2], o1[3])};
+            }
+        }
+    }
+}
+__device__ __forceinline__ void final_norm_phase(const Frame& F, const bf16* xb, float* y, const float* g) {
+    const int gw = F.bid * 8 + F.wave, NGW = F.G * 8, lane = F.lane;
+    for (int rg = gw; rg < M / 8; rg += NGW) {
+        f32x4 gg[4][2];
+#pragma unroll
+        for (int j = 0; j < 4; ++j)
+#pragma unroll
+            for (int q = 0; q < 2; ++q) gg[j][q] = *(const f32x4*)(g + 512 * j + 8 * lane + 4 * q);
+#pragma unroll 2
+        for (int rr = 0; rr < 8; ++rr) {
+            const bf16* xr = xb + (size_t)(rg * 8 + rr) * D;
+            float* yr = y + (size_t)(rg * 8 + rr) * D;
+            u32x4 w[4]; f32x4 v[4][2]; float ss = 0.f;
+#pragma unroll
+            for (int j = 0; j < 4; ++j) w[j] = *(const u32x4*)(xr + 512 * j + 8 * lane);
+#pragma unroll
+            for (int j = 0; j < 4; ++j) { v[j][0] = (f32x4){bflo(w[j].x), bfhi(w[j].x), bflo(w[j].y), bfhi(w[j].y)}; v[j][1] = (f32x4){bflo(w[j].z), bfhi(w[j].z), bflo(w[j].w), bfhi(w[j].w)};
+#pragma unroll
+                for (int q = 0; q < 2; ++q) ss += (v[j][q][0] * v[j][q][0] + v[j][q][1] * v[j][q][1]) + (v[j][q][2] * v[j][q][2] + v[j][q][3] * v[j][q][3]); }
+            const float rstd = __builtin_amdgcn_rsqf(wave_sum(ss) * (1.0f / D) + 1e-6f);
+#pragma unroll
+            for (int j = 0; j < 4; ++j)
+#pragma unroll
+                for (int q = 0; q < 2; ++q) *(f32x4*)(yr + 512 * j + 8 * lane + 4 * q) = v[j][q] * rstd * gg[j][q];
+        }
     }
 }
 
@@ -647,18 +726,18 @@
     for (int kt = 0; kt < NT; ++kt)
 #pragma unroll
         for (int i = 0; i < 16; ++i) {
-            float v = s[kt][i] * 0.125f;
-            if (HASB) v = bias(kt, (i & 3) + 8 * (i >> 2) + 4 * h, v);
+            float v = s[kt][i] * (0.125f * 1.4426950408889634f);
+            if (HASB) v = bias(kt, (i & 3) + 8 * (i >> 2), v);
             s[kt][i] = v; gm = fmaxf(gm, v);
         }
     gm = fmaxf(gm, xor32(gm, lane));
     const float mnew = fmaxf(st.m, gm);
-    const float alpha = __expf(st.m - mnew);
+    const float alpha = __builtin_amdgcn_exp2f(st.m - mnew);
     float ps = 0.f;
 #pragma unroll
     for (int kt = 0; kt < NT; ++kt)
 #pragma unroll
-        for (int i = 0; i < 16; ++i) { const float p = __expf(s[kt][i] - mnew); s[kt][i] = p; ps += p; }
+        for (int i = 0; i < 16; ++i) { const float p = __builtin_amdgcn_exp2f(s[kt][i] - mnew); s[kt][i] = p; ps += p; }
     st.l = st.l * alpha + ps; st.m = mnew;
 #pragma unroll
     for (int i = 0; i < 16; ++i) { st.o[0][i] *= alpha; st.o[1][i] *= alpha; }
@@ -705,19 +784,19 @@
         if (u < 512) {
             const int b = u >> 4, hd = u & 15;
             const int tok0 = b * 256;
+            bf16x8 qf[4];
+            { const bf16* qp = proj + (size_t)(tok0 + 32 * w + r) * NPROJ + hd * 64 + 8 * h;
+#pragma unroll
+              for (int ks = 0; ks < 4; ++ks) qf[ks] = *(const bf16x8*)(qp + 16 * ks); }
+            const bf16* kbase = proj + (size_t)tok0 * NPROJ + COL_K + hd * 64;
+            bf16x8 kf[2][4];
+            attn_loadk(kf, kbase, (size_t)NPROJ, lane);
             for (int i = F.tid; i < 256 * 8; i += 512) { const int key = i >> 3, pc = i & 7;
                 *(LAS u32x4*)(lds + key * 128 + pc * 16) = *(const u32x4*)(proj + (size_t)(tok0 + key) * NPROJ + COL_V + hd * 64 + pc * 8); }
             __syncthreads();
-            bf16x8 qf[4];
-            { const bf16* qp = proj + (size_t)(tok0 + 32 * w + r) * NPROJ + hd * 64 + 8 * h;
-#pragma unroll
-              for (int ks = 0; ks < 4; ++ks) qf[ks] = *(const bf16x8*)(qp + 16 * ks); }
             AttnState st; st.m = -3.0e38f; st.l = 0.f;
 #pragma unroll
             for (int i = 0; i < 16; ++i) { st.o[0][i] = 0.f; st.o[1][i] = 0.f; }
-            const bf16* kbase = proj + (size_t)tok0 * NPROJ + COL_K + hd * 64;
-            bf16x8 kf[2][4];
-            attn_loadk(kf, kbase, (size_t)NPROJ, lane);
 #pragma unroll 1
             for (int kg = 0; kg < 4; ++kg)
                 attend64<false>(st, qf, kf, kg < 3 ? kbase + (size_t)(64 * (kg + 1)) * NPROJ : nullptr, (size_t)NPROJ, lds + kg * 8192, [&](int, int, float v) { return v; }, lane);
@@ -727,36 +806,36 @@
             const int tokb = NPR + b * 2048;
             int rlo = 4 * rg - 4; rlo = rlo < 0 ? 0 : (rlo > 24 ? 24 : rlo);
             int rhi0 = 4 * rg + 3 - 4; rhi0 = rhi0 < 0 ? 0 : (rhi0 > 24 ? 24 : rhi0); const int nr = rhi0 + 8 - rlo;
+            const int qrow = 4 * rg + (w >> 1), qc = (w & 1) * 32 + r;
+            int r0 = qrow - 4; r0 = r0 < 0 ? 0 : (r0 > 24 ? 24 : r0);
+            const int qtok = tokb + qrow * 64 + (w & 1) * 32 + r;
+            bf16x8 qf[4];
+            { const bf16* qp = proj + (size_t)qtok * NPROJ + hd * 64 + 8 * h;
+#pragma unroll
+              for (int ks = 0; ks < 4; ++ks) qf[ks] = *(const bf16x8*)(qp + 16 * ks); }
+            const bf16* kloc = proj + (size_t)tokb * NPROJ + COL_K + hd * 64;
+            bf16x8 kf[2][4];
+            attn_loadk(kf, kloc + (size_t)(r0 * 64) * NPROJ, (size_t)NPROJ, lane);
             for (int i = F.tid; i < nr * 64 * 8; i += 512) { const int key = i >> 3, pc = i & 7;
                 *(LAS u32x4*)(lds + key * 128 + pc * 16) = *(const u32x4*)(proj + (size_t)(tokb + rlo * 64 + key) * NPROJ + COL_V + hd * 64 + pc * 8); }
             const bf16* cv = (const bf16*)(ws + WS_CV) + ((size_t)(b * 4 + layer) * 256) * 1024 + hd * 64;
             const bf16* ck = (const bf16*)(ws + WS_CK) + ((size_t)(b * 4 + layer) * 256) * 1024 + hd * 64;
             for (int i = F.tid; i < 256 * 8; i += 512) { const int key = i >> 3, pc = i & 7;
                 *(LAS u32x4*)(lds + 90112 + key * 128 + pc * 16) = *(const u32x4*)(cv + (size_t)key * 1024 + pc * 8); }
-            for (int i = F.tid; i < 465; i += 512) rpbl[i] = INP(F, I_RPB)[((size_t)layer * 16 + hd) * 465 + i];
+            for (int i = F.tid; i < 465; i += 512) rpbl[i] = INP(F, I_RPB)[((size_t)layer * 16 + hd) * 465 + i] * 1.4426950408889634f;
             __syncthreads();
-            const int qrow = 4 * rg + (w >> 1), qc = (w & 1) * 32 + r;
-            int r0 = qrow - 4; r0 = r0 < 0 ? 0 : (r0 > 24 ? 24 : r0);
             int c0 = qc - 8; c0 = c0 < 0 ? 0 : (c0 > 48 ? 48 : c0);
-            const int qtok = tokb + qrow * 64 + (w & 1) * 32 + r;
-            bf16x8 qf[4];
-            { const bf16* qp = proj + (size_t)qtok * NPROJ + hd * 64 + 8 * h;
-#pragma unroll
-              for (int ks = 0; ks < 4; ++ks) qf[ks] = *(const bf16x8*)(qp + 16 * ks); }
             AttnState st; st.m = -3.0e38f; st.l = 0.f;
 #pragma unroll
             for (int i = 0; i < 16; ++i) { st.o[0][i] = 0.f; st.o[1][i] = 0.f; }
-            const bf16* kloc = proj + (size_t)tokb * NPROJ + COL_K + hd * 64;
-            bf16x8 kf[2][4];
-            attn_loadk(kf, kloc + (size_t)(r0 * 64) * NPROJ, (size_t)NPROJ, lane);
 #pragma unroll 1
             for (int grp = 0; grp < 12; ++grp) {
                 const bf16* knext = grp < 7 ? kloc + (size_t)((r0 + grp + 1) * 64) * NPROJ : (grp < 11 ? ck + (size_t)((grp - 7) * 64) * 1024 : nullptr);
                 const size_t knstride = grp < 7 ? (size_t)NPROJ : (size_t)1024;
                 if (grp < 8) { const int kr = r0 + grp;
+                    const int cb = c0 - 4 * h; const LAS float* rb = rpbl + (kr - qrow + 7) * 31 + (4 * h - qc + 15);
                     attend64<true>(st, qf, kf, knext, knstride, lds + ((kr - rlo) * 64) * 128,
-                        [&](int kt, int kin, float v) { const int kc = kt * 32 + kin; const bool ok = (kc >= c0) && (kc < c0 + 16);
-                            const int dr = kr - qrow + 7, dc = kc - qc + 15; const int idx = ok ? dr * 31 + dc : 0; return ok ? v + rpbl[idx] : -1.0e30f; }, lane);
+                        [&](int kt, int ci, float v) { const unsigned d = (unsigned)(kt * 32 + ci - cb); const float bv = rb[kt * 32 + ci]; return d < 16u ? v + bv : -1.0e30f; }, lane);
                 } else attend64<false>(st, qf, kf, knext, knstride, lds + 90112 + (grp - 8) * 8192, [&](int, int, float v) { return v; }, lane);
             }
             attn_store(st, oall + (size_t)qtok * 3072 + hd * 64, lane);
@@ -768,15 +847,15 @@
 __device__ __forceinline__ float row_sum16(float v) { v += DPPF(v, 0xB1); v += DPPF(v, 0x4E); v += DPPF(v, 0x141); v += DPPF(v, 0x140); return v; }
 __device__ __forceinline__ f32x4 unpack4(u32x2 w) { return (f32x4){bflo(w.x), bfhi(w.x), bflo(w.y), bfhi(w.y)}; }
 __device__ __forceinline__ u32x2 pack4(f32x4 v) { return (u32x2){cvtpk(v[0], v[1]), cvtpk(v[2], v[3])}; }
-__device__ __forceinline__ void rwkv_tinv_unit(const Frame& F, int unit) {
+__device__ __forceinline__ void rwkv_tinv_pair(const Frame& F, int run, int hd) {
     unsigned char* ws = WSP(F);
     const bf16* til = (const bf16*)(ws + WS_TIL);
     bf16* tinv = (bf16*)(ws + WS_TINV);
     int lane = lane_id(); asm volatile("" : "+v"(lane));
     const int r = lane & 31, h = lane >> 5;
     LAS float* Lw = (LAS float*)(F.lds + F.wave * 16384);
-    {
-        const int run = unit >> 5, e = (unit >> 4) & 1, hd = unit & 15;
+#pragma unroll 1
+    for (int e = 0; e < 2; ++e) {
         const size_t tok = (size_t)(run * 32 + (e ? 31 - r : r));
         const bf16* rowp = til + (tok * 16 + hd) * TILP + e * 256 + 8 * h;
         f32x16 acc;
@@ -791,23 +870,25 @@
         for (int g = 0; g < 4; ++g) { const int j0 = 8 * g + 4 * h; f32x4 v;
 #pragma unroll
             for (int q = 0; q < 4; ++q) v[q] = (j0 + q < r) ? acc[4 * g + q] : 0.f;
-            *(LAS f32x4*)(Lw + r * 36 + j0) = v; }
-        LDS_WAIT(); asm volatile("" ::: "memory");
+            *(LAS f32x4*)(Lw + e * 1152 + r * 36 + j0) = v; }
+    }
+    LDS_WAIT(); asm volatile("" ::: "memory");
+    {   const LAS float* Lh = Lw + h * 1152;
         float X[32];
 #pragma unroll
         for (int i = 0; i < 32; ++i) {
             float s = (i == r) ? 1.f : 0.f;
 #pragma unroll
-            for (int jq = 0; jq < (i + 3) / 4; ++jq) { const f32x4 lv = *(const LAS f32x4*)(Lw + i * 36 + 4 * jq);
+            for (int jq = 0; jq < (i + 3) / 4; ++jq) { const f32x4 lv = *(const LAS f32x4*)(Lh + i * 36 + 4 * jq);
 #pragma unroll
                 for (int q = 0; q < 4; ++q) if (4 * jq + q < i) s += lv[q] * X[4 * jq + q]; }
             X[i] = s;
         }
-        if (h == 0) { bf16* o = tinv + (size_t)unit * 1024 + r;
-#pragma unroll
-            for (int i = 0; i < 32; ++i) o[i * 32] = f2bf(X[i]); }
-        LDS_WAIT(); asm volatile("" ::: "memory");
-    }
+        bf16* o = tinv + (size_t)((run << 5) | (h << 4) | hd) * 1024 + r;
+#pragma unroll
+        for (int i = 0; i < 32; ++i) o[i * 32] = f2bf(X[i]);
+    }
+    LDS_WAIT(); asm volatile("" ::: "memory");
 }
 
 __device__ __forceinline__ f32x4 exp4(f32x4 x) { return (f32x4){__expf(x[0]), __expf(x[1]), __expf(x[2]), __expf(x[3])}; }
@@ -827,12 +908,11 @@
         const int t0 = tok0 < NPR ? (tok0 & 255) : ((tok0 - NPR) & 2047), L = tok0 < NPR ? L_P : L_S;
         const f32x4 kkw = *(const f32x4*)(INP(F, I_KK) + layer * 1024 + c4), kaw = *(const f32x4*)(INP(F, I_KA) + layer * 1024 + c4), rkw = *(const f32x4*)(INP(F, I_RK) + layer * 1024 + c4);
         f32x4 tot1 = (f32x4){0.f, 0.f, 0.f, 0.f};
-#pragma unroll 1
-        for (int q = 0; q < 4; ++q) { f32x4 t[8];
-#pragma unroll
-          for (int i = 0; i < 8; ++i) t[i] = unpack4(*(const u32x2*)(logw + ((size_t)(tok0 + 8 * q + i) * 2 + 1) * 1024 + c4));
-#pragma unroll
-          for (int i = 0; i < 8; ++i) tot1 += t[i]; }
+        {   u32x2 t[32];
+#pragma unroll
+            for (int i = 0; i < 32; ++i) t[i] = *(const u32x2*)(logw + ((size_t)(tok0 + i) * 2 + 1) * 1024 + c4);
+#pragma unroll
+            for (int i = 0; i < 32; ++i) tot1 += unpack4(t[i]); }
         f32x4 pre0 = (f32x4){0.f, 0.f, 0.f, 0.f}, pre1 = pre0, e0prev = (f32x4){1.f, 1.f, 1.f, 1.f};
         const bf16* pbase = proj + (size_t)tok0 * NPROJ + COL_R + c4;
 #pragma unroll 1
@@ -860,7 +940,7 @@
                 const f32x4 rr = x[0], k0 = x[1], vv = x[2];
                 f32x4 kk = k0 * kkw;
                 const float ssq = row_sum16((kk[0] * kk[0] + kk[1] * kk[1]) + (kk[2] * kk[2] + kk[3] * kk[3]));
-                kk = kk * (1.0f / sqrtf(ssq + 1e-12f));
+                kk = kk * __builtin_amdgcn_rsqf(ssq + 1e-12f);
                 const f32x4 a0 = unpack4(av[i][0]), a1 = unpack4(av[i][1]);
                 const f32x4 kd0 = k0 * (1.0f + (a0 - 1.0f) * kaw), kd1 = k0 * (1.0f + (a1 - 1.0f) * kaw);
                 const f32x4 rk = rr * k0 * rkw;
@@ -881,7 +961,7 @@
         *(f32x4*)(wtb + (((size_t)run * 2 + 1) * 16 + head) * 64 + hl) = exp4(tot1);
         asm volatile("s_waitcnt vmcnt(0)" ::: "memory");
 #pragma unroll 1
-        for (int uu = 0; uu < 8; ++uu) rwkv_tinv_unit(F, (run << 5) | ((uu & 1) << 4) | (cg * 4 + (uu >> 1)));
+        for (int uu = 0; uu < 4; ++uu) rwkv_tinv_pair(F, run, cg * 4 + uu);
     }
 }
 
@@ -891,25 +971,21 @@
 }
 #define MFMA32(a, b, c) __builtin_amdgcn_mfma_f32_32x32x16_bf16((a), (b), (c), 0, 0, 0)
 
-#define TR8(F0, F1, F2, F3, A, O0, O1, O2, O3) do { s16x4 l0_, h0_, l1_, h1_, l2_, h2_, l3_, h3_; \
-    asm volatile("ds_read_b64_tr_b16 %0, %8 offset:%9\n\tds_read_b64_tr_b16 %1, %8 offset:%9+1024\n\tds_read_b64_tr_b16 %2, %8 offset:%10\n\tds_read_b64_tr_b16 %3, %8 offset:%10+1024\n\t" \
-                 "ds_read_b64_tr_b16 %4, %8 offset:%11\n\tds_read_b64_tr_b16 %5, %8 offset:%11+1024\n\tds_read_b64_tr_b16 %6, %8 offset:%12\n\tds_read_b64_tr_b16 %7, %8 offset:%12+1024\n\ts_waitcnt lgkmcnt(0)" \
-                 : "=&v"(l0_), "=&v"(h0_), "=&v"(l1_), "=&v"(h1_), "=&v"(l2_), "=&v"(h2_), "=&v"(l3_), "=&v"(h3_) : "v"(A), "n"(O0), "n"(O1), "n"(O2), "n"(O3)); \
-    F0 = __builtin_shufflevector(l0_, h0_, 0, 1, 2, 3, 4, 5, 6, 7); F1 = __builtin_shufflevector(l1_, h1_, 0, 1, 2, 3, 4, 5, 6, 7); \
-    F2 = __builtin_shufflevector(l2_, h2_, 0, 1, 2, 3, 4, 5, 6, 7); F3 = __builtin_shufflevector(l3_, h3_, 0, 1, 2, 3, 4, 5, 6, 7); } while (0)
-#define TR4(F0, F1, A, O0, O1) do { s16x4 l0_, h0_, l1_, h1_; \
-    asm volatile("ds_read_b64_tr_b16 %0, %4 offset:%5\n\tds_read_b64_tr_b16 %1, %4 offset:%5+1024\n\tds_read_b64_tr_b16 %2, %4 offset:%6\n\tds_read_b64_tr_b16 %3, %4 offset:%6+1024\n\ts_waitcnt lgkmcnt(0)" \
-                 : "=&v"(l0_), "=&v"(h0_), "=&v"(l1_), "=&v"(h1_) : "v"(A), "n"(O0), "n"(O1)); \
-    F0 = __builtin_shufflevector(l0_, h0_, 0, 1, 2, 3, 4, 5, 6, 7); F1 = __builtin_shufflevector(l1_, h1_, 0, 1, 2, 3, 4, 5, 6, 7); } while (0)
+__device__ __forceinline__ void glds16(const void* gsrc, unsigned lds_dst) { unsigned keep;
+    asm volatile("s_mov_b32 %0, m0\n\ts_mov_b32 m0, %2\n\ts_nop 0\n\tglobal_load_lds_dwordx4 %1, off\n\ts_mov_b32 m0, %0" : "=&s"(keep) : "v"(gsrc), "s"(lds_dst) : "memory"); }
 template <int V> struct IC { static constexpr int value = V; };
 __device__ __forceinline__ void hyena_post_phase(const Frame& F, const Args& a, int layer, LAS bf16* tl, int gw, int NGW);
 constexpr int CS_BUF = 23552, CS_AT = 0, CS_BT = 4096, CS_KT = 8192, CS_RT = 12288, CS_VV = 16384, CS_TI = 20480, CS_WT = 22528;
 __device__ __forceinline__ void rwkv_cscan_phase(const Frame& F, const Args& a, int layer) {
     if (F.wave >= 2) {
-        if (F.wave < 6) { LAS bf16* sl = (LAS bf16*)(F.lds + 4 * CS_BUF + (F.wave - 2) * 8704);
-            hyena_post_phase(F, a, layer, sl, F.bid * 4 + (F.wave - 2), F.G * 4); }
-        if (layer + 1 < DEPTH) convert_layer(F, layer + 1, nullptr, F.bid * 6 + (F.wave - 2), F.G * 6);
+        if (F.wave == 4 || F.wave == 5) return;
+        const int sw = F.wave < 4 ? F.wave - 2 : F.wave - 4;
+        {   LAS bf16* sl = (LAS bf16*)(F.lds + 4 * CS_BUF + sw * 8704);
+            hyena_post_phase(F, a, layer, sl, F.bid * 4 + sw, F.G * 4); }
+        convert_layer(F, layer, nullptr, F.bid * 4 + sw, F.G * 4, 2);
+        if (layer + 1 < DEPTH) convert_layer(F, layer + 1, nullptr, F.bid * 4 + sw, F.G * 4, 1);
         return; }
+    __builtin_amdgcn_s_setprio(3);
     unsigned char* ws = WSP(F);
     const bf16* til = (const bf16*)(ws + WS_TIL);
     const bf16* tinv = (const bf16*)(ws + WS_TINV);
@@ -938,16 +1014,14 @@
                 for (int i = 0; i < 16; ++i) ST[kt][i] = 0.f;
         }
 #define CS_DMA(C, BUFP) do { const int run_ = (tokb >> 5) + (e ? NC - 1 - (C) : (C)); int ln_ = lane_id(); asm volatile("" : "+v"(ln_));     \
+            const unsigned lb_ = (unsigned)(size_t)(BUFP); \
             _Pragma("unroll") for (int i_ = 0; i_ < 4; ++i_) { const int q_ = ln_ + 64 * i_, p_ = q_ >> 3, cc_ = q_ & 7; \
                 const bf16* g_ = til + ((size_t)(run_ * 32 + (e ? 31 - p_ : p_)) * 16 + hd) * TILP + e * 256 + 8 * cc_; \
-                __builtin_amdgcn_global_load_lds((const unsigned*)(g_), (LAS unsigned*)((BUFP) + CS_AT + i_ * 1024), 16, 0, 0); \
-                __builtin_amdgcn_global_load_lds((const unsigned*)(g_ + 64), (LAS unsigned*)((BUFP) + CS_BT + i_ * 1024), 16, 0, 0); \
-                __builtin_amdgcn_global_load_lds((const unsigned*)(g_ + 128), (LAS unsigned*)((BUFP) + CS_KT + i_ * 1024), 16, 0, 0); \
-                __builtin_amdgcn_global_load_lds((const unsigned*)(g_ + 192), (LAS unsigned*)((BUFP) + CS_RT + i_ * 1024), 16, 0, 0); \
-                __builtin_amdgcn_global_load_lds((const unsigned*)(g_ - e * 256 + 512), (LAS unsigned*)((BUFP) + CS_VV + i_ * 1024), 16, 0, 0); } \
+                glds16(g_, lb_ + CS_AT + i_ * 1024); glds16(g_ + 64, lb_ + CS_BT + i_ * 1024); glds16(g_ + 128, lb_ + CS_KT + i_ * 1024); glds16(g_ + 192, lb_ + CS_RT + i_ * 1024); \
+                glds16(g_ - e * 256 + 512, lb_ + CS_VV + i_ * 1024); } \
             const size_t unit_ = ((size_t)run_ * 2 + e) * 16 + hd; \
-            _Pragma("unroll") for (int i_ = 0; i_ < 2; ++i_) __builtin_amdgcn_global_load_lds((const unsigned*)(tinv + unit_ * 1024 + (ln_ + 64 * i_) * 8), (LAS unsigned*)((BUFP) + CS_TI + i_ * 1024), 16, 0, 0); \
-            __builtin_amdgcn_global_load_lds((const unsigned*)(wtb + unit_ * 64 + (ln_ & 15) * 4), (LAS unsigned*)((BUFP) + CS_WT), 16, 0, 0); } while (0)
+            _Pragma("unroll") for (int i_ = 0; i_ < 2; ++i_) glds16(tinv + unit_ * 1024 + (ln_ + 64 * i_) * 8, lb_ + CS_TI + i_ * 1024); \
+            glds16(wtb + unit_ * 64 + (ln_ & 15) * 4, lb_ + CS_WT); } while (0)
         CS_DMA(0, lbase);
         auto chunk = [&](auto bi_, int c) __attribute__((always_inline)) {
             constexpr int BI = decltype(bi_)::value;
@@ -1039,6 +1113,7 @@
         }
     }
     asm volatile("s_waitcnt vmcnt(0)" ::: "memory");
+    __builtin_amdgcn_s_setprio(0);
 }
 
 __device__ __forceinline__ void rwkv_post_phase(const Frame& F, const Args& a, int layer) {
@@ -1055,7 +1130,7 @@
             f32x4 y0[8], y1[8]; u32x2 vw[8], gw[8]; float bn[8];
 #pragma unroll
             for (int i = 0; i < 8; ++i) { const size_t tok = (size_t)(tok0 + ch * 8 + i);
-                y0[i] = *(const f32x4*)(Y + tok * 1024 + c4); y1[i] = *(const f32x4*)(Y + ((size_t)M + tok) * 1024 + c4);
+                y0[i] = __builtin_nontemporal_load((const f32x4*)(Y + tok * 1024 + c4)); y1[i] = __builtin_nontemporal_load((const f32x4*)(Y + ((size_t)M + tok) * 1024 + c4));
                 vw[i] = *(const u32x2*)(til + (tok * 16 + head) * TILP + 512 + hl); gw[i] = *(const u32x2*)(gbuf + tok * 1024 + c4); bn[i] = bonus[tok * 16 + head]; }
 #pragma unroll
             for (int i = 0; i < 8; ++i) { const size_t tok = (size_t)(tok0 + ch * 8 + i);
@@ -1063,7 +1138,7 @@
                 const float mu = row_sum16((y[0] + y[1]) + (y[2] + y[3])) * (1.0f / 64.0f);
                 const f32x4 dd = y - mu;
                 const float var = row_sum16((dd[0] * dd[0] + dd[1] * dd[1]) + (dd[2] * dd[2] + dd[3] * dd[3])) * (1.0f / 64.0f);
-                const f32x4 yn = dd * (1.0f / sqrtf(var + 64e-5f)) * gng + gnb;
+                const f32x4 yn = dd * __builtin_amdgcn_rsqf(var + 64e-5f) * gng + gnb;
                 const f32x4 o = (yn + bn[i] * unpack4(vw[i])) * unpack4(gw[i]);
                 *(u32x2*)(oall + tok * 3072 + 1024 + c4) = pack4(o);
             }
@@ -1112,7 +1187,7 @@
 __device__ __forceinline__ void hyena_conv_phase(const Frame& F, const Args& a, int layer) {
     unsigned char* ws = WSP(F);
     bf16* zT = (bf16*)(ws + WS_ZT);
-    const float* FNORM = (const float*)(ws + WS_CTL) + CW_FNORM;
+    const float* FNP = (const float*)(ws + WS_FNP);
     const int lane = F.lane, w = F.wave, r = lane & 31, h = lane >> 5;
     LAS unsigned char* lds = F.lds;
     for (int u = F.bid; u < 2048; u += F.G) {
@@ -1153,7 +1228,10 @@
                 acc = __builtin_amdgcn_mfma_f32_32x32x16_bf16(af, bfr, acc, 0, 0, 0);
             }
         }
-        const float inv = 1.0f / (FNORM[((size_t)layer * 2 + (sample ? 0 : 1)) * 1024 + c] + 1e-6f);
+        float fsum = 0.f; { const float* fnp = FNP + (((size_t)layer * 2 + (sample ? 0 : 1)) * 1024 + c) * 32; const int np = 32;
+#pragma unroll 4
+            for (int i = 0; i < np; ++i) fsum += fnp[i]; }
+        const float inv = 1.0f / (fsum + 1e-6f);
         const float dco = INP(F, I_HD)[layer * 1024 + c];
         __syncthreads();
 #pragma unroll
@@ -1232,10 +1310,6 @@
 #endif
 #define IN(k) (lo <= (k) && (k) < hi)
 #define EN(b) ((MK_EN >> (b)) & 1)
-#ifndef MK_DUP
-#define MK_DUP -1
-#endif
-#define REPS(k) ((MK_DUP == (k)) ? 2 : 1)
 #define FRESH() do { F.lane = lane_id(); asm volatile("" : "+v"(F.lane), "+s"(F.bid), "+s"(F.wave), "+s"(F.G)); F.tid = F.wave * 64 + F.lane; } while (0)
 #define SEAM(k) do { if (IN(k) && IN((k) + 1)) xcd_barrier(bar); } while (0)
 
@@ -1243,14 +1317,15 @@
     if (EN(21) && IN(1)) { FRESH(); prologue1(F, args); SEAM(1); }
 
     bf16* Hb = (bf16*)(ws + WS_H); bf16* proj = (bf16*)(ws + WS_PROJ); bf16* oall = (bf16*)(ws + WS_OALL);
-    float* x = OUTP(F);
+    float* x = OUTP(F); bf16* xb = (bf16*)(ws + WS_X);
 #pragma unroll 1
     for (int l = 0; l < DEPTH; ++l) {
         const int pb = PH_LAYER0 + l * NPL;
         asm volatile("" : "+s"(lo), "+s"(hi));
         const float* mod = (const float*)(ws + WS_MOD) + (size_t)l * 5 * 12288;
         if (EN(0) && IN(pb + 0)) { FRESH();
-            norm_phase(F, l == 0 ? INP(F, I_XP) : x, l == 0 ? INP(F, I_XS) : x + (size_t)NPR * D, l == 0 ? x : nullptr, INP(F, I_LN1) + l * D, mod, 0, 1, Hb);
+            if (l == 0) norm_phase<true>(F, INP(F, I_XP), INP(F, I_XS), xb, INP(F, I_LN1), mod, 0, 1, Hb);
+            else norm_phase<false>(F, xb, nullptr, nullptr, INP(F, I_LN1) + l * D, mod, 0, 1, Hb);
             SEAM(pb + 0);
         }
         if (EN(1) && IN(pb + 1)) { FRESH();
@@ -1258,9 +1333,13 @@
             pg8::Order S; S.init(M, NPROJ, F.G, F.bid, 1);
             pg8::EpiProj E{proj, x + OUT_CK, x + OUT_CV, l};
             pg8::gemm_phase(F.lds, g, S, E, F.wave);
+            {   constexpr int nwg = (M / 256) * (NPROJ / 256); const int rem = nwg % F.G;
+                if (l + 1 < DEPTH) { if (rem != 0) { if (F.bid >= rem) { FRESH(); mod_partials(F, l + 1, l + 2, (F.bid - rem) * 8 + F.wave, (F.G - rem) * 8); } }
+                                     else { FRESH(); mod_partials(F, l + 1, l + 2, F.bid * 8 + F.wave, F.G * 8); } } }
             SEAM(pb + 1);
         }
         if (EN(2) && IN(pb + 2)) { FRESH();
+            if (l + 1 < DEPTH) { mod_reduce(F, l + 1, l + 2); FRESH(); }
             {   pg8::Gemm g{proj + COL_LW, (const bf16*)(ws + WS_W2T) + (size_t)l * 5120 * 128, NPROJ, 128, 128, 0, 128, 4};
                 pg8::Order5 S; S.init(M, F.G, F.bid);
                 pg8::EpiLora2 E{(bf16*)(ws + WS_DEC), (bf16*)(ws + WS_A), (bf16*)(ws + WS_G), INP(F, I_W0) + l * 2048, INP(F, I_A0) + l * 2048};
@@ -1282,11 +1361,11 @@
         if (EN(7) && IN(pb + 7)) { FRESH();
             pg8::Gemm g{Hb, (const bf16*)(ws + WS_WOUT) + (size_t)l * D * D, D, D, D, 0, 0, 0};
             pg8::Order S; S.init(M, D, F.G, F.bid, 1);
-            pg8::EpiResid E{x, mod + 2 * D, nullptr, 1.0f};
+            pg8::EpiResid E{xb, mod + 2 * D, nullptr};
             pg8::gemm_phase(F.lds, g, S, E, F.wave);
             SEAM(pb + 7);
         }
-        if (EN(8) && IN(pb + 8)) { FRESH(); norm_phase(F, x, x + (size_t)NPR * D, nullptr, INP(F, I_LN2) + l * D, mod, 3, 4, Hb); SEAM(pb + 8); }
+        if (EN(8) && IN(pb + 8)) { FRESH(); norm_phase<false>(F, xb, nullptr, nullptr, INP(F, I_LN2) + l * D, mod, 3, 4, Hb); SEAM(pb + 8); }
         if (EN(9) && IN(pb + 9)) { FRESH();
             pg8::Gemm g{Hb, (const bf16*)(ws + WS_WFF1) + (size_t)l * D * DFF, D, D, D, 0, 0, 0};
             pg8::Order S; S.init(M, DFF, F.G, F.bid, 1);
@@ -1297,13 +1376,13 @@
         if (EN(10) && IN(pb + 10)) { FRESH();
             pg8::Gemm g{proj, (const bf16*)(ws + WS_WFF2) + (size_t)l * D * DFF, DFF, DFF, DFF, 0, 0, 0};
             pg8::Order S; S.init(M, D, F.G, F.bid, 1);
-            pg8::EpiResid E{x, mod + 5 * D, INP(F, I_BFF2) + l * D, 1.0f};
+            pg8::EpiResid E{xb, mod + 5 * D, INP(F, I_BFF2) + l * D};
             pg8::gemm_phase(F.lds, g, S, E, F.wave);
             SEAM(pb + 10);
         }
     }
     asm volatile("" : "+s"(lo), "+s"(hi));
-    if (EN(22) && IN(PH_FINAL)) { FRESH(); final_norm_phase(F, OUTP(F), INP(F, I_FING)); }
+    if (EN(22) && IN(PH_FINAL)) { FRESH(); final_norm_phase(F, (const bf16*)(WSP(F) + WS_X), OUTP(F), INP(F, I_FING)); }
 #undef IN
 #undef SEAM
 }
```

New measurement: 11.67 ms. -7.0%, faster.
